# Performance work log

Hardware: AMD Instinct MI355X
Metric: run time of the kernel (lower is better)

## Reference

```python
"""One inference step of a 4-layer interleaved hybrid decoder trunk, run with shared
weights for a prompt group and a sample group.

Layer i uses token mixer (i mod 3): 0 = RWKV-7 time mixing, 1 = multi-head latent
attention (DeepSeek-V3 style, with per-head QK RMS-norm), 2 = Mamba-2 SSD. Every
mixer is preceded by RMSNorm and followed by a pre-RMSNorm squared-ReLU MLP, all
residual. DEPTH = 4 gives the pattern RWKV, MLA, Mamba2, RWKV.

Inputs
  x_prompt        (BATCH, SEQ, D_MODEL)          positions 0..SEQ-1, empty past
  x_sample        (DEC_BATCH, DEC_SEQ, D_MODEL)  positions PAST_LEN..PAST_LEN+DEC_SEQ-1
  cache_mla_ckv   (N_MLA, N_POOL, PAGE_SIZE, MLA_KV_LORA)  normalised KV latent, paged
  cache_mla_kpe   (N_MLA, N_POOL, PAGE_SIZE, MLA_ROPE)     normalised+rotated shared rope key, paged
  state_rwkv_wkv  (N_RWKV, DEC_BATCH, RW_HEADS, RW_HEAD, RW_HEAD)  wkv matrix [value, key]
  state_rwkv_shift(N_RWKV, DEC_BATCH, D_MODEL)    last normalised input row (token shift)
  state_ssm       (N_MAMBA, DEC_BATCH, MB_HEADS, MB_HEAD, MB_STATE)
  state_conv      (N_MAMBA, DEC_BATCH, MB_CONV - 1, MB_CONV_DIM)  last pre-conv x/B/C rows
  page_table      (DEC_BATCH, PAST_LEN // PAGE_SIZE) int32, logical page -> physical page
  then the weights.
Returns the tuple
  (y_prompt (BATCH, SEQ, D_MODEL), y_sample (DEC_BATCH, DEC_SEQ, D_MODEL),
   mla_ckv_prompt (N_MLA, BATCH, SEQ, MLA_KV_LORA), mla_kpe_prompt (N_MLA, BATCH, SEQ, MLA_ROPE),
   mla_ckv_sample (N_MLA, DEC_BATCH, DEC_SEQ, MLA_KV_LORA), mla_kpe_sample (N_MLA, DEC_BATCH, DEC_SEQ, MLA_ROPE),
   rwkv_wkv_prompt (N_RWKV, BATCH, RW_HEADS, RW_HEAD, RW_HEAD), rwkv_shift_prompt (N_RWKV, BATCH, D_MODEL),
   rwkv_wkv_sample (N_RWKV, DEC_BATCH, RW_HEADS, RW_HEAD, RW_HEAD), rwkv_shift_sample (N_RWKV, DEC_BATCH, D_MODEL),
   ssm_prompt (N_MAMBA, BATCH, MB_HEADS, MB_HEAD, MB_STATE), conv_prompt (N_MAMBA, BATCH, MB_CONV-1, MB_CONV_DIM),
   ssm_sample (N_MAMBA, DEC_BATCH, MB_HEADS, MB_HEAD, MB_STATE), conv_sample (N_MAMBA, DEC_BATCH, MB_CONV-1, MB_CONV_DIM))
"""
import math
import jax
import jax.numpy as jnp
from jax import lax

D_MODEL = 1024
BATCH = 16
SEQ = 2048
DEPTH = 4
DEC_BATCH = 128
DEC_SEQ = 8
PAST_LEN = 8192
PAGE_SIZE = 128

N_MIXERS = 3
N_RWKV = (DEPTH + 2) // 3
N_MLA = (DEPTH + 1) // 3
N_MAMBA = DEPTH // 3

RW_HEAD = 64
RW_HEADS = D_MODEL // RW_HEAD
RW_DECAY_LORA = 64
RW_AAA_LORA = 64
RW_MV_LORA = 32
RW_GATE_LORA = 160
RW_LNX_EPS = 64e-5

MLA_HEADS = 16
MLA_Q_LORA = 512
MLA_KV_LORA = 256
MLA_NOPE = 64
MLA_ROPE = 32
MLA_V = 64
MLA_SCALE = 1.0 / math.sqrt(MLA_NOPE + MLA_ROPE)
ROPE_THETA = 10000.0
Q_BLOCK = 128

MB_INNER = 2 * D_MODEL
MB_HEAD = 64
MB_HEADS = MB_INNER // MB_HEAD
MB_GROUPS = 4
MB_STATE = 128
MB_CONV = 4
MB_CONV_DIM = MB_INNER + 2 * MB_GROUPS * MB_STATE
MB_IN_DIM = MB_INNER + MB_CONV_DIM + MB_HEADS
MB_CHUNK = 128

FFN_HIDDEN = 4 * D_MODEL
NORM_EPS = 1e-6
F32 = jnp.float32


def rmsnorm(x, g):
    xf = x.astype(F32)
    y = xf * lax.rsqrt(jnp.mean(xf * xf, axis=-1, keepdims=True) + NORM_EPS)
    return (y * g.astype(F32)).astype(x.dtype)


def rope(x, pos):
    half = MLA_ROPE // 2
    inv = ROPE_THETA ** (-jnp.arange(half, dtype=F32) / half)
    ang = pos.astype(F32)[:, None] * inv[None, :]
    shape = (pos.shape[0],) + (1,) * (x.ndim - 3) + (half,)
    cos = jnp.cos(ang).reshape(shape).astype(x.dtype)
    sin = jnp.sin(ang).reshape(shape).astype(x.dtype)
    x1, x2 = x[..., :half], x[..., half:]
    return jnp.concatenate([x1 * cos - x2 * sin, x2 * cos + x1 * sin], axis=-1)


def sqrelu_ffn(x, w1, w2):
    return jnp.square(jax.nn.relu(x @ w1)) @ w2


def _wkv_step(S, inp):
    r_t, w_t, k_t, v_t, a_t, b_t = inp
    sa = jnp.einsum('bhij,bhj->bhi', S, a_t)
    S = S * w_t[:, :, None, :] + sa[..., None] * b_t[:, :, None, :] + v_t[..., None] * k_t[:, :, None, :]
    return S, jnp.einsum('bhij,bhj->bhi', S, r_t)


def rwkv_mix(x, shift, wkv, v_first, vres, mu, w_rkv, w0, w1, w2, a0, a1, a2,
             g1, g2, k_k, k_a, r_k, lnx_w, lnx_b, w_o):
    b, t, c = x.shape
    hd = (b, t, RW_HEADS, RW_HEAD)
    x_prev = jnp.concatenate([shift[:, None].astype(x.dtype), x[:, :-1]], axis=1)
    xm = x[None] + (x_prev - x)[None] * mu[:, None, None, :]
    rkv = jnp.einsum('pbtc,pcd->pbtd', xm[:3], w_rkv)
    r, k, v = rkv[0], rkv[1], rkv[2]
    w_log = -jax.nn.softplus(-(w0 + jnp.tanh(xm[3] @ w1) @ w2)) - 0.5
    decay = jnp.exp(-jnp.exp(w_log.astype(F32)))
    if vres is None:
        v_first = v
    else:
        v0, v1, v2 = vres
        v = v + (v_first - v) * jax.nn.sigmoid(v0 + (xm[2] @ v1) @ v2)
    a = jax.nn.sigmoid(a0 + (xm[4] @ a1) @ a2)
    g = jax.nn.sigmoid(xm[5] @ g1) @ g2
    kk = (k * k_k).reshape(hd).astype(F32)
    kk = kk / jnp.maximum(jnp.linalg.norm(kk, axis=-1, keepdims=True), 1e-12)
    k = k * (1.0 + (a - 1.0) * k_a)
    rh, kh, vh, ah = [z.reshape(hd).astype(F32) for z in (r, k, v, a)]
    seq = tuple(jnp.moveaxis(z, 1, 0) for z in (rh, decay.reshape(hd), kh, vh, -kk, kk * ah))
    S, y = lax.scan(_wkv_step, wkv.astype(F32), seq)
    y = jnp.moveaxis(y, 0, 1)
    mean = jnp.mean(y, axis=-1, keepdims=True)
    var = jnp.mean(jnp.square(y - mean), axis=-1, keepdims=True)
    y = (y - mean) * lax.rsqrt(var + RW_LNX_EPS) * lnx_w.reshape(RW_HEADS, RW_HEAD) \
        + lnx_b.reshape(RW_HEADS, RW_HEAD)
    y = y + jnp.sum(rh * kh * r_k, axis=-1, keepdims=True) * vh
    out = (y.reshape(b, t, c).astype(x.dtype) * g) @ w_o
    return out, S, x[:, -1], v_first


def mla_project(x, pos, w_in, q_norm, kv_norm, w_uq, qn_norm, qr_norm, kr_norm):
    h = x @ w_in
    q_a = h[..., :MLA_Q_LORA]
    c_raw = h[..., MLA_Q_LORA:MLA_Q_LORA + MLA_KV_LORA]
    kp_raw = h[..., MLA_Q_LORA + MLA_KV_LORA:]
    q = jnp.einsum('btl,lhd->bthd', rmsnorm(q_a, q_norm), w_uq)
    q_nope = rmsnorm(q[..., :MLA_NOPE], qn_norm)
    q_pe = rope(rmsnorm(q[..., MLA_NOPE:], qr_norm), pos)
    c = rmsnorm(c_raw, kv_norm)
    k_pe = rope(rmsnorm(kp_raw, kr_norm), pos)
    return q_nope, q_pe, c, k_pe


def mla_keys(c, w_uk, kn_norm):
    return rmsnorm(jnp.einsum('...r,rhd->...hd', c, w_uk), kn_norm)


def mla_attend(q_nope, q_pe, k_nope, k_pe, c, mask, w_uv):
    s = jnp.einsum('bqhd,bkhd->bhqk', q_nope, k_nope) + jnp.einsum('bqhd,bkd->bhqk', q_pe, k_pe)
    s = jnp.where(mask, s.astype(F32) * MLA_SCALE, -jnp.inf)
    p = jax.nn.softmax(s, axis=-1).astype(c.dtype)
    o_lat = jnp.einsum('bhqk,bkr->bqhr', p, c)
    return jnp.einsum('bqhr,rhd->bqhd', o_lat, w_uv)


def mla_prompt(x, w_in, q_norm, kv_norm, w_uq, w_uk, w_uv, qn_norm, qr_norm, kn_norm, kr_norm, w_o):
    b, t, _ = x.shape
    pos = jnp.arange(t)
    qn, qp, c, kp = mla_project(x, pos, w_in, q_norm, kv_norm, w_uq, qn_norm, qr_norm, kr_norm)
    kn = mla_keys(c, w_uk, kn_norm)
    nb = t // Q_BLOCK
    qn_b = jnp.swapaxes(qn.reshape(b, nb, Q_BLOCK, MLA_HEADS, MLA_NOPE), 0, 1)
    qp_b = jnp.swapaxes(qp.reshape(b, nb, Q_BLOCK, MLA_HEADS, MLA_ROPE), 0, 1)
    kpos = jnp.arange(t)

    def block(args):
        qn_i, qp_i, i = args
        qpos = i * Q_BLOCK + jnp.arange(Q_BLOCK)
        return mla_attend(qn_i, qp_i, kn, kp, c, kpos[None, :] <= qpos[:, None], w_uv)

    o = lax.map(block, (qn_b, qp_b, jnp.arange(nb)))
    o = jnp.swapaxes(o, 0, 1).reshape(b, t, MLA_HEADS * MLA_V)
    return o @ w_o, c, kp


def mla_sample(x, pool_c, pool_kp, page_table, w_in, q_norm, kv_norm, w_uq, w_uk, w_uv,
               qn_norm, qr_norm, kn_norm, kr_norm, w_o):
    b, t, _ = x.shape
    pos = PAST_LEN + jnp.arange(t)
    qn, qp, c, kp = mla_project(x, pos, w_in, q_norm, kv_norm, w_uq, qn_norm, qr_norm, kr_norm)
    n_past = page_table.shape[1] * PAGE_SIZE
    mask = jnp.concatenate([jnp.ones((t, n_past), bool), jnp.tril(jnp.ones((t, t), bool))], axis=1)

    def one_seq(args):
        pt, qn_s, qp_s, c_s, kp_s = args
        c_all = jnp.concatenate([pool_c[pt].reshape(n_past, MLA_KV_LORA), c_s.astype(pool_c.dtype)], axis=0)
        kp_all = jnp.concatenate([pool_kp[pt].reshape(n_past, MLA_ROPE), kp_s.astype(pool_kp.dtype)], axis=0)
        kn_all = mla_keys(c_all, w_uk, kn_norm)
        return mla_attend(qn_s[None], qp_s[None], kn_all[None], kp_all[None], c_all[None], mask, w_uv)[0]

    o = lax.map(one_seq, (page_table, qn, qp, c, kp))
    return o.reshape(b, t, MLA_HEADS * MLA_V) @ w_o, c, kp


def ssd_scan(xh, dt, A, Bm, Cm, h0, chunk):
    b, t = xh.shape[0], xh.shape[1]
    nc = t // chunk
    r = MB_HEADS // MB_GROUPS

    def to_chunks(z):
        return jnp.moveaxis(z.reshape((b, nc, chunk) + z.shape[2:]), 1, 0)

    xc = to_chunks(xh.astype(F32).reshape(b, t, MB_GROUPS, r, MB_HEAD))
    dtc = to_chunks(dt.astype(F32).reshape(b, t, MB_GROUPS, r))
    Bc = to_chunks(Bm.astype(F32))
    Cc = to_chunks(Cm.astype(F32))
    a_gr = A.reshape(MB_GROUPS, r)
    causal = jnp.tril(jnp.ones((chunk, chunk), bool))[None, :, :, None, None]

    def step(h, inp):
        x_q, dt_q, b_q, c_q = inp
        acum = jnp.cumsum(dt_q * a_gr, axis=1)
        seg = acum[:, :, None] - acum[:, None, :]
        lmat = jnp.exp(jnp.where(causal, seg, -jnp.inf))
        xdt = x_q * dt_q[..., None]
        cb = jnp.einsum('bign,bjgn->bijg', c_q, b_q)
        y = jnp.einsum('bijgr,bjgrp->bigrp', cb[..., None] * lmat, xdt)
        y = y + jnp.einsum('bign,bgrpn->bigrp', c_q, h) * jnp.exp(acum)[..., None]
        to_end = jnp.exp(acum[:, -1:] - acum)
        h = h * jnp.exp(acum[:, -1])[..., None, None] \
            + jnp.einsum('bjgn,bjgrp->bgrpn', b_q, xdt * to_end[..., None])
        return h, y

    h, ys = lax.scan(step, h0.astype(F32).reshape(b, MB_GROUPS, r, MB_HEAD, MB_STATE), (xc, dtc, Bc, Cc))
    y = jnp.moveaxis(ys, 0, 1).reshape(b, t, MB_HEADS, MB_HEAD)
    return y, h.reshape(b, MB_HEADS, MB_HEAD, MB_STATE)


def mamba_mix(x, conv_state, ssm_state, w_in, conv_w, conv_b, dt_bias, a_log, d_skip, norm_w, w_o):
    b, t, _ = x.shape
    zxbcdt = x @ w_in
    z = zxbcdt[..., :MB_INNER]
    xbc = zxbcdt[..., MB_INNER:MB_INNER + MB_CONV_DIM]
    dt_raw = zxbcdt[..., MB_INNER + MB_CONV_DIM:]
    xpad = jnp.concatenate([conv_state.astype(xbc.dtype), xbc], axis=1)
    conv = conv_b + sum(xpad[:, j:j + t] * conv_w[j] for j in range(MB_CONV))
    xbc = jax.nn.silu(conv)
    new_conv = xpad[:, t:]
    gn = MB_GROUPS * MB_STATE
    xs = xbc[..., :MB_INNER].reshape(b, t, MB_HEADS, MB_HEAD)
    Bm = xbc[..., MB_INNER:MB_INNER + gn].reshape(b, t, MB_GROUPS, MB_STATE)
    Cm = xbc[..., MB_INNER + gn:].reshape(b, t, MB_GROUPS, MB_STATE)
    dt = jax.nn.softplus(dt_raw.astype(F32) + dt_bias.astype(F32))
    A = -jnp.exp(a_log.astype(F32))
    y, h = ssd_scan(xs, dt, A, Bm, Cm, ssm_state, math.gcd(t, MB_CHUNK))
    y = y + d_skip.astype(F32)[:, None] * xs.astype(F32)
    yz = (y.reshape(b, t, MB_INNER) * jax.nn.silu(z.astype(F32))).reshape(b, t, MB_GROUPS, MB_INNER // MB_GROUPS)
    yz = rmsnorm(yz, norm_w.reshape(MB_GROUPS, MB_INNER // MB_GROUPS)).reshape(b, t, MB_INNER)
    return yz.astype(x.dtype) @ w_o, new_conv, h


def setup_inputs(seed: int = 0) -> dict:
    key = jax.random.key(seed)
    ks = iter(jax.random.split(key, 64))
    C = D_MODEL
    n_pages = PAST_LEN // PAGE_SIZE
    n_pool = (DEC_BATCH * n_pages * 5) // 4
    nv = max(N_RWKV - 1, 0)

    def nrm(shape, scale):
        return scale * jax.random.normal(next(ks), shape, F32)

    def gain(shape):
        return 1.0 + 0.02 * jax.random.normal(next(ks), shape, F32)

    def unif(shape, lo, hi):
        return jax.random.uniform(next(ks), shape, F32, lo, hi)

    dt0 = jnp.exp(unif((N_MAMBA, MB_HEADS), math.log(1e-3), math.log(1e-1)))
    page_table = jax.random.permutation(next(ks), n_pool)[:DEC_BATCH * n_pages]
    page_table = page_table.reshape(DEC_BATCH, n_pages).astype(jnp.int32)
    return {
        'x_prompt': nrm((BATCH, SEQ, C), 1.0),
        'x_sample': nrm((DEC_BATCH, DEC_SEQ, C), 1.0),
        'cache_mla_ckv': nrm((N_MLA, n_pool, PAGE_SIZE, MLA_KV_LORA), 1.0),
        'cache_mla_kpe': nrm((N_MLA, n_pool, PAGE_SIZE, MLA_ROPE), 1.0),
        'state_rwkv_wkv': nrm((N_RWKV, DEC_BATCH, RW_HEADS, RW_HEAD, RW_HEAD), 0.5),
        'state_rwkv_shift': nrm((N_RWKV, DEC_BATCH, C), 1.0),
        'state_ssm': nrm((N_MAMBA, DEC_BATCH, MB_HEADS, MB_HEAD, MB_STATE), 0.5),
        'state_conv': nrm((N_MAMBA, DEC_BATCH, MB_CONV - 1, MB_CONV_DIM), 1.0),
        'page_table': page_table,
        'norm_mix': gain((DEPTH, C)),
        'norm_ffn': gain((DEPTH, C)),
        'ffn_w1': nrm((DEPTH, C, FFN_HIDDEN), C ** -0.5),
        'ffn_w2': nrm((DEPTH, FFN_HIDDEN, C), FFN_HIDDEN ** -0.5),
        'rwkv_mu': unif((N_RWKV, 6, C), 0.0, 1.0),
        'rwkv_w_rkv': nrm((N_RWKV, 3, C, C), C ** -0.5),
        'rwkv_w0': unif((N_RWKV, C), -6.0, 1.0),
        'rwkv_w1': nrm((N_RWKV, C, RW_DECAY_LORA), C ** -0.5),
        'rwkv_w2': nrm((N_RWKV, RW_DECAY_LORA, C), 0.1 * RW_DECAY_LORA ** -0.5),
        'rwkv_a0': nrm((N_RWKV, C), 0.1),
        'rwkv_a1': nrm((N_RWKV, C, RW_AAA_LORA), C ** -0.5),
        'rwkv_a2': nrm((N_RWKV, RW_AAA_LORA, C), 0.1 * RW_AAA_LORA ** -0.5),
        'rwkv_v0': nrm((nv, C), 0.1),
        'rwkv_v1': nrm((nv, C, RW_MV_LORA), C ** -0.5),
        'rwkv_v2': nrm((nv, RW_MV_LORA, C), 0.1 * RW_MV_LORA ** -0.5),
        'rwkv_g1': nrm((N_RWKV, C, RW_GATE_LORA), C ** -0.5),
        'rwkv_g2': nrm((N_RWKV, RW_GATE_LORA, C), RW_GATE_LORA ** -0.5),
        'rwkv_k_k': 0.85 + nrm((N_RWKV, C), 0.05),
        'rwkv_k_a': 1.0 + nrm((N_RWKV, C), 0.05),
        'rwkv_r_k': nrm((N_RWKV, RW_HEADS, RW_HEAD), 0.1),
        'rwkv_lnx_w': gain((N_RWKV, C)),
        'rwkv_lnx_b': nrm((N_RWKV, C), 0.01),
        'rwkv_w_o': nrm((N_RWKV, C, C), C ** -0.5),
        'mla_w_in': nrm((N_MLA, C, MLA_Q_LORA + MLA_KV_LORA + MLA_ROPE), C ** -0.5),
        'mla_q_norm': gain((N_MLA, MLA_Q_LORA)),
        'mla_kv_norm': gain((N_MLA, MLA_KV_LORA)),
        'mla_w_uq': nrm((N_MLA, MLA_Q_LORA, MLA_HEADS, MLA_NOPE + MLA_ROPE), MLA_Q_LORA ** -0.5),
        'mla_w_uk': nrm((N_MLA, MLA_KV_LORA, MLA_HEADS, MLA_NOPE), MLA_KV_LORA ** -0.5),
        'mla_w_uv': nrm((N_MLA, MLA_KV_LORA, MLA_HEADS, MLA_V), MLA_KV_LORA ** -0.5),
        'mla_qn_norm': gain((N_MLA, MLA_NOPE)),
        'mla_qr_norm': gain((N_MLA, MLA_ROPE)),
        'mla_kn_norm': gain((N_MLA, MLA_NOPE)),
        'mla_kr_norm': gain((N_MLA, MLA_ROPE)),
        'mla_w_o': nrm((N_MLA, MLA_HEADS * MLA_V, C), (MLA_HEADS * MLA_V) ** -0.5),
        'mamba_w_in': nrm((N_MAMBA, C, MB_IN_DIM), C ** -0.5),
        'mamba_conv_w': nrm((N_MAMBA, MB_CONV, MB_CONV_DIM), MB_CONV ** -0.5),
        'mamba_conv_b': nrm((N_MAMBA, MB_CONV_DIM), 0.01),
        'mamba_dt_bias': dt0 + jnp.log(-jnp.expm1(-dt0)),
        'mamba_a_log': jnp.log(unif((N_MAMBA, MB_HEADS), 1.0, 16.0)),
        'mamba_d': 1.0 + nrm((N_MAMBA, MB_HEADS), 0.1),
        'mamba_norm': gain((N_MAMBA, MB_INNER)),
        'mamba_w_o': nrm((N_MAMBA, MB_INNER, C), MB_INNER ** -0.5),
    }


def reference(x_prompt, x_sample, cache_mla_ckv, cache_mla_kpe, state_rwkv_wkv, state_rwkv_shift,
              state_ssm, state_conv, page_table, norm_mix, norm_ffn, ffn_w1, ffn_w2,
              rwkv_mu, rwkv_w_rkv, rwkv_w0, rwkv_w1, rwkv_w2, rwkv_a0, rwkv_a1, rwkv_a2,
              rwkv_v0, rwkv_v1, rwkv_v2, rwkv_g1, rwkv_g2, rwkv_k_k, rwkv_k_a, rwkv_r_k,
              rwkv_lnx_w, rwkv_lnx_b, rwkv_w_o, mla_w_in, mla_q_norm, mla_kv_norm, mla_w_uq,
              mla_w_uk, mla_w_uv, mla_qn_norm, mla_qr_norm, mla_kn_norm, mla_kr_norm, mla_w_o,
              mamba_w_in, mamba_conv_w, mamba_conv_b, mamba_dt_bias, mamba_a_log, mamba_d,
              mamba_norm, mamba_w_o):
    bp = x_prompt.shape[0]
    hp, hs = x_prompt, x_sample
    vf_p, vf_s = None, None
    ckv_p, kpe_p, ckv_s, kpe_s = [], [], [], []
    wkv_p, sh_p, wkv_s, sh_s = [], [], [], []
    ssm_p, conv_p, ssm_s, conv_s = [], [], [], []
    for i in range(DEPTH):
        kind, j = i % N_MIXERS, i // N_MIXERS
        xp = rmsnorm(hp, norm_mix[i])
        xs = rmsnorm(hs, norm_mix[i])
        if kind == 0:
            rw = (rwkv_mu[j], rwkv_w_rkv[j], rwkv_w0[j], rwkv_w1[j], rwkv_w2[j], rwkv_a0[j],
                  rwkv_a1[j], rwkv_a2[j], rwkv_g1[j], rwkv_g2[j], rwkv_k_k[j], rwkv_k_a[j],
                  rwkv_r_k[j], rwkv_lnx_w[j], rwkv_lnx_b[j], rwkv_w_o[j])
            vres = None if j == 0 else (rwkv_v0[j - 1], rwkv_v1[j - 1], rwkv_v2[j - 1])
            op, s_p, l_p, vf_p = rwkv_mix(xp, jnp.zeros((bp, D_MODEL), xp.dtype),
                                          jnp.zeros((bp, RW_HEADS, RW_HEAD, RW_HEAD), F32),
                                          vf_p, vres, *rw)
            os_, s_s, l_s, vf_s = rwkv_mix(xs, state_rwkv_shift[j], state_rwkv_wkv[j], vf_s, vres, *rw)
            wkv_p.append(s_p); sh_p.append(l_p); wkv_s.append(s_s); sh_s.append(l_s)
        elif kind == 1:
            ml = (mla_w_in[j], mla_q_norm[j], mla_kv_norm[j], mla_w_uq[j], mla_w_uk[j], mla_w_uv[j],
                  mla_qn_norm[j], mla_qr_norm[j], mla_kn_norm[j], mla_kr_norm[j], mla_w_o[j])
            op, c_p, k_p = mla_prompt(xp, *ml)
            os_, c_s, k_s = mla_sample(xs, cache_mla_ckv[j], cache_mla_kpe[j], page_table, *ml)
            ckv_p.append(c_p); kpe_p.append(k_p); ckv_s.append(c_s); kpe_s.append(k_s)
        else:
            mb = (mamba_w_in[j], mamba_conv_w[j], mamba_conv_b[j], mamba_dt_bias[j],
                  mamba_a_log[j], mamba_d[j], mamba_norm[j], mamba_w_o[j])
            op, cv_p, h_p = mamba_mix(xp, jnp.zeros((bp, MB_CONV - 1, MB_CONV_DIM), xp.dtype),
                                      jnp.zeros((bp, MB_HEADS, MB_HEAD, MB_STATE), F32), *mb)
            os_, cv_s, h_s = mamba_mix(xs, state_conv[j], state_ssm[j], *mb)
            ssm_p.append(h_p); conv_p.append(cv_p); ssm_s.append(h_s); conv_s.append(cv_s)
        hp = hp + op.astype(hp.dtype)
        hs = hs + os_.astype(hs.dtype)
        hp = hp + sqrelu_ffn(rmsnorm(hp, norm_ffn[i]), ffn_w1[i], ffn_w2[i]).astype(hp.dtype)
        hs = hs + sqrelu_ffn(rmsnorm(hs, norm_ffn[i]), ffn_w1[i], ffn_w2[i]).astype(hs.dtype)
    return (hp, hs,
            jnp.stack(ckv_p), jnp.stack(kpe_p), jnp.stack(ckv_s), jnp.stack(kpe_s),
            jnp.stack(wkv_p), jnp.stack(sh_p), jnp.stack(wkv_s), jnp.stack(sh_s),
            jnp.stack(ssm_p), jnp.stack(conv_p), jnp.stack(ssm_s), jnp.stack(conv_s))
```

## Files before the change

kernel.hip:

```cpp
#include <hip/hip_runtime.h>
#include <cstdio>
#include <math.h>
#include <stdint.h>
#include <stddef.h>
#ifdef CPU_EMU
#define DEV inline
#else
#define DEV __device__ __forceinline__
#endif

namespace cfg {
#ifdef CFG_SMALL
constexpr int D = 128, BATCH = 2, SEQ = 32, DEPTH = 4, DB = 3, DS = 8, PAST = 64, PAGE = 16;
constexpr int RW_DL = 16, RW_AL = 16, RW_VL = 8, RW_GL = 24;
constexpr int MH = 2, QL = 64, KVL = 32;
constexpr int MB_GROUPS = 2;
#else
constexpr int D = 1024, BATCH = 16, SEQ = 2048, DEPTH = 4, DB = 128, DS = 8, PAST = 8192, PAGE = 128;
constexpr int RW_DL = 64, RW_AL = 64, RW_VL = 32, RW_GL = 160;
constexpr int MH = 16, QL = 512, KVL = 256;
constexpr int MB_GROUPS = 4;
#endif
constexpr int N_RWKV = (DEPTH + 2) / 3, N_MLA = (DEPTH + 1) / 3, N_MAMBA = DEPTH / 3;
constexpr int RH = 64, RHEADS = D / RH;
// ... 518 lines not shown
    for (int a = 0; a < 2; ++a)
#pragma unroll
        for (int b = 0; b < 2; ++b)
#pragma unroll
            for (int m = 0; m < 4; ++m)
#pragma unroll
                for (int n = 0; n < 2; ++n) acc[a][b][m][n] = (f32x4){0.f, 0.f, 0.f, 0.f};
    bf16x8 At[4][2], B0[2][2], B1[2][2];
    const char* cA = PG8_ABASE(cur); const char* cB = PG8_BBASE(cur);
    PG8_STAGE(PG8_SB(0, 0), cB, voffB); PG8_STAGE(PG8_SA(0, 0), cA, voffA); PG8_STAGE(PG8_SB(0, 1), cB + hstepB, voffB); PG8_STAGE(PG8_SA(0, 1), cA + hstepA, voffA);
    if (wr == 1) PG8_BAR;
    PG8_WAIT_V(4); PG8_BAR;
    PG8_STAGE(PG8_SB(1, 0), cB + kstep, voffB); PG8_STAGE(PG8_SA(1, 0), cA + kstep, voffA); PG8_STAGE(PG8_SB(1, 1), cB + hstepB + kstep, voffB);
    PG8_WAIT_V(6); PG8_BAR;
    for (;;) {
        const bool has_next = S.next(ui + 1, nxt);
        const char* nA = has_next ? PG8_ABASE(nxt) : cA; const char* nB = has_next ? PG8_BBASE(nxt) : cB;
        const int nt = cur.nt;
        for (int t = 0; t < nt; t += 2) {
            const bool last = (t == nt - 2);
            const char* a1 = cA + (size_t)(t + 1) * kstep;
            const char* a2 = last ? nA : cA + (size_t)(t + 2) * kstep; const char* b2 = last ? nB : cB + (size_t)(t + 2) * kstep;
            const char* a3 = a2 + kstep; const char* b3 = b2 + kstep;
            PG8_LDB(B0, 0, 0); PG8_SCHED; PG8_LDA(At, 0, 0); PG8_STAGE(PG8_SA(1, 1), a1 + hstepA, voffA);
            PG8_WAIT_L(8); PG8_BAR; PG8_WAIT_L(0); PG8_MMA(0, 0, At, B0); PG8_BAR; PG8_SCHED;
            PG8_LDB(B1, 0, 1); PG8_STAGE(PG8_SB(0, 0), b2, voffB);
            PG8_BAR; PG8_WAIT_L(0); PG8_MMA(0, 1, At, B1); PG8_BAR;
            PG8_LDA(At, 0, 1); PG8_STAGE(PG8_SA(0, 0), a2, voffA);
            PG8_BAR; PG8_WAIT_L(0); PG8_MMA(1, 0, At, B0); PG8_BAR; PG8_SCHED;
            PG8_STAGE(PG8_SB(0, 1), b2 + hstepB, voffB);
            PG8_WAIT_V(6); PG8_BAR; PG8_MMA(1, 1, At, B1); PG8_BAR;
            PG8_LDB(B0, 1, 0); PG8_SCHED; PG8_LDA(At, 1, 0); PG8_STAGE(PG8_SA(0, 1), a2 + hstepA, voffA);
            PG8_WAIT_L(8); PG8_BAR; PG8_WAIT_L(0); PG8_MMA(0, 0, At, B0); PG8_BAR; PG8_SCHED;
            PG8_LDB(B1, 1, 1); PG8_STAGE(PG8_SB(1, 0), b3, voffB);
            PG8_BAR; PG8_WAIT_L(0); PG8_MMA(0, 1, At, B1); PG8_BAR;
            PG8_LDA(At, 1, 1); PG8_STAGE(PG8_SA(1, 0), a3, voffA);
            PG8_BAR; PG8_WAIT_L(0); PG8_MMA(1, 0, At, B0); PG8_BAR; PG8_SCHED;
            PG8_STAGE(PG8_SB(1, 1), b3 + hstepB, voffB);
            PG8_WAIT_V(6); PG8_BAR; PG8_MMA(1, 1, At, B1); PG8_BAR;
        }
        E(acc, cur, wr, wc, fr, fq);
        if (!has_next) break;
#pragma unroll
        for (int a = 0; a < 2; ++a)
#pragma unroll
            for (int b = 0; b < 2; ++b)
#pragma unroll
                for (int m = 0; m < 4; ++m)
#pragma unroll
                    for (int n = 0; n < 2; ++n) acc[a][b][m][n] = (f32x4){0.f, 0.f, 0.f, 0.f};
        cur = nxt; cA = nA; cB = nB; ++ui;
    }
    PG8_WAIT_V(0);
    if (wr == 0) PG8_BAR;
    PG8_BAR;
#undef PG8_SA
#undef PG8_SB
#undef PG8_STAGE
#undef PG8_LDA
#undef PG8_LDB
#undef PG8_MMA
#undef PG8_WAIT_V
#undef PG8_WAIT_L
#undef PG8_BAR
#undef PG8_SCHED
#undef PG8_ABASE
#undef PG8_BBASE
}

struct EpiAccF32 {
    static constexpr bool PERM = false;
    float* C; int ldc; float* slab; int pm0, nMs, ksplit;
    __device__ __forceinline__ void operator()(const f32x4 (&acc)[2][2][4][2], const Unit& u, int wr, int wc, int fr, int fq) const {
        if (u.part) {
            float* sl = slab + ((size_t)((u.pn * nMs + (u.pm - pm0)) * ksplit + u.k0 / (u.nt * BK)) * BM + wr * 64 + fr) * BM + wc * 32 + 4 * fq;
#pragma unroll
            for (int ai = 0; ai < 2; ++ai)
#pragma unroll
                for (int m = 0; m < 4; ++m) { float* rowp = sl + (size_t)(ai * HALF + m * 16) * BM;
#pragma unroll
                    for (int bj = 0; bj < 2; ++bj)
#pragma unroll
                        for (int n = 0; n < 2; ++n) *(f32x4*)(rowp + bj * HALF + n * 16) = acc[ai][bj][m][n]; }
        } else {
            const int row0 = u.pm * BM + wr * 64 + fr, col0 = u.pn * BM + wc * 32 + 4 * fq;
#pragma unroll
            for (int ai = 0; ai < 2; ++ai)
#pragma unroll
                for (int m2 = 0; m2 < 4; m2 += 2) {
                    f32x4 t[2][2][2];
#pragma unroll
                    for (int mm = 0; mm < 2; ++mm) { const float* rowp = C + (size_t)(row0 + ai * HALF + (m2 + mm) * 16) * ldc + col0;
#pragma unroll
                        for (int bj = 0; bj < 2; ++bj)
#pragma unroll
                            for (int n = 0; n < 2; ++n) t[mm][bj][n] = *(const f32x4*)(rowp + bj * HALF + n * 16); }
#pragma unroll
                    for (int mm = 0; mm < 2; ++mm) { float* rowp = C + (size_t)(row0 + ai * HALF + (m2 + mm) * 16) * ldc + col0;
#pragma unroll
                        for (int bj = 0; bj < 2; ++bj)
#pragma unroll
                            for (int n = 0; n < 2; ++n) *(f32x4*)(rowp + bj * HALF + n * 16) = t[mm][bj][n] + acc[ai][bj][m2 + mm][n]; }
                }
        }
    }
};
struct EpiF32 {
    static constexpr bool PERM = false;
    float* C; int ldc; int ncols;
    __device__ __forceinline__ void operator()(const f32x4 (&acc)[2][2][4][2], const Unit& u, int wr, int wc, int fr, int fq) const {
        const int row0 = u.pm * BM + wr * 64 + fr, col0 = u.pn * BM + wc * 32 + 4 * fq;
#pragma unroll
        for (int ai = 0; ai < 2; ++ai)
#pragma unroll
            for (int m = 0; m < 4; ++m) { float* rowp = C + (size_t)(row0 + ai * HALF + m * 16) * ldc + col0;
#pragma unroll
                for (int bj = 0; bj < 2; ++bj)
#pragma unroll
                    for (int n = 0; n < 2; ++n) if (col0 + bj * HALF + n * 16 < ncols) *(f32x4*)(rowp + bj * HALF + n * 16) = acc[ai][bj][m][n]; }
    }
};
template <int ACT> struct EpiBf16 {
    static constexpr bool PERM = true;
    bf16_t* O; int ldc;
    __device__ __forceinline__ void operator()(const f32x4 (&acc)[2][2][4][2], const Unit& u, int wr, int wc, int fr, int fq) const {
        const int row0 = u.pm * BM + wr * 64 + fr, col0 = u.pn * BM + wc * 32 + 8 * fq;
#pragma unroll
        for (int ai = 0; ai < 2; ++ai)
#pragma unroll
            for (int m = 0; m < 4; ++m) { bf16_t* rowp = O + (size_t)(row0 + ai * HALF + m * 16) * ldc + col0;
#pragma unroll
                for (int bj = 0; bj < 2; ++bj) { f32x4 v0 = acc[ai][bj][m][0], v1 = acc[ai][bj][m][1];
                    if (ACT == 3) {
#pragma unroll
                        for (int j = 0; j < 4; ++j) { const float a = fmaxf(v0[j], 0.f), b = fmaxf(v1[j], 0.f); v0[j] = a * a; v1[j] = b * b; } }
                    u32x4 w; w.x = cvt_pk_bf16(v0[0], v0[1]); w.y = cvt_pk_bf16(v0[2], v0[3]); w.z = cvt_pk_bf16(v1[0], v1[1]); w.w = cvt_pk_bf16(v1[2], v1[3]);
                    *(u32x4*)(rowp + bj * HALF) = w; } }
    }
};
}
typedef pg8::bf16_t bf16_t;
#define LDSP __attribute__((address_space(3)))
struct Fast {
    bf16_t *xnb, *hmidb;
    bf16_t *w1t, *w2t;
    float* slab;
};
__device__ __forceinline__ unsigned pk2bf(float lo, float hi) { return pg8::cvt_pk_bf16(lo, hi); }
__device__ __forceinline__ float wave_sum64(float v) {
#pragma unroll
    for (int o = 1; o < 64; o <<= 1) v += __shfl_xor(v, o);
    return v;
}
__device__ __forceinline__ void tr_item(const float* __restrict__ W, int ldw, int K, bf16_t* WT, int nvalid, const float* __restrict__ kscale, LDSP float* scr, int item, int nblk, int lane) {
    const int kb = item / nblk, nb = item % nblk, k0 = 64 * kb, n0 = 32 * nb;
    const bool ok = n0 < nvalid;
#pragma unroll
    for (int i = 0; i < 8; ++i) { const int kk = 8 * i + (lane >> 3), nn = 4 * (lane & 7); pg8::f32x4 v = ok ? *(const pg8::f32x4*)(W + (size_t)(k0 + kk) * ldw + n0 + nn) : (pg8::f32x4){0.f, 0.f, 0.f, 0.f};
        if (kscale) v = v * kscale[k0 + kk];
        scr[kk * 33 + nn] = v[0]; scr[kk * 33 + nn + 1] = v[1]; scr[kk * 33 + nn + 2] = v[2]; scr[kk * 33 + nn + 3] = v[3]; }
    asm volatile("s_waitcnt lgkmcnt(0)" ::: "memory");
    const int c = lane & 7;
#pragma unroll
    for (int j = 0; j < 4; ++j) { const int n = (lane >> 3) + 8 * j; const LDSP float* s = scr + (8 * c) * 33 + n;
        pg8::u32x4 o; o.x = pk2bf(s[0 * 33], s[1 * 33]); o.y = pk2bf(s[2 * 33], s[3 * 33]); o.z = pk2bf(s[4 * 33], s[5 * 33]); o.w = pk2bf(s[6 * 33], s[7 * 33]);
        *(pg8::u32x4*)(WT + (size_t)(n0 + n) * K + k0 + 8 * c) = o; }
    asm volatile("s_waitcnt lgkmcnt(0)" ::: "memory");
}
__device__ __forceinline__ void tr_weight(const float* W, int K, int N, int npad, bf16_t* WT, const float* kscale, LDSP float* scr, int gw, int ngw, int lane) {
    const int nblk = npad / 32, items = (K / 64) * nblk;
    for (int it = gw; it < items; it += ngw) tr_item(W, N, K, WT, N, kscale, scr, it, nblk, lane);
}
__device__ __forceinline__ pg8::f32x4 slab_sum(const float* __restrict__ slab, int ksplit, int m, int q, int lane) {
    using namespace cfg; const int rs = m - MP, pms = rs >> 8, row = rs & 255;
    const float* p = slab + ((size_t)((q * (MS / 256) + pms) * ksplit) * 256 + row) * 256 + 4 * lane;
    pg8::f32x4 s = {0.f, 0.f, 0.f, 0.f};
    for (int k = 0; k < ksplit; ++k) s = s + *(const pg8::f32x4*)(p + (size_t)k * 65536);
    return s;
}
__device__ __forceinline__ void norm_rows_bf16(float* __restrict__ x, const float* __restrict__ gain, bf16_t* xn, const float* __restrict__ slab, int ksplit, int gw, int ngw, int lane) {
    using namespace cfg;
    pg8::f32x4 gv[4];
#pragma unroll
    for (int j = 0; j < 4; ++j) gv[j] = *(const pg8::f32x4*)(gain + 4 * lane + 256 * j);
    for (int m = gw; m < MTOT; m += ngw) {
        float* xr = x + (size_t)m * D; pg8::f32x4 v[4]; float s = 0.f;
#pragma unroll
        for (int j = 0; j < 4; ++j) { v[j] = *(const pg8::f32x4*)(xr + 4 * lane + 256 * j);
            if (ksplit > 1 && m >= MP) { v[j] = v[j] + slab_sum(slab, ksplit, m, j, lane); *(pg8::f32x4*)(xr + 4 * lane + 256 * j) = v[j]; }
            s += (v[j][0] * v[j][0] + v[j][1] * v[j][1]) + (v[j][2] * v[j][2] + v[j][3] * v[j][3]); }
        const float rs = 1.0f / sqrtf(wave_sum64(s) * (1.0f / D) + NORM_EPS);
#pragma unroll
        for (int j = 0; j < 4; ++j) { pg8::u32x2 o; o.x = pk2bf(v[j][0] * rs * gv[j][0], v[j][1] * rs * gv[j][1]); o.y = pk2bf(v[j][2] * rs * gv[j][2], v[j][3] * rs * gv[j][3]);
            *(pg8::u32x2*)(xn + (size_t)m * D + 4 * lane + 256 * j) = o; }
    }
}

__device__ __forceinline__ void fold_sample_rows(float* __restrict__ x, const float* __restrict__ slab, int ksplit, int gw, int ngw, int lane) {
    using namespace cfg;
    for (int m = MP + gw; m < MTOT; m += ngw) {
#pragma unroll
        for (int j = 0; j < 4; ++j) { float* p = x + (size_t)m * D + 4 * lane + 256 * j; *(pg8::f32x4*)p = *(const pg8::f32x4*)p + slab_sum(slab, ksplit, m, j, lane); }
    }
}
struct FastMla {
    float* mh;
    bf16_t *qan, *cb, *kpb;
    bf16_t *qraw, *kvraw;
    bf16_t *qf, *knb, *aob, *vT, *qs;
    float *opart, *lpart;
    bf16_t *wint, *wuqt, *wukvt, *wot;
};
__device__ __forceinline__ void rope_cs(int pos, int i, float& cs, float& sn) {
    const float inv = exp2f(-(float)i * (13.287712379549449f / 16.0f));
    const float ang = (float)pos * inv, kq = rintf(ang * 0.15915494309189535f);
    float rr = fmaf(-kq, 6.28125f, ang); rr = fmaf(-kq, 1.9353071795864769e-3f, rr);
    cs = __cosf(rr); sn = __sinf(rr);
}
__device__ __forceinline__ float bf2f(unsigned short b) { return __uint_as_float(((unsigned)b) << 16); }
__device__ __forceinline__ void mla_norm1_fast(const Ctx& c, const FastMla& fm, int j, int gw, int ngw, int lane) {
    using namespace cfg;
    for (int m = gw; m < MTOT; m += ngw) {
        const float* h = fm.mh + (size_t)m * 1024;
        pg8::f32x4 qv[2]; float s = 0.f;
#pragma unroll
        for (int t = 0; t < 2; ++t) { qv[t] = *(const pg8::f32x4*)(h + 4 * lane + 256 * t); s += (qv[t][0] * qv[t][0] + qv[t][1] * qv[t][1]) + (qv[t][2] * qv[t][2] + qv[t][3] * qv[t][3]); }
        const float rq = 1.0f / sqrtf(wave_sum64(s) * (1.0f / QL) + NORM_EPS);
#pragma unroll
        for (int t = 0; t < 2; ++t) { const pg8::f32x4 g = *(const pg8::f32x4*)(c.in[I_QNORM] + j * QL + 4 * lane + 256 * t);
            pg8::u32x2 o; o.x = pk2bf(qv[t][0] * rq * g[0], qv[t][1] * rq * g[1]); o.y = pk2bf(qv[t][2] * rq * g[2], qv[t][3] * rq * g[3]);
            *(pg8::u32x2*)(fm.qan + (size_t)m * QL + 4 * lane + 256 * t) = o; }
        const pg8::f32x4 cv = *(const pg8::f32x4*)(h + QL + 4 * lane);
        const float rc = 1.0f / sqrtf(wave_sum64((cv[0] * cv[0] + cv[1] * cv[1]) + (cv[2] * cv[2] + cv[3] * cv[3])) * (1.0f / KVL) + NORM_EPS);
        const pg8::f32x4 gc = *(const pg8::f32x4*)(c.in[I_KVNORM] + j * KVL + 4 * lane);
        const pg8::f32x4 cn = {cv[0] * rc * gc[0], cv[1] * rc * gc[1], cv[2] * rc * gc[2], cv[3] * rc * gc[3]};
        float* co = m < MP ? c.out + O_CKVP + ((size_t)j * MP + m) * KVL : c.out + O_CKVS + ((size_t)j * MS + (m - MP)) * KVL;
        *(pg8::f32x4*)(co + 4 * lane) = cn; *(pg8::f32x4*)(c.c + (size_t)m * KVL + 4 * lane) = cn;
        { pg8::u32x2 o; o.x = pk2bf(cn[0], cn[1]); o.y = pk2bf(cn[2], cn[3]); *(pg8::u32x2*)(fm.cb + (size_t)m * KVL + 4 * lane) = o; }
        const float kv = lane < ROPE ? h[QL + KVL + lane] : 0.f;
        const float rk = 1.0f / sqrtf(wave_sum64(kv * kv) * (1.0f / ROPE) + NORM_EPS);
        const float kn = kv * rk * (lane < ROPE ? c.in[I_KRN][j * ROPE + lane] : 0.f);
        const float other = __shfl_xor(kn, 16);
        float cs, sn; rope_cs(row_pos(m), lane & 15, cs, sn);
        const float ro = lane < 16 ? kn * cs - other * sn : kn * cs + other * sn;
        if (lane < ROPE) {
            float* ko = m < MP ? c.out + O_KPEP + ((size_t)j * MP + m) * ROPE : c.out + O_KPES + ((size_t)j * MS + (m - MP)) * ROPE;
            ko[lane] = ro; c.kp[(size_t)m * ROPE + lane] = ro;
            fm.kpb[(size_t)m * ROPE + lane] = (bf16_t)(pk2bf(ro, 0.f) & 0xffffu);
        }
    }
}
__device__ __forceinline__ void mla_norm2_fast(const Ctx& c, const FastMla& fm, int j, int gw, int ngw, int lane) {
    using namespace cfg;
    const int hd = lane >> 2, qt = lane & 3;
    const float QSC = 0.10206207261596575f * 1.4426950408889634f;
    for (int m = gw; m < MTOT; m += ngw) {
        const bf16_t* qr = fm.qraw + (size_t)m * (MH * QD) + hd * QD;
        float v[16]; float s = 0.f;
        { const pg8::u32x4 a = *(const pg8::u32x4*)(qr + 16 * qt), b = *(const pg8::u32x4*)(qr + 16 * qt + 8); const unsigned w[8] = {a.x, a.y, a.z, a.w, b.x, b.y, b.z, b.w};
#pragma unroll
          for (int i = 0; i < 8; ++i) { v[2 * i] = __uint_as_float(w[i] << 16); v[2 * i + 1] = __uint_as_float(w[i] & 0xffff0000u); } }
#pragma unroll
        for (int i = 0; i < 16; ++i) s += v[i] * v[i];
        s += __shfl_xor(s, 1); s += __shfl_xor(s, 2);
        float rs = 1.0f / sqrtf(s * (1.0f / NOPE) + NORM_EPS);
        bf16_t* qo = fm.qf + (size_t)m * (MH * QD) + hd * QD; float* qo32 = c.q + (size_t)m * (MH * QD) + hd * QD;
        { unsigned w[8], w2[8];
#pragma unroll
          for (int i = 0; i < 8; ++i) { const float a = v[2 * i] * rs * c.in[I_QNN][j * NOPE + 16 * qt + 2 * i], b = v[2 * i + 1] * rs * c.in[I_QNN][j * NOPE + 16 * qt + 2 * i + 1];
              w[i] = pk2bf(a * QSC, b * QSC); qo32[16 * qt + 2 * i] = a; qo32[16 * qt + 2 * i + 1] = b;
              w2[i] = pk2bf(a * QSC * c.in[I_KNN][j * NOPE + 16 * qt + 2 * i], b * QSC * c.in[I_KNN][j * NOPE + 16 * qt + 2 * i + 1]); }
          *(pg8::u32x4*)(qo + 16 * qt) = (pg8::u32x4){w[0], w[1], w[2], w[3]}; *(pg8::u32x4*)(qo + 16 * qt + 8) = (pg8::u32x4){w[4], w[5], w[6], w[7]};
          if (m >= MP) { bf16_t* q2 = fm.qs + (size_t)(m - MP) * (MH * QD) + hd * QD;
              *(pg8::u32x4*)(q2 + 16 * qt) = (pg8::u32x4){w2[0], w2[1], w2[2], w2[3]}; *(pg8::u32x4*)(q2 + 16 * qt + 8) = (pg8::u32x4){w2[4], w2[5], w2[6], w2[7]}; } }
        float r8[8]; s = 0.f;
        { const pg8::u32x4 a = *(const pg8::u32x4*)(qr + NOPE + 8 * qt); const unsigned w[4] = {a.x, a.y, a.z, a.w};
#pragma unroll
          for (int i = 0; i < 4; ++i) { r8[2 * i] = __uint_as_float(w[i] << 16); r8[2 * i + 1] = __uint_as_float(w[i] & 0xffff0000u); } }
#pragma unroll
        for (int i = 0; i < 8; ++i) s += r8[i] * r8[i];
        s += __shfl_xor(s, 1); s += __shfl_xor(s, 2);
        rs = 1.0f / sqrtf(s * (1.0f / ROPE) + NORM_EPS);
        { unsigned w[4]; float o8[8];
#pragma unroll
          for (int i = 0; i < 8; ++i) { const float mine = r8[i] * rs * c.in[I_QRN][j * ROPE + 8 * qt + i]; const float oth = __shfl_xor(mine, 2);
              float cs, sn; rope_cs(row_pos(m), (8 * qt + i) & 15, cs, sn);
              o8[i] = qt < 2 ? mine * cs - oth * sn : mine * cs + oth * sn; qo32[NOPE + 8 * qt + i] = o8[i]; }
#pragma unroll
          for (int i = 0; i < 4; ++i) w[i] = pk2bf(o8[2 * i] * QSC, o8[2 * i + 1] * QSC);
          *(pg8::u32x4*)(qo + NOPE + 8 * qt) = (pg8::u32x4){w[0], w[1], w[2], w[3]};
          if (m >= MP) *(pg8::u32x4*)(fm.qs + (size_t)(m - MP) * (MH * QD) + hd * QD + NOPE + 8 * qt) = (pg8::u32x4){w[0], w[1], w[2], w[3]}; }
        const bf16_t* kr = fm.kvraw + (size_t)m * 2048 + hd * NOPE; s = 0.f;
        { const pg8::u32x4 a = *(const pg8::u32x4*)(kr + 16 * qt), b = *(const pg8::u32x4*)(kr + 16 * qt + 8); const unsigned w[8] = {a.x, a.y, a.z, a.w, b.x, b.y, b.z, b.w};
#pragma unroll
          for (int i = 0; i < 8; ++i) { v[2 * i] = __uint_as_float(w[i] << 16); v[2 * i + 1] = __uint_as_float(w[i] & 0xffff0000u); } }
#pragma unroll
        for (int i = 0; i < 16; ++i) s += v[i] * v[i];
        s += __shfl_xor(s, 1); s += __shfl_xor(s, 2);
        rs = 1.0f / sqrtf(s * (1.0f / NOPE) + NORM_EPS);
        bf16_t* ko = fm.knb + (size_t)m * (MH * NOPE) + hd * NOPE;
        { unsigned w[8];
#pragma unroll
          for (int i = 0; i < 8; ++i) { const float a = v[2 * i] * rs * c.in[I_KNN][j * NOPE + 16 * qt + 2 * i], b = v[2 * i + 1] * rs * c.in[I_KNN][j * NOPE + 16 * qt + 2 * i + 1];
              w[i] = pk2bf(a, b); }
          *(pg8::u32x4*)(ko + 16 * qt) = (pg8::u32x4){w[0], w[1], w[2], w[3]}; *(pg8::u32x4*)(ko + 16 * qt + 8) = (pg8::u32x4){w[4], w[5], w[6], w[7]}; }
    }
}
__device__ __forceinline__ void cvt_f32_bf16(const float* __restrict__ s, bf16_t* d, size_t n, size_t gtid, size_t gsz) {
    for (size_t i = gtid * 4; i < n; i += gsz * 4) { const pg8::f32x4 v = *(const pg8::f32x4*)(s + i); pg8::u32x2 o; o.x = pk2bf(v[0], v[1]); o.y = pk2bf(v[2], v[3]); *(pg8::u32x2*)(d + i) = o; }
}
typedef float f32x16_t __attribute__((ext_vector_type(16)));
typedef pg8::bf16x8 bf16x8v;
constexpr int AT_KROW = 208, AT_VROW = 136, AT_KBUF = 64 * AT_KROW, AT_VBUF = 64 * AT_VROW, AT_LDS = 2 * AT_KBUF + 2 * AT_VBUF;
__device__ __forceinline__ void attn_prompt_fast(const bf16_t* __restrict__ qf, const bf16_t* __restrict__ knb, const bf16_t* __restrict__ kpb, const bf16_t* __restrict__ vT, bf16_t* aob, LDSP unsigned char* lds) {
    using namespace cfg;
    const int tid = (int)tid_now(), w = __builtin_amdgcn_readfirstlane(tid >> 6), lane = tid & 63, l31 = lane & 31, h5 = lane >> 5;
    for (int it = blockIdx.x; it < BATCH * MH * 4; it += gridDim.x) {
        const int bh = it >> 2, pr = it & 3, b = bh / MH, h = bh % MH;
        for (int half = 0; half < 2; ++half) {
            const int qb = half ? 7 - pr : pr, q0 = 256 * qb, nt = 4 * qb + 4;
            const int qg = q0 + 32 * w + l31;
            const size_t mrow = (size_t)b * SEQ + qg;
            bf16x8v qfr[6];
#pragma unroll
            for (int s = 0; s < 6; ++s) qfr[s] = *(const bf16x8v*)(qf + mrow * (MH * QD) + h * QD + 16 * s + 8 * h5);
            f32x16_t O[2];
#pragma unroll
            for (int db = 0; db < 2; ++db)
#pragma unroll
                for (int r = 0; r < 16; ++r) O[db][r] = 0.f;
            float mrun = -1e30f, lrun = 0.f;
            pg8::u32x4 rk, rp, rv;
            const int kkey = tid >> 3, kc8 = tid & 7, pkey = tid >> 2, pc4 = tid & 3;
#define AT_LOAD(t) do { const size_t mk = (size_t)b * SEQ + 64 * (t); \
                rk = *(const pg8::u32x4*)(knb + (mk + kkey) * (MH * NOPE) + h * NOPE + kc8 * 8); \
                if (tid < 256) rp = *(const pg8::u32x4*)(kpb + (mk + pkey) * ROPE + pc4 * 8); \
                rv = *(const pg8::u32x4*)(vT + (size_t)(h * VD + kkey) * MTOT + mk + kc8 * 8); } while (0)
#define AT_STORE(buf) do { LDSP unsigned char* kb_ = lds + (buf) * AT_KBUF; LDSP unsigned char* vb_ = lds + 2 * AT_KBUF + (buf) * AT_VBUF; \
                *(LDSP pg8::u32x4*)(kb_ + kkey * AT_KROW + kc8 * 16) = rk; \
                if (tid < 256) *(LDSP pg8::u32x4*)(kb_ + pkey * AT_KROW + 128 + pc4 * 16) = rp; \
                *(LDSP pg8::u32x2*)(vb_ + kkey * AT_VROW + kc8 * 16) = (pg8::u32x2){rv.x, rv.y}; *(LDSP pg8::u32x2*)(vb_ + kkey * AT_VROW + kc8 * 16 + 8) = (pg8::u32x2){rv.z, rv.w}; } while (0)
            AT_LOAD(0); AT_STORE(0);
            __syncthreads();
            for (int t = 0; t < nt; ++t) {
                if (t + 1 < nt) AT_LOAD(t + 1);
                if (64 * t <= q0 + 32 * w + 31) {
                    const LDSP unsigned char* kb_ = lds + (t & 1) * AT_KBUF; const LDSP unsigned char* vb_ = lds + 2 * AT_KBUF + (t & 1) * AT_VBUF;
                    f32x16_t S[2];
#pragma unroll
                    for (int kb = 0; kb < 2; ++kb)
#pragma unroll
                        for (int r = 0; r < 16; ++r) S[kb][r] = 0.f;
#pragma unroll
                    for (int s = 0; s < 6; ++s)
#pragma unroll
                        for (int kb = 0; kb < 2; ++kb) {
                            const bf16x8v a = *(const LDSP bf16x8v*)(kb_ + (32 * kb + l31) * AT_KROW + (16 * s + 8 * h5) * 2);
                            S[kb] = __builtin_amdgcn_mfma_f32_32x32x16_bf16(a, qfr[s], S[kb], 0, 0, 0);
                        }
                    if (64 * t + 63 > q0 + 32 * w) {
#pragma unroll
                        for (int kb = 0; kb < 2; ++kb)
#pragma unroll
                            for (int r = 0; r < 16; ++r) { const int key = 64 * t + 32 * kb + (r & 3) + 8 * (r >> 2) + 4 * h5; if (key > qg) S[kb][r] = -1e30f; }
                    }
                    float mt = -1e30f;
#pragma unroll
                    for (int kb = 0; kb < 2; ++kb)
#pragma unroll
                        for (int r = 0; r < 16; ++r) mt = fmaxf(mt, S[kb][r]);
                    mt = fmaxf(mt, __shfl_xor(mt, 32));
                    const float mnew = fmaxf(mrun, mt), alpha = exp2f(mrun - mnew);
                    float ls = 0.f;
#pragma unroll
                    for (int kb = 0; kb < 2; ++kb)
#pragma unroll
                        for (int r = 0; r < 16; ++r) { const float p = exp2f(S[kb][r] - mnew); S[kb][r] = p; ls += p; }
                    lrun = lrun * alpha + ls; mrun = mnew;
#pragma unroll
                    for (int db = 0; db < 2; ++db)
#pragma unroll
                        for (int r = 0; r < 16; ++r) O[db][r] *= alpha;
#pragma unroll
                    for (int kb = 0; kb < 2; ++kb)
#pragma unroll
                        for (int s = 0; s < 2; ++s) {
                            pg8::u32x4 pw; pw.x = pk2bf(S[kb][8 * s + 0], S[kb][8 * s + 1]); pw.y = pk2bf(S[kb][8 * s + 2], S[kb][8 * s + 3]); pw.z = pk2bf(S[kb][8 * s + 4], S[kb][8 * s + 5]); pw.w = pk2bf(S[kb][8 * s + 6], S[kb][8 * s + 7]);
                            const bf16x8v pf = __builtin_bit_cast(bf16x8v, pw);
#pragma unroll
                            for (int db = 0; db < 2; ++db) {
                                const LDSP unsigned char* vp = vb_ + (32 * db + l31) * AT_VROW + (32 * kb + 16 * s + 4 * h5) * 2;
                                const pg8::u32x2 v0 = *(const LDSP pg8::u32x2*)vp, v1 = *(const LDSP pg8::u32x2*)(vp + 16);
                                const bf16x8v a = __builtin_bit_cast(bf16x8v, (pg8::u32x4){v0.x, v0.y, v1.x, v1.y});
                                O[db] = __builtin_amdgcn_mfma_f32_32x32x16_bf16(a, pf, O[db], 0, 0, 0);
                            }
                        }
                }
                if (t + 1 < nt) AT_STORE((t + 1) & 1);
                __syncthreads();
            }
#undef AT_LOAD
#undef AT_STORE
            const float inv = 1.0f / (lrun + __shfl_xor(lrun, 32));
            bf16_t* orow = aob + mrow * (MH * VD) + h * VD;
#pragma unroll
            for (int db = 0; db < 2; ++db)
#pragma unroll
                for (int g = 0; g < 4; ++g) { pg8::u32x2 o; o.x = pk2bf(O[db][4 * g] * inv, O[db][4 * g + 1] * inv); o.y = pk2bf(O[db][4 * g + 2] * inv, O[db][4 * g + 3] * inv);
                    *(pg8::u32x2*)(orow + 32 * db + 8 * g + 4 * h5) = o; }
        }
    }
}
constexpr int SD_CROW = 528, SD_WROW = 528, SD_PROW = 272;
constexpr int SD_CIMG = 0, SD_CIMG_SZ = 128 * SD_CROW;
constexpr int SD_WBUF = SD_CIMG + SD_CIMG_SZ, SD_WBUF_SZ = 32 * 1040;
constexpr int SD_XCH = SD_WBUF + 2 * SD_WBUF_SZ, SD_XCH_SZ = 4 * 5 * 64 * 4;
constexpr int SD_PIMG = SD_XCH + 2 * SD_XCH_SZ, SD_PIMG_SZ = 32 * SD_PROW;
constexpr int SD_END = SD_PIMG + 2 * SD_PIMG_SZ;
typedef short s16x4 __attribute__((ext_vector_type(4)));
#define MFMA32(a, b, c) __builtin_amdgcn_mfma_f32_32x32x16_bf16(a, b, c, 0, 0, 0)

__device__ __forceinline__ float mla_b2_bound(const Ctx& c, int j, int lane) {
    using namespace cfg;
    float gq = fabsf(c.in[I_QNN][j * NOPE + lane]), gk = fabsf(c.in[I_KNN][j * NOPE + lane]), gqr = fabsf(c.in[I_QRN][j * ROPE + (lane & 31)]), gkr = fabsf(c.in[I_KRN][j * ROPE + (lane & 31)]);
#pragma unroll
    for (int o = 1; o < 64; o <<= 1) { gq = fmaxf(gq, __shfl_xor(gq, o)); gk = fmaxf(gk, __shfl_xor(gk, o)); gqr = fmaxf(gqr, __shfl_xor(gqr, o)); gkr = fmaxf(gkr, __shfl_xor(gkr, o)); }
    return (64.f * gq * gk + 32.f * gqr * gkr) * (0.10206207261596575f * 1.4426950408889634f);
}

__device__ __forceinline__ void sd_pv_core(const int G, f32x16_t& Og, f32x16_t& Lacc, LDSP unsigned char* lds, int w, int lane, int l31, int h5) {
    asm volatile("" : "+v"(lane)); l31 = lane & 31; h5 = lane >> 5;
    const LDSP unsigned char* pimg = lds + SD_PIMG + (G & 1) * SD_PIMG_SZ;
    const unsigned onesw = (l31 == G) ? 0x3F803F80u : 0u;
    const bf16x8v onesv = __builtin_bit_cast(bf16x8v, (pg8::u32x4){onesw, onesw, onesw, onesw});
#pragma unroll
    for (int sp = 0; sp < 8; ++sp) {
        const bf16x8v a = *(const LDSP bf16x8v*)(pimg + l31 * SD_PROW + (16 * sp + 8 * h5) * 2);
        const int key0 = 16 * sp + 8 * h5 + ((lane & 15) >> 2), col = 32 * w + 16 * ((lane >> 4) & 1) + 4 * (lane & 3);
        const s16x4 t0 = __builtin_amdgcn_ds_read_tr16_b64_v4i16((LDSP s16x4*)(lds + SD_CIMG + key0 * SD_CROW + col * 2));
        const s16x4 t1 = __builtin_amdgcn_ds_read_tr16_b64_v4i16((LDSP s16x4*)(lds + SD_CIMG + (key0 + 4) * SD_CROW + col * 2));
        const bf16x8v b = (bf16x8v){t0[0], t0[1], t0[2], t0[3], t1[0], t1[1], t1[2], t1[3]};
        Og = MFMA32(a, b, Og);
        if (sp == w) Lacc = MFMA32(a, onesv, Lacc);
        if (sp & 1) __builtin_amdgcn_sched_barrier(0);
    }
}

__device__ __forceinline__ void sd_pv(const int G, f32x16_t& Og, f32x16_t& Lacc, LDSP unsigned char* lds, int w, int lane, int l31, int h5) {
    sd_pv_core(G, Og, Lacc, lds, w, lane, l31, h5);
#if defined(PROBE_DUP) && (PROBE_DUP & (1 << 21))
    f32x16_t D0, D1;
#pragma unroll
    for (int r = 0; r < 16; ++r) { D0[r] = 0.f; D1[r] = 0.f; }
    sd_pv_core(G, D0, D1, lds, w, lane, l31, h5); asm volatile("" :: "v"(D0), "v"(D1));
#endif
}
#define SD_WLOAD(h, buf) do { if (w >= 4) { const char* wsrc_ = (const char*)(fm.wukvt + (size_t)(h) * NOPE * KVL); int ln_ = lane; asm volatile("" : "+v"(ln_)); _Pragma("unroll") for (int k = 0; k < 8; ++k) { \
        const unsigned voff_ = (unsigned)(((8 * (w - 4) + k) + 32 * (ln_ >> 5)) * KVL + (ln_ & 31) * 8) * 2u; \
        __builtin_amdgcn_global_load_lds((const unsigned*)(wsrc_ + voff_), (LDSP unsigned*)(lds + SD_WBUF + (buf) * SD_WBUF_SZ + (8 * (w - 4) + k) * 1040), 16, 0, 0); } } } while (0)
template <int G>
__device__ __forceinline__ void sd_group(const FastMla& fm, const bf16_t* __restrict__ qs, const int s, LDSP unsigned char* lds, const int w, const int lane, const int l31_, const int h5_, const int kb, const int dh,
                                         const bf16x8v (&cfr)[16], const bf16x8v (&kpfr)[2], bf16x8v (&qn)[2], bf16x8v (&qp)[2], f32x16_t (&O)[4], f32x16_t& Lacc, const float B2) {
    using namespace cfg;
        _Pragma("unroll 1") for (int hh = 0; hh < 4; ++hh) {
            const int h = 4 * G + hh;
            int lane_ = lane; asm volatile("" : "+v"(lane_)); const int l31 = lane_ & 31, h5 = lane_ >> 5;
            if (h + 1 < MH) SD_WLOAD(h + 1, (h + 1) & 1);
#if defined(PROBE_DUP) && (PROBE_DUP & (1 << 22))
            if (h + 1 < MH) SD_WLOAD(h + 1, (h + 1) & 1);
#endif
            const bf16x8v qn0 = qn[0], qn1 = qn[1], qp0 = qp[0], qp1 = qp[1];
            { const int hn = (h + 1) & (MH - 1); const bf16_t* qrow = qs + ((size_t)(s * DS + (l31 & 7)) * MH + hn) * QD;
#pragma unroll
              for (int s_ = 0; s_ < 2; ++s_) { const int d0 = 32 * dh + 16 * s_ + 4 * h5; pg8::u32x2 a = *(const pg8::u32x2*)(qrow + d0), b = *(const pg8::u32x2*)(qrow + d0 + 8);
                  if (l31 >= 8) { a = (pg8::u32x2){0u, 0u}; b = a; }
                  qn[s_] = __builtin_bit_cast(bf16x8v, (pg8::u32x4){a.x, a.y, b.x, b.y});
                  pg8::u32x4 e = *(const pg8::u32x4*)(qrow + NOPE + 16 * s_ + 8 * h5); if (l31 >= 8) e = (pg8::u32x4){0u, 0u, 0u, 0u};
                  qp[s_] = __builtin_bit_cast(bf16x8v, e); } }
            f32x16_t KN;
#pragma unroll
            for (int r = 0; r < 16; ++r) KN[r] = 0.f;
            { const LDSP unsigned char* wb = lds + SD_WBUF + (h & 1) * SD_WBUF_SZ + l31 * 1040 + dh * 512 + h5 * 16;
#pragma unroll
              for (int s_ = 0; s_ < 16; ++s_) { const bf16x8v a = *(const LDSP bf16x8v*)(wb + 32 * s_); KN = MFMA32(a, cfr[s_], KN); if ((s_ & 3) == 3) __builtin_amdgcn_sched_barrier(0); } }
#if defined(PROBE_DUP) && (PROBE_DUP & (1 << 19))
            { const LDSP unsigned char* wb = lds + SD_WBUF + (h & 1) * SD_WBUF_SZ + l31 * 1040 + dh * 512 + h5 * 16;
#pragma unroll
              for (int s_ = 0; s_ < 16; ++s_) { const bf16x8v a = *(const LDSP bf16x8v*)(wb + 32 * s_); KN = MFMA32(a, cfr[s_], KN); if ((s_ & 3) == 3) __builtin_amdgcn_sched_barrier(0); }
#pragma unroll
              for (int r = 0; r < 16; ++r) KN[r] *= 0.5f; }
#endif
            float ssq = 0.f;
#pragma unroll
            for (int r = 0; r < 16; ++r) ssq += KN[r] * KN[r];
            ssq += __shfl_xor(ssq, 32);
            {
            f32x16_t S;
#pragma unroll
            for (int r = 0; r < 16; ++r) S[r] = 0.f;
#pragma unroll
            for (int s_ = 0; s_ < 2; ++s_) { const bf16x8v kf = __builtin_bit_cast(bf16x8v, (pg8::u32x4){pk2bf(KN[8 * s_], KN[8 * s_ + 1]), pk2bf(KN[8 * s_ + 2], KN[8 * s_ + 3]), pk2bf(KN[8 * s_ + 4], KN[8 * s_ + 5]), pk2bf(KN[8 * s_ + 6], KN[8 * s_ + 7])});
                S = MFMA32(s_ == 0 ? qn0 : qn1, kf, S); }
            LDSP float* xch = (LDSP float*)(lds + SD_XCH + (h & 1) * SD_XCH_SZ) + kb * 320;
            if (dh == 1) { xch[lane_] = S[0]; xch[64 + lane_] = S[1]; xch[128 + lane_] = S[2]; xch[192 + lane_] = S[3]; xch[256 + lane_] = ssq; }
            asm volatile("s_waitcnt vmcnt(0)" ::: "memory");
            __syncthreads();
            if (dh == 0) {
                const float rstd = __builtin_amdgcn_rsqf((ssq + xch[256 + lane_]) * (1.0f / NOPE) + NORM_EPS);
                f32x16_t T;
#pragma unroll
                for (int r = 0; r < 16; ++r) T[r] = 0.f;
                T[0] = (S[0] + xch[lane_]) * rstd; T[1] = (S[1] + xch[64 + lane_]) * rstd; T[2] = (S[2] + xch[128 + lane_]) * rstd; T[3] = (S[3] + xch[192 + lane_]) * rstd;
                T = MFMA32(qp0, kpfr[0], T); T = MFMA32(qp1, kpfr[1], T);
                LDSP bf16_t* prow = (LDSP bf16_t*)(lds + SD_PIMG + (G & 1) * SD_PIMG_SZ + (hh * 8 + 4 * h5) * SD_PROW) + 32 * kb + l31;
#pragma unroll
                for (int q = 0; q < 4; ++q) prow[q * (SD_PROW / 2)] = (bf16_t)(pk2bf(exp2f(T[q] - B2), 0.f) & 0xffffu);
            }
            }
        }
        if (G > 0) sd_pv(G > 0 ? G - 1 : 0, O[G > 0 ? G - 1 : 0], Lacc, lds, w, lane, l31_, h5_);
}

__device__ __forceinline__ void mla_sample_decode(const Ctx& c, const FastMla& fm, const bf16_t* __restrict__ qs, float* opart, float* lpart, int j, LDSP unsigned char* lds) {
    using namespace cfg;
    const int tid = (int)tid_now(), tid_ = tid, w = __builtin_amdgcn_readfirstlane(tid >> 6), lane = tid & 63, l31 = lane & 31, h5 = lane >> 5, kb = w & 3, dh = w >> 2;
    const float* ckv = c.in[I_CKV] + (size_t)j * NPOOL * PAGE * KVL; const float* kpe = c.in[I_KPE] + (size_t)j * NPOOL * PAGE * ROPE;
    const float B2 = mla_b2_bound(c, j, lane);
    for (int it = blockIdx.x; it < DB * 2; it += gridDim.x) {
        const int s = it >> 1, hf = it & 1;
        f32x16_t O[4], Lacc;
#pragma unroll
        for (int r = 0; r < 16; ++r) { O[0][r] = 0.f; O[1][r] = 0.f; O[2][r] = 0.f; O[3][r] = 0.f; Lacc[r] = 0.f; }
        bf16x8v qn[2], qp[2];
        { const bf16_t* qrow = qs + ((size_t)(s * DS + (l31 & 7)) * MH + 0) * QD;
#pragma unroll
          for (int s_ = 0; s_ < 2; ++s_) { const int d0 = 32 * dh + 16 * s_ + 4 * h5; pg8::u32x2 a = *(const pg8::u32x2*)(qrow + d0), b = *(const pg8::u32x2*)(qrow + d0 + 8);
              if (l31 >= 8) { a = (pg8::u32x2){0u, 0u}; b = a; }
              qn[s_] = __builtin_bit_cast(bf16x8v, (pg8::u32x4){a.x, a.y, b.x, b.y});
              pg8::u32x4 e = *(const pg8::u32x4*)(qrow + NOPE + 16 * s_ + 8 * h5); if (l31 >= 8) e = (pg8::u32x4){0u, 0u, 0u, 0u};
              qp[s_] = __builtin_bit_cast(bf16x8v, e); } }
        for (int pi = 0; pi < NPAGES / 2; ++pi) {
            const int pg = __builtin_amdgcn_readfirstlane(c.page_table[s * NPAGES + hf * (NPAGES / 2) + pi]);
            __syncthreads();
            { const char* src = (const char*)(ckv + (size_t)pg * PAGE * KVL); int tid = tid_; asm volatile("" : "+v"(tid));
              pg8::f32x4 v[16];
#pragma unroll
              for (int k = 0; k < 16; ++k) v[k] = *(const pg8::f32x4*)(src + (size_t)k * 8192 + (unsigned)tid * 16u);
#pragma unroll
              for (int k = 0; k < 16; ++k) { pg8::u32x2 o; o.x = pk2bf(v[k][0], v[k][1]); o.y = pk2bf(v[k][2], v[k][3]);
                  *(LDSP pg8::u32x2*)(lds + SD_CIMG + ((tid >> 6) + 8 * k) * SD_CROW + (tid & 63) * 8) = o; } }
#if defined(PROBE_DUP) && (PROBE_DUP & (1 << 20))
            { const char* src = (const char*)(ckv + (size_t)pg * PAGE * KVL); int tid = tid_; asm volatile("" : "+v"(tid));
              pg8::f32x4 v[16];
#pragma unroll
              for (int k = 0; k < 16; ++k) v[k] = *(const pg8::f32x4*)(src + (size_t)k * 8192 + (unsigned)tid * 16u);
#pragma unroll
              for (int k = 0; k < 16; ++k) { pg8::u32x2 o; o.x = pk2bf(v[k][0], v[k][1]); o.y = pk2bf(v[k][2], v[k][3]);
                  *(LDSP pg8::u32x2*)(lds + SD_CIMG + ((tid >> 6) + 8 * k) * SD_CROW + (tid & 63) * 8) = o; } }
#endif
            SD_WLOAD(0, 0);
            bf16x8v kpfr[2];
            if (dh == 0) {
#pragma unroll
                for (int s_ = 0; s_ < 2; ++s_) { const float* kp = kpe + ((size_t)pg * PAGE + 32 * kb + l31) * ROPE + 16 * s_ + 8 * h5; const pg8::f32x4 a = *(const pg8::f32x4*)kp, b = *(const pg8::f32x4*)(kp + 4);
                    kpfr[s_] = __builtin_bit_cast(bf16x8v, (pg8::u32x4){pk2bf(a[0], a[1]), pk2bf(a[2], a[3]), pk2bf(b[0], b[1]), pk2bf(b[2], b[3])}); }
            }
            asm volatile("s_waitcnt vmcnt(0)" ::: "memory");
            __syncthreads();
            bf16x8v cfr[16];
#pragma unroll
            for (int s_ = 0; s_ < 16; ++s_) cfr[s_] = *(const LDSP bf16x8v*)(lds + SD_CIMG + (32 * kb + l31) * SD_CROW + (16 * s_ + 8 * h5) * 2);
            sd_group<0>(fm, qs, s, lds, w, lane, l31, h5, kb, dh, cfr, kpfr, qn, qp, O, Lacc, B2);
            sd_group<1>(fm, qs, s, lds, w, lane, l31, h5, kb, dh, cfr, kpfr, qn, qp, O, Lacc, B2);
            sd_group<2>(fm, qs, s, lds, w, lane, l31, h5, kb, dh, cfr, kpfr, qn, qp, O, Lacc, B2);
            sd_group<3>(fm, qs, s, lds, w, lane, l31, h5, kb, dh, cfr, kpfr, qn, qp, O, Lacc, B2);
            __syncthreads();
            sd_pv(3, O[3], Lacc, lds, w, lane, l31, h5);
        }
        {float* op = opart + (size_t)it * (MH * DS) * KVL; int lo_ = lane; asm volatile("" : "+v"(lo_)); const int l31 = lo_ & 31, h5 = lo_ >> 5;
#pragma unroll
        for (int g = 0; g < 4; ++g)
#pragma unroll
            for (int r = 0; r < 16; ++r) op[(size_t)(32 * g + (r & 3) + 8 * (r >> 2) + 4 * h5) * KVL + 32 * w + l31] = O[g][r];
        __syncthreads();
        LDSP float* ltab = (LDSP float*)(lds + SD_XCH);
        if (l31 < 4) {
#pragma unroll
            for (int r = 0; r < 16; ++r) ltab[w * 128 + l31 * 32 + (r & 3) + 8 * (r >> 2) + 4 * h5] = Lacc[r];
        }
        __syncthreads();
        if (tid < 128) { float a = 0.f;
#pragma unroll
            for (int ww = 0; ww < 8; ++ww) a += ltab[ww * 128 + tid];
            lpart[(size_t)it * 128 + tid] = a; }
        }
    }
}

__device__ __forceinline__ void mla_sample_combine(const Ctx& c, const FastMla& fm, const float* __restrict__ opart, const float* __restrict__ lpart, int j, LDSP unsigned char* lds) {
    using namespace cfg;
    const int tid = (int)tid_now(), w = tid >> 6, lane = tid & 63, gw = blockIdx.x * 8 + w, ngw = gridDim.x * 8;
    const float B2 = mla_b2_bound(c, j, lane);
    LDSP float* ol = (LDSP float*)(lds + w * 8704); LDSP float* ptab = ol + 8 * KVL; LDSP float* lt = ptab + 64;
    const float* wuv = c.in[I_WUV] + (size_t)j * KVL * MH * VD;
    for (int item = gw; item < DB * MH; item += ngw) {
        const int s = item / MH, h = item % MH, q = lane >> 3, jn = lane & 7;
        const size_t rq = (size_t)MP + s * DS + q, rk = (size_t)MP + s * DS + jn;
        const bf16_t* qv = fm.qf + rq * (MH * QD) + h * QD; const bf16_t* kn = fm.knb + rk * (MH * NOPE) + h * NOPE; const bf16_t* kp = fm.kpb + rk * ROPE;
        float sc = 0.f;
#pragma unroll
        for (int d8 = 0; d8 < QD / 8; ++d8) { const pg8::u32x4 a = *(const pg8::u32x4*)(qv + 8 * d8), b = d8 < NOPE / 8 ? *(const pg8::u32x4*)(kn + 8 * d8) : *(const pg8::u32x4*)(kp + 8 * (d8 - NOPE / 8));
            const unsigned aw[4] = {a.x, a.y, a.z, a.w}, bw[4] = {b.x, b.y, b.z, b.w};
#pragma unroll
            for (int e = 0; e < 4; ++e) sc += __uint_as_float(aw[e] << 16) * __uint_as_float(bw[e] << 16) + __uint_as_float(aw[e] & 0xffff0000u) * __uint_as_float(bw[e] & 0xffff0000u); }
        const float p = jn <= q ? exp2f(sc - B2) : 0.f;
        float ls = p; ls += __shfl_xor(ls, 1); ls += __shfl_xor(ls, 2); ls += __shfl_xor(ls, 4);
        ptab[lane] = p;
        if (jn == 0) lt[q] = ls + lpart[(size_t)(2 * s) * 128 + h * DS + q] + lpart[(size_t)(2 * s + 1) * 128 + h * DS + q];
        asm volatile("s_waitcnt lgkmcnt(0)" ::: "memory");
        float cn[DS][4];
#pragma unroll
        for (int jj = 0; jj < DS; ++jj)
#pragma unroll
            for (int k = 0; k < 4; ++k) cn[jj][k] = bf2f(fm.cb[((size_t)MP + s * DS + jj) * KVL + lane + 64 * k]);
#pragma unroll
        for (int qq = 0; qq < DS; ++qq)
#pragma unroll
            for (int k = 0; k < 4; ++k) { const int r = lane + 64 * k;
                float a = opart[((size_t)(2 * s) * 128 + h * DS + qq) * KVL + r] + opart[((size_t)(2 * s + 1) * 128 + h * DS + qq) * KVL + r];
#pragma unroll
                for (int jj = 0; jj < DS; ++jj) a += ptab[qq * 8 + jj] * cn[jj][k];
                ol[qq * KVL + r] = a; }
        asm volatile("s_waitcnt lgkmcnt(0)" ::: "memory");
        float acc[DS];
#pragma unroll
        for (int qq = 0; qq < DS; ++qq) acc[qq] = 0.f;
        for (int r = 0; r < KVL; ++r) { const float wv = wuv[((size_t)r * MH + h) * VD + lane];
#pragma unroll
            for (int qq = 0; qq < DS; ++qq) acc[qq] += ol[qq * KVL + r] * wv; }
#pragma unroll
        for (int qq = 0; qq < DS; ++qq) fm.aob[((size_t)MP + s * DS + qq) * (MH * VD) + h * VD + lane] = (bf16_t)(pk2bf(acc[qq] / lt[qq], 0.f) & 0xffffu);
        asm volatile("s_waitcnt lgkmcnt(0)" ::: "memory");
    }
}
struct FastRw {
    bf16_t* xm;
    bf16_t* rkv;
    bf16_t* hb;
    bf16_t* lu;
    float* vf;
    float* ops;
    bf16_t* yo;
    bf16_t *wrkvt, *lorat, *wot;
};
constexpr int RW_REC = 464;
constexpr int RW_CH = 32;
constexpr int RW_BUF = RW_CH * RW_REC * 4;
struct RwSel { __device__ static __forceinline__ int sel(int pn) { return pn < 12 ? (pn >> 2) : (pn == 15 ? 2 : pn - 9); } };

__device__ __forceinline__ void rw_mix_fast(const Ctx& c, const FastRw& fr, int l, int gw, int ngw, int lane) {
    using namespace cfg; const int j = l / 3;
    const float* gain = c.in[I_NMIX] + l * D;
    for (int m = gw; m < MTOT; m += ngw) {
        const int t = row_t(m), sq = row_seq(m);
        pg8::f32x4 xc[4], xp[4], gv[4]; float s = 0.f, sp = 0.f;
#pragma unroll
        for (int q = 0; q < 4; ++q) { gv[q] = *(const pg8::f32x4*)(gain + 4 * lane + 256 * q); xc[q] = *(const pg8::f32x4*)(c.x + (size_t)m * D + 4 * lane + 256 * q);
            s += (xc[q][0] * xc[q][0] + xc[q][1] * xc[q][1]) + (xc[q][2] * xc[q][2] + xc[q][3] * xc[q][3]); }
        if (t > 0) {
#pragma unroll
            for (int q = 0; q < 4; ++q) { xp[q] = *(const pg8::f32x4*)(c.x + (size_t)(m - 1) * D + 4 * lane + 256 * q); sp += (xp[q][0] * xp[q][0] + xp[q][1] * xp[q][1]) + (xp[q][2] * xp[q][2] + xp[q][3] * xp[q][3]); }
        }
        const float rs = 1.0f / sqrtf(wave_sum64(s) * (1.0f / D) + NORM_EPS), rsp = 1.0f / sqrtf(wave_sum64(sp) * (1.0f / D) + NORM_EPS);
#pragma unroll
        for (int q = 0; q < 4; ++q) {
#pragma unroll
            for (int e = 0; e < 4; ++e) xc[q][e] = xc[q][e] * rs * gv[q][e];
            if (t > 0) {
#pragma unroll
                for (int e = 0; e < 4; ++e) xp[q][e] = xp[q][e] * rsp * gv[q][e];
            } else if (sq < BATCH) xp[q] = (pg8::f32x4){0.f, 0.f, 0.f, 0.f};
            else xp[q] = *(const pg8::f32x4*)(c.in[I_SHIFT] + ((size_t)j * DB + (sq - BATCH)) * D + 4 * lane + 256 * q);
        }
        if (t == seq_len(sq) - 1) {
            float* so = sq < BATCH ? c.out + O_SHP + ((size_t)j * BATCH + sq) * D : c.out + O_SHS + ((size_t)j * DB + (sq - BATCH)) * D;
#pragma unroll
            for (int q = 0; q < 4; ++q) *(pg8::f32x4*)(so + 4 * lane + 256 * q) = xc[q];
        }
#pragma unroll
        for (int p = 0; p < 6; ++p)
#pragma unroll
            for (int q = 0; q < 4; ++q) { const pg8::f32x4 mu = *(const pg8::f32x4*)(c.in[I_MU] + ((size_t)j * 6 + p) * D + 4 * lane + 256 * q);
                pg8::u32x2 o; o.x = pk2bf(xc[q][0] + (xp[q][0] - xc[q][0]) * mu[0], xc[q][1] + (xp[q][1] - xc[q][1]) * mu[1]); o.y = pk2bf(xc[q][2] + (xp[q][2] - xc[q][2]) * mu[2], xc[q][3] + (xp[q][3] - xc[q][3]) * mu[3]);
                *(pg8::u32x2*)(fr.xm + ((size_t)p * MTOT + m) * D + 4 * lane + 256 * q) = o; }
        if (lane < 32) *(unsigned*)(fr.hb + (size_t)m * 384 + 320 + 2 * lane) = 0u;
    }
}
struct EpiRwkv {
    static constexpr bool PERM = true;
    bf16_t* rkv; bf16_t* hb;
    __device__ __forceinline__ void operator()(const pg8::f32x4 (&acc)[2][2][4][2], const pg8::Unit& u, int wr, int wc, int fr, int fq) const {
        using namespace pg8;
        const int row0 = u.pm * BM + wr * 64 + fr, cl0 = wc * 32 + 8 * fq;
        const int pn = u.pn;
        bf16_t* base; int ldc, coff, nvalid, act = 0;
        if (pn < 12) { base = rkv; ldc = 3072; coff = pn * 256; nvalid = 256; }
        else { base = hb; ldc = 384; if (pn == 12) { coff = 0; nvalid = 64; act = 1; } else if (pn == 13) { coff = 64; nvalid = 64; } else if (pn == 14) { coff = 128; nvalid = 160; act = 2; } else { coff = 288; nvalid = 32; } }
#pragma unroll
        for (int ai = 0; ai < 2; ++ai)
#pragma unroll
            for (int m = 0; m < 4; ++m) { bf16_t* rowp = base + (size_t)(row0 + ai * HALF + m * 16) * ldc + coff;
#pragma unroll
                for (int bj = 0; bj < 2; ++bj) { const int cl = cl0 + bj * HALF; if (cl >= nvalid) continue;
                    f32x4 v0 = acc[ai][bj][m][0], v1 = acc[ai][bj][m][1];
                    if (act == 1) {
#pragma unroll
                        for (int e = 0; e < 4; ++e) { v0[e] = tanhf(v0[e]); v1[e] = tanhf(v1[e]); } }
                    else if (act == 2) {
#pragma unroll
                        for (int e = 0; e < 4; ++e) { v0[e] = 1.0f / (1.0f + __expf(-v0[e])); v1[e] = 1.0f / (1.0f + __expf(-v1[e])); } }
                    u32x4 w; w.x = cvt_pk_bf16(v0[0], v0[1]); w.y = cvt_pk_bf16(v0[2], v0[3]); w.z = cvt_pk_bf16(v1[0], v1[1]); w.w = cvt_pk_bf16(v1[2], v1[3]);
                    *(u32x4*)(rowp + cl) = w; } }
    }
};
__device__ __forceinline__ void rw_build_lorat(const Ctx& c, bf16_t* lorat, int j, size_t gtid, size_t gsz) {
    using namespace cfg;
    for (size_t i = gtid; i < (size_t)4096 * 384; i += gsz) {
        const int n = (int)(i / 384), k = (int)(i % 384), grp = n >> 10, ch = n & 1023; float v = 0.f;
        if (grp == 0 && k < 64) v = c.in[I_W2][((size_t)j * RW_DL + k) * D + ch];
        else if (grp == 1 && k >= 64 && k < 128) v = c.in[I_A2][((size_t)j * RW_AL + (k - 64)) * D + ch];
        else if (grp == 2 && k >= 128 && k < 288) v = c.in[I_G2][((size_t)j * RW_GL + (k - 128)) * D + ch];
        else if (grp == 3 && k >= 288 && k < 320 && j > 0) v = c.in[I_V2][((size_t)(j - 1) * RW_VL + (k - 288)) * D + ch];
        lorat[i] = (bf16_t)(pk2bf(v, 0.f) & 0xffffu);
    }
}
__device__ __forceinline__ size_t rw_rec_base(int sq, int h) {
    using namespace cfg;
    return sq < BATCH ? ((size_t)sq * RHEADS + h) * SEQ : (size_t)MP * RHEADS + ((size_t)(sq - BATCH) * RHEADS + h) * DS;
}
__device__ __forceinline__ void rw_prep_fast(const Ctx& c, const FastRw& fr, int l, int gw, int ngw, int lane) {
    using namespace cfg; const int j = l / 3;
    for (int it = gw; it < MTOT * RHEADS; it += ngw) {
        const int m = it / RHEADS, h = it % RHEADS, ch = h * RH + lane;
        const bf16_t* rk = fr.rkv + (size_t)m * 3072 + ch; const bf16_t* lu = fr.lu + (size_t)m * 4096 + ch;
        const float r = bf2f(rk[0]), k0 = bf2f(rk[1024]); float v = bf2f(rk[2048]);
        const float wpre = bf2f(lu[0]), apre = bf2f(lu[1024]), gg = bf2f(lu[2048]), vpre = bf2f(lu[3072]);
        const float wl = -softplusf_(-(c.in[I_W0][j * D + ch] + wpre)) - 0.5f;
        const float w = expf(-expf(wl));
        if (j == 0) fr.vf[(size_t)m * D + ch] = v;
        else v = v + (fr.vf[(size_t)m * D + ch] - v) * sigmoidf_(c.in[I_V0][(j - 1) * D + ch] + vpre);
        const float a = sigmoidf_(c.in[I_A0][j * D + ch] + apre);
        float kk = k0 * c.in[I_KK][j * D + ch];
        const float nn = wave_sum64(kk * kk);
        kk *= 1.0f / fmaxf(sqrtf(nn), 1e-12f);
        const float k2 = k0 * (1.0f + (a - 1.0f) * c.in[I_KA][j * D + ch]);
        const float bo = kk * a;
        const float br = wave_sum64(bo * r), kr = wave_sum64(k2 * r), bonus = wave_sum64(r * k2 * c.in[I_RK][(size_t)j * D + ch]);
        const int sq = row_seq(m), t = row_t(m);
        float* rec = fr.ops + (rw_rec_base(sq, h) + t) * RW_REC;
        rec[lane] = -kk; rec[64 + lane] = w * r; rec[128 + lane] = w; rec[192 + lane] = bo; rec[256 + lane] = k2; rec[320 + lane] = v; rec[384 + lane] = gg;
        if (lane == 0) { rec[448] = br; rec[449] = kr; rec[450] = bonus; }
    }
}
template <int CTRL> __device__ __forceinline__ float dppf(float v) { return __int_as_float(__builtin_amdgcn_update_dpp(0, __float_as_int(v), CTRL, 0xF, 0xF, true)); }
__device__ __forceinline__ float red16(float x) { x += dppf<0xB1>(x); x += dppf<0x4E>(x); x += dppf<0x124>(x); x += dppf<0x128>(x); return x; }
__device__ __forceinline__ void rw_scan_fast(const Ctx& c, const FastRw& fr, int l, LDSP unsigned char* lds) {
    using namespace cfg; const int j = l / 3;
    const int tid = (int)tid_now(), w = __builtin_amdgcn_readfirstlane(tid >> 6), lane = tid & 63, cs = lane & 15, rp = 4 * w + (lane >> 4);
    LDSP float* ybuf = (LDSP float*)(lds + 2 * RW_BUF);
    for (int chain = blockIdx.x; chain < NSEQ * RHEADS; chain += gridDim.x) {
        const int sq = chain / RHEADS, h = chain % RHEADS, T = seq_len(sq), m0 = seq_row0(sq);
        const char* src = (const char*)(fr.ops + rw_rec_base(sq, h) * RW_REC);
        pg8::f32x4 S0, S1;
        if (sq < BATCH) { S0 = (pg8::f32x4){0.f, 0.f, 0.f, 0.f}; S1 = S0; }
        else { const float* s0 = c.in[I_WKV] + ((((size_t)j * DB + (sq - BATCH)) * RHEADS + h) * RH + 2 * rp) * RH + 4 * cs; S0 = *(const pg8::f32x4*)s0; S1 = *(const pg8::f32x4*)(s0 + RH); }
        const int nch = (T + RW_CH - 1) / RW_CH;
#define RW_DMA(n, buf) do { const int nb_ = ((T - (n) * RW_CH < RW_CH ? T - (n) * RW_CH : RW_CH) * RW_REC * 4 + 1023) >> 10; \
            for (int q_ = w; q_ < nb_; q_ += 8) __builtin_amdgcn_global_load_lds((const unsigned*)(src + (size_t)(n) * RW_BUF + (size_t)q_ * 1024 + (unsigned)lane * 16u), (LDSP unsigned*)(lds + (buf) * RW_BUF + q_ * 1024), 16, 0, 0); } while (0)
        __syncthreads();
        RW_DMA(0, 0);
        asm volatile("s_waitcnt vmcnt(0)" ::: "memory");
        __syncthreads();
        for (int n = 0; n < nch; ++n) {
            if (n + 1 < nch) RW_DMA(n + 1, (n + 1) & 1);
            const int tn = T - n * RW_CH < RW_CH ? T - n * RW_CH : RW_CH;
            const LDSP unsigned char* bufp = lds + (n & 1) * RW_BUF;
            for (int t = 0; t < tn; ++t) {
                const LDSP unsigned char* rec = bufp + t * (RW_REC * 4);
                const pg8::f32x4 A = *(const LDSP pg8::f32x4*)(rec + cs * 16), WR = *(const LDSP pg8::f32x4*)(rec + 256 + cs * 16), W = *(const LDSP pg8::f32x4*)(rec + 512 + cs * 16),
                                 B = *(const LDSP pg8::f32x4*)(rec + 768 + cs * 16), K = *(const LDSP pg8::f32x4*)(rec + 1024 + cs * 16);
                const pg8::f32x2 V2 = *(const LDSP pg8::f32x2*)(rec + 1280 + rp * 8), SC = *(const LDSP pg8::f32x2*)(rec + 1792);
                float sa0 = (S0[0] * A[0] + S0[1] * A[1]) + (S0[2] * A[2] + S0[3] * A[3]), y0 = (S0[0] * WR[0] + S0[1] * WR[1]) + (S0[2] * WR[2] + S0[3] * WR[3]);
                float sa1 = (S1[0] * A[0] + S1[1] * A[1]) + (S1[2] * A[2] + S1[3] * A[3]), y1 = (S1[0] * WR[0] + S1[1] * WR[1]) + (S1[2] * WR[2] + S1[3] * WR[3]);
                sa0 = red16(sa0); sa1 = red16(sa1); y0 = red16(y0); y1 = red16(y1);
                S0 = S0 * W + sa0 * B + V2[0] * K; S1 = S1 * W + sa1 * B + V2[1] * K;
                if (cs == 0) *(LDSP pg8::f32x2*)(ybuf + t * RH + 2 * rp) = (pg8::f32x2){y0 + sa0 * SC[0] + V2[0] * SC[1], y1 + sa1 * SC[0] + V2[1] * SC[1]};
            }
            asm volatile("s_waitcnt vmcnt(0)" ::: "memory");
            __syncthreads();
            for (int t = w; t < tn; t += 8) {
                const LDSP float* rec = (const LDSP float*)(bufp + t * (RW_REC * 4));
                const float y = ybuf[t * RH + lane], mean = wave_sum64(y) * (1.0f / RH), d = y - mean, var = wave_sum64(d * d) * (1.0f / RH);
                const int ch = h * RH + lane;
                const float yn = d * (1.0f / sqrtf(var + LNX_EPS)) * c.in[I_LNW][j * D + ch] + c.in[I_LNB][j * D + ch];
                const float o = (yn + rec[450] * rec[320 + lane]) * rec[384 + lane];
                fr.yo[(size_t)(m0 + n * RW_CH + t) * D + ch] = (bf16_t)(pk2bf(o, 0.f) & 0xffffu);
            }
            __syncthreads();
        }
#undef RW_DMA
        float* so = (sq < BATCH ? c.out + O_WKVP + (((size_t)j * BATCH + sq) * RHEADS + h) * RH * RH : c.out + O_WKVS + (((size_t)j * DB + (sq - BATCH)) * RHEADS + h) * RH * RH) + (size_t)(2 * rp) * RH + 4 * cs;
        *(pg8::f32x4*)so = S0; *(pg8::f32x4*)(so + RH) = S1;
    }
}
__device__ __forceinline__ float fsigmoid(float x) { return __builtin_amdgcn_rcpf(1.0f + __expf(-x)); }
__device__ __forceinline__ float fsoftplus(float x) { return x > 20.f ? x : __logf(1.0f + __expf(x)); }
__device__ __forceinline__ float rdl(float v, int l) { return __int_as_float(__builtin_amdgcn_readlane(__float_as_int(v), l)); }
__device__ __forceinline__ float wsum_dpp(float x) {
    x = red16(x);
    return (rdl(x, 0) + rdl(x, 16)) + (rdl(x, 32) + rdl(x, 48));
}

__device__ __forceinline__ void red16x4(float& a, float& b, float& c, float& d) {
    asm volatile("s_nop 1\n"
        "v_add_f32_dpp %0, %0, %0 quad_perm:[1,0,3,2] row_mask:0xf bank_mask:0xf\n" "v_add_f32_dpp %1, %1, %1 quad_perm:[1,0,3,2] row_mask:0xf bank_mask:0xf\n"
        "v_add_f32_dpp %2, %2, %2 quad_perm:[1,0,3,2] row_mask:0xf bank_mask:0xf\n" "v_add_f32_dpp %3, %3, %3 quad_perm:[1,0,3,2] row_mask:0xf bank_mask:0xf\n"
        "v_add_f32_dpp %0, %0, %0 quad_perm:[2,3,0,1] row_mask:0xf bank_mask:0xf\n" "v_add_f32_dpp %1, %1, %1 quad_perm:[2,3,0,1] row_mask:0xf bank_mask:0xf\n"
        "v_add_f32_dpp %2, %2, %2 quad_perm:[2,3,0,1] row_mask:0xf bank_mask:0xf\n" "v_add_f32_dpp %3, %3, %3 quad_perm:[2,3,0,1] row_mask:0xf bank_mask:0xf\n"
        "v_add_f32_dpp %0, %0, %0 row_ror:4 row_mask:0xf bank_mask:0xf\n" "v_add_f32_dpp %1, %1, %1 row_ror:4 row_mask:0xf bank_mask:0xf\n"
        "v_add_f32_dpp %2, %2, %2 row_ror:4 row_mask:0xf bank_mask:0xf\n" "v_add_f32_dpp %3, %3, %3 row_ror:4 row_mask:0xf bank_mask:0xf\n"
        "v_add_f32_dpp %0, %0, %0 row_ror:8 row_mask:0xf bank_mask:0xf\n" "v_add_f32_dpp %1, %1, %1 row_ror:8 row_mask:0xf bank_mask:0xf\n"
        "v_add_f32_dpp %2, %2, %2 row_ror:8 row_mask:0xf bank_mask:0xf\n" "v_add_f32_dpp %3, %3, %3 row_ror:8 row_mask:0xf bank_mask:0xf\n"
        "s_nop 1"
        : "+v"(a), "+v"(b), "+v"(c), "+v"(d));
}
struct RwOp { pg8::f32x4 A, WR, W, B, K; pg8::f32x2 V2, SC; };
__device__ __forceinline__ void rw_ldop(RwOp& o, const LDSP unsigned char* rec, int cs, int rp) {
    o.A = *(const LDSP pg8::f32x4*)(rec + cs * 16); o.WR = *(const LDSP pg8::f32x4*)(rec + 256 + cs * 16); o.W = *(const LDSP pg8::f32x4*)(rec + 512 + cs * 16);
    o.B = *(const LDSP pg8::f32x4*)(rec + 768 + cs * 16); o.K = *(const LDSP pg8::f32x4*)(rec + 1024 + cs * 16);
    o.V2 = *(const LDSP pg8::f32x2*)(rec + 1280 + rp * 8); o.SC = *(const LDSP pg8::f32x2*)(rec + 1792);
}
__device__ __forceinline__ float fma_s(float a, float b, float c) { float d; asm("v_fma_f32 %0, %1, %2, %3" : "=v"(d) : "v"(a), "v"(b), "v"(c)); return d; }
__device__ __forceinline__ float mul_s(float a, float b) { float d; asm("v_mul_f32 %0, %1, %2" : "=v"(d) : "v"(a), "v"(b)); return d; }
__device__ __forceinline__ void rw_step(pg8::f32x4& S0, pg8::f32x4& S1, const RwOp& o, LDSP float* yrow, bool wr) {
    float sa0 = fma_s(S0[3], o.A[3], fma_s(S0[2], o.A[2], fma_s(S0[1], o.A[1], mul_s(S0[0], o.A[0]))));
    float sa1 = fma_s(S1[3], o.A[3], fma_s(S1[2], o.A[2], fma_s(S1[1], o.A[1], mul_s(S1[0], o.A[0]))));
    float y0 = fma_s(S0[3], o.WR[3], fma_s(S0[2], o.WR[2], fma_s(S0[1], o.WR[1], mul_s(S0[0], o.WR[0]))));
    float y1 = fma_s(S1[3], o.WR[3], fma_s(S1[2], o.WR[2], fma_s(S1[1], o.WR[1], mul_s(S1[0], o.WR[0]))));
    float t0[4], t1[4];
#pragma unroll
    for (int e = 0; e < 4; ++e) { t0[e] = fma_s(o.K[e], o.V2[0], mul_s(S0[e], o.W[e])); t1[e] = fma_s(o.K[e], o.V2[1], mul_s(S1[e], o.W[e])); }
    red16x4(sa0, sa1, y0, y1);
#pragma unroll
    for (int e = 0; e < 4; ++e) { S0[e] = fma_s(o.B[e], sa0, t0[e]); S1[e] = fma_s(o.B[e], sa1, t1[e]); }
    if (wr) *(LDSP pg8::f32x2*)yrow = (pg8::f32x2){fma_s(o.V2[0], o.SC[1], fma_s(sa0, o.SC[0], y0)), fma_s(o.V2[1], o.SC[1], fma_s(sa1, o.SC[0], y1))};
}
struct RwIn { unsigned short r, k, v, wp, ap, g, vp; float vf; };
template <int J>
__device__ __forceinline__ void rw_scan_fused(const Ctx& c, const FastRw& fr, LDSP unsigned char* lds) {
    using namespace cfg; constexpr int j = J;
    const int tid = (int)tid_now(), w = __builtin_amdgcn_readfirstlane(tid >> 6), lane = tid & 63, cs = lane & 15, rp = 4 * w + (lane >> 4);
    LDSP float* ybuf = (LDSP float*)(lds + 2 * RW_BUF);
    for (int chain = blockIdx.x; chain < NSEQ * RHEADS; chain += gridDim.x) {
        const int sq = chain / RHEADS, h = chain % RHEADS, T = seq_len(sq), m0 = seq_row0(sq), ch = h * RH + lane;
        const float p_w0 = c.in[I_W0][j * D + ch], p_a0 = c.in[I_A0][j * D + ch], p_kk = c.in[I_KK][j * D + ch], p_ka = c.in[I_KA][j * D + ch], p_rk = c.in[I_RK][(size_t)j * D + ch],
                    p_lnw = c.in[I_LNW][j * D + ch], p_lnb = c.in[I_LNB][j * D + ch], p_v0 = j > 0 ? c.in[I_V0][(j - 1) * D + ch] : 0.f;
        pg8::f32x4 S0, S1;
        if (sq < BATCH) { S0 = (pg8::f32x4){0.f, 0.f, 0.f, 0.f}; S1 = S0; }
        else { const float* s0 = c.in[I_WKV] + ((((size_t)j * DB + (sq - BATCH)) * RHEADS + h) * RH + 2 * rp) * RH + 4 * cs; S0 = *(const pg8::f32x4*)s0; S1 = *(const pg8::f32x4*)(s0 + RH); }
        const int nch = (T + RW_CH - 1) / RW_CH;
        RwIn in[4];
#define RW_LOADIN(n) do { _Pragma("unroll") for (int q = 0; q < 4; ++q) { const int t_ = (n) * RW_CH + 4 * w + q; if (t_ < T) { const size_t m_ = (size_t)(m0 + t_); \
                const bf16_t* rk_ = fr.rkv + m_ * 3072 + ch; const bf16_t* lu_ = fr.lu + m_ * 4096 + ch; \
                in[q].r = rk_[0]; in[q].k = rk_[1024]; in[q].v = rk_[2048]; in[q].wp = lu_[0]; in[q].ap = lu_[1024]; in[q].g = lu_[2048]; in[q].vp = lu_[3072]; \
                in[q].vf = j > 0 ? fr.vf[m_ * D + ch] : 0.f; } } } while (0)
#define RW_PREP(n, buf) do { _Pragma("unroll") for (int q = 0; q < 4; ++q) { const int tl_ = 4 * w + q, t_ = (n) * RW_CH + tl_; if (t_ < T) { \
                const float r_ = bf2f(in[q].r), k0_ = bf2f(in[q].k); float v_ = bf2f(in[q].v); \
                const float wl_ = -fsoftplus(-(p_w0 + bf2f(in[q].wp))) - 0.5f, w_ = __expf(-__expf(wl_)); \
                if (j == 0) fr.vf[(size_t)(m0 + t_) * D + ch] = v_; else v_ = v_ + (in[q].vf - v_) * fsigmoid(p_v0 + bf2f(in[q].vp)); \
                const float a_ = fsigmoid(p_a0 + bf2f(in[q].ap)); float kk_ = k0_ * p_kk; \
                const float k2_ = k0_ * (1.0f + (a_ - 1.0f) * p_ka); \
                float n_ = red16(kk_ * kk_), e1_ = red16(r_ * k2_ * p_rk), e2_ = red16(k2_ * r_); \
                n_ = (rdl(n_, 0) + rdl(n_, 16)) + (rdl(n_, 32) + rdl(n_, 48)); e1_ = (rdl(e1_, 0) + rdl(e1_, 16)) + (rdl(e1_, 32) + rdl(e1_, 48)); e2_ = (rdl(e2_, 0) + rdl(e2_, 16)) + (rdl(e2_, 32) + rdl(e2_, 48)); \
                kk_ *= __builtin_amdgcn_rcpf(fmaxf(__builtin_amdgcn_sqrtf(n_), 1e-12f)); const float bo_ = kk_ * a_; const float e3_ = wsum_dpp(bo_ * r_); \
                LDSP float* rec_ = (LDSP float*)(lds + (buf) * RW_BUF + tl_ * (RW_REC * 4)); \
                rec_[lane] = -kk_; rec_[64 + lane] = w_ * r_; rec_[128 + lane] = w_; rec_[192 + lane] = bo_; rec_[256 + lane] = k2_; rec_[320 + lane] = v_; rec_[384 + lane] = bf2f(in[q].g); \
                if (lane == 0) { rec_[448] = e3_; rec_[449] = e2_; rec_[450] = e1_; } } } } while (0)
        __syncthreads();
        RW_LOADIN(0); RW_PREP(0, 0);
        __syncthreads();
        for (int n = 0; n < nch; ++n) {
            if (n + 1 < nch) RW_LOADIN(n + 1);
            const int tn = T - n * RW_CH < RW_CH ? T - n * RW_CH : RW_CH;
            const LDSP unsigned char* bufp = lds + (n & 1) * RW_BUF;
#if defined(PROBE_DUP) && (PROBE_DUP & (1 << 17))
            { RwOp o0, o1; rw_ldop(o0, bufp, cs, rp); pg8::f32x4 T0 = S0, T1 = S1;
              for (int t = 0; t < tn; t += 2) {
                  rw_ldop(o1, bufp + (t + 1) * (RW_REC * 4), cs, rp);
                  rw_step(T0, T1, o0, ybuf + t * RH + 2 * rp, cs == 0);
                  rw_ldop(o0, bufp + (t + 2 < tn ? t + 2 : t) * (RW_REC * 4), cs, rp);
                  rw_step(T0, T1, o1, ybuf + (t + 1) * RH + 2 * rp, cs == 0);
              } asm volatile("" :: "v"(T0), "v"(T1)); }
#endif
            { RwOp o0, o1; rw_ldop(o0, bufp, cs, rp);
              for (int t = 0; t < tn; t += 2) {
                  rw_ldop(o1, bufp + (t + 1) * (RW_REC * 4), cs, rp);
                  rw_step(S0, S1, o0, ybuf + t * RH + 2 * rp, cs == 0);
                  rw_ldop(o0, bufp + (t + 2 < tn ? t + 2 : t) * (RW_REC * 4), cs, rp);
                  rw_step(S0, S1, o1, ybuf + (t + 1) * RH + 2 * rp, cs == 0);
              } }
            if (n + 1 < nch) RW_PREP(n + 1, (n + 1) & 1);
#if defined(PROBE_DUP) && (PROBE_DUP & (1 << 18))
            if (n + 1 < nch) RW_PREP(n + 1, (n + 1) & 1);
#endif
            __syncthreads();
            for (int t = w; t < tn; t += 8) {
                const LDSP float* rec = (const LDSP float*)(bufp + t * (RW_REC * 4));
                const float y = ybuf[t * RH + lane], mean = wsum_dpp(y) * (1.0f / RH), d = y - mean, var = wsum_dpp(d * d) * (1.0f / RH);
                const float yn = d * __builtin_amdgcn_rsqf(var + LNX_EPS) * p_lnw + p_lnb;
                const float o = (yn + rec[450] * rec[320 + lane]) * rec[384 + lane];
                fr.yo[(size_t)(m0 + n * RW_CH + t) * D + ch] = (bf16_t)(pk2bf(o, 0.f) & 0xffffu);
            }
            __syncthreads();
        }
#undef RW_LOADIN
#undef RW_PREP
        float* so = (sq < BATCH ? c.out + O_WKVP + (((size_t)j * BATCH + sq) * RHEADS + h) * RH * RH : c.out + O_WKVS + (((size_t)j * DB + (sq - BATCH)) * RHEADS + h) * RH * RH) + (size_t)(2 * rp) * RH + 4 * cs;
        *(pg8::f32x4*)so = S0; *(pg8::f32x4*)(so + RH) = S1;
    }
}
struct FastMb {
    bf16_t* zb;
    bf16_t* xbcr;
    float* dtraw;
    bf16_t* xbcb;
    float* dt;
    float* y;
    bf16_t* yzn;
    bf16_t *wbint, *wbot;
};
struct EpiMamba {
    static constexpr bool PERM = true;
    bf16_t* zb; bf16_t* xbcr; float* dtraw;
    __device__ __forceinline__ void operator()(const pg8::f32x4 (&acc)[2][2][4][2], const pg8::Unit& u, int wr, int wc, int fr, int fq) const {
        using namespace pg8;
        const int row0 = u.pm * BM + wr * 64 + fr, cl0 = wc * 32 + 8 * fq, pn = u.pn;
        if (pn < 20) {
            bf16_t* base = pn < 8 ? zb : xbcr; const int ldc = pn < 8 ? 2048 : 3072, coff = pn < 8 ? pn * 256 : (pn - 8) * 256;
#pragma unroll
            for (int ai = 0; ai < 2; ++ai)
#pragma unroll
                for (int m = 0; m < 4; ++m) { bf16_t* rowp = base + (size_t)(row0 + ai * HALF + m * 16) * ldc + coff + cl0;
#pragma unroll
                    for (int bj = 0; bj < 2; ++bj) { const f32x4 v0 = acc[ai][bj][m][0], v1 = acc[ai][bj][m][1];
                        u32x4 w; w.x = cvt_pk_bf16(v0[0], v0[1]); w.y = cvt_pk_bf16(v0[2], v0[3]); w.z = cvt_pk_bf16(v1[0], v1[1]); w.w = cvt_pk_bf16(v1[2], v1[3]);
                        *(u32x4*)(rowp + bj * HALF) = w; } }
        } else if (cl0 < 32) {
#pragma unroll
            for (int ai = 0; ai < 2; ++ai)
#pragma unroll
                for (int m = 0; m < 4; ++m) { float* rowp = dtraw + (size_t)(row0 + ai * HALF + m * 16) * 32 + cl0;
                    *(f32x4*)rowp = acc[ai][0][m][0]; *(f32x4*)(rowp + 4) = acc[ai][0][m][1]; }
        }
    }
};
__device__ __forceinline__ void mb_conv_fast(const Ctx& c, const FastMb& fb, int l, size_t gtid, size_t gsz, bool write_f32) {
    using namespace cfg; const int j = l / 3; constexpr int NB = MB_CD / 8, TB = 8;
    for (size_t i = gtid; i < (size_t)(MTOT / TB) * NB; i += gsz) {
        const int mb = (int)(i / NB) * TB, cb = (int)(i % NB) * 8, t0 = row_t(mb), sq = row_seq(mb), T = seq_len(sq);
        float wt[MB_CONV][8], bias[8], win[MB_CONV][8];
#pragma unroll
        for (int e = 0; e < 8; ++e) bias[e] = c.in[I_CONVB][j * MB_CD + cb + e];
#pragma unroll
        for (int jj = 0; jj < MB_CONV; ++jj)
#pragma unroll
            for (int e = 0; e < 8; ++e) wt[jj][e] = c.in[I_CONVW][((size_t)j * MB_CONV + jj) * MB_CD + cb + e];
#pragma unroll
        for (int jj = 0; jj < MB_CONV - 1; ++jj) {
            const int tt = t0 + jj - (MB_CONV - 1);
            if (tt >= 0) { const pg8::u32x4 raw = *(const pg8::u32x4*)(fb.xbcr + (size_t)(mb + jj - (MB_CONV - 1)) * MB_CD + cb); const unsigned wv[4] = {raw.x, raw.y, raw.z, raw.w};
#pragma unroll
                for (int q = 0; q < 4; ++q) { win[jj][2 * q] = __uint_as_float(wv[q] << 16); win[jj][2 * q + 1] = __uint_as_float(wv[q] & 0xffff0000u); } }
            else if (sq >= BATCH) { const float* st = c.in[I_CONV] + (((size_t)j * DB + (sq - BATCH)) * (MB_CONV - 1) + (tt + MB_CONV - 1)) * MB_CD + cb;
#pragma unroll
                for (int e = 0; e < 8; ++e) win[jj][e] = st[e]; }
            else {
#pragma unroll
                for (int e = 0; e < 8; ++e) win[jj][e] = 0.f; }
        }
#pragma unroll
        for (int tb = 0; tb < TB; ++tb) {
            const int m = mb + tb, t = t0 + tb;
            { const pg8::u32x4 raw = *(const pg8::u32x4*)(fb.xbcr + (size_t)m * MB_CD + cb); const unsigned wv[4] = {raw.x, raw.y, raw.z, raw.w};
#pragma unroll
              for (int q = 0; q < 4; ++q) { win[3][2 * q] = __uint_as_float(wv[q] << 16); win[3][2 * q + 1] = __uint_as_float(wv[q] & 0xffff0000u); } }
            if (t >= T - (MB_CONV - 1)) {
                float* so = (sq < BATCH ? c.out + O_CONVP + (((size_t)j * BATCH + sq) * (MB_CONV - 1) + (t - (T - (MB_CONV - 1)))) * MB_CD
                                        : c.out + O_CONVS + (((size_t)j * DB + (sq - BATCH)) * (MB_CONV - 1) + (t - (T - (MB_CONV - 1)))) * MB_CD) + cb;
#pragma unroll
                for (int e = 0; e < 8; ++e) so[e] = win[3][e];
            }
            unsigned w[4];
#pragma unroll
            for (int q = 0; q < 4; ++q) {
                float a0 = bias[2 * q], a1 = bias[2 * q + 1];
#pragma unroll
                for (int jj = 0; jj < MB_CONV; ++jj) { a0 += win[jj][2 * q] * wt[jj][2 * q]; a1 += win[jj][2 * q + 1] * wt[jj][2 * q + 1]; }
                a0 = a0 * __builtin_amdgcn_rcpf(1.0f + __expf(-a0)); a1 = a1 * __builtin_amdgcn_rcpf(1.0f + __expf(-a1));
                w[q] = pk2bf(a0, a1); if (write_f32) { c.xbc[(size_t)m * MB_CD + cb + 2 * q] = a0; c.xbc[(size_t)m * MB_CD + cb + 2 * q + 1] = a1; } }
            *(pg8::u32x4*)(fb.xbcb + (size_t)m * MB_CD + cb) = (pg8::u32x4){w[0], w[1], w[2], w[3]};
#pragma unroll
            for (int jj = 0; jj < MB_CONV - 1; ++jj)
#pragma unroll
                for (int e = 0; e < 8; ++e) win[jj][e] = win[jj + 1][e];
        }
    }
    for (size_t i = gtid; i < (size_t)MTOT * MB_HEADS; i += gsz) {
        const float v = softplusf_(fb.dtraw[i] + c.in[I_DTB][j * MB_HEADS + (int)(i % MB_HEADS)]);
        fb.dt[i] = v; if (write_f32) c.dt[i] = v;
    }
}
__device__ __forceinline__ void mb_gate_fast(const Ctx& c, const FastMb& fb, const float* __restrict__ y, int l, int gw, int ngw, int lane) {
    using namespace cfg; const int j = l / 3; constexpr int GW_ = MB_INNER / MB_GROUPS;
    for (int it = gw; it < MTOT * MB_GROUPS; it += ngw) {
        const int m = it / MB_GROUPS, g = it % MB_GROUPS; const size_t o = (size_t)m * MB_INNER + g * GW_ + 8 * lane;
        const pg8::f32x4 y0 = *(const pg8::f32x4*)(y + o), y1 = *(const pg8::f32x4*)(y + o + 4); const pg8::u32x4 zr = *(const pg8::u32x4*)(fb.zb + o);
        const unsigned zw[4] = {zr.x, zr.y, zr.z, zr.w}; float v[8]; float s = 0.f;
#pragma unroll
        for (int q = 0; q < 4; ++q) { const float z0 = __uint_as_float(zw[q] << 16), z1 = __uint_as_float(zw[q] & 0xffff0000u);
            v[2 * q] = (q < 2 ? y0[2 * q] : y1[2 * q - 4]) * siluf_(z0); v[2 * q + 1] = (q < 2 ? y0[2 * q + 1] : y1[2 * q - 3]) * siluf_(z1); s += v[2 * q] * v[2 * q] + v[2 * q + 1] * v[2 * q + 1]; }
        const float rs = 1.0f / sqrtf(wave_sum64(s) * (1.0f / GW_) + NORM_EPS);
        const float* nw = c.in[I_BNORM] + j * MB_INNER + g * GW_ + 8 * lane; unsigned w[4];
#pragma unroll
        for (int q = 0; q < 4; ++q) w[q] = pk2bf(v[2 * q] * rs * nw[2 * q], v[2 * q + 1] * rs * nw[2 * q + 1]);
        *(pg8::u32x4*)(fb.yzn + o) = (pg8::u32x4){w[0], w[1], w[2], w[3]};
    }
}
constexpr int SS_XR = 144, SS_BR = 272;
constexpr int SS_XIM = 0, SS_XSM = SS_XIM + 128 * SS_XR, SS_BIM = SS_XSM + 128 * SS_XR, SS_CIM = SS_BIM + 128 * SS_BR, SS_MTM = SS_CIM + 128 * SS_BR, SS_HBM = SS_MTM + 128 * SS_BR, SS_TAB = SS_HBM + 128 * SS_XR, SS_END = SS_TAB + 2048;
__device__ __forceinline__ bf16x8v ss_trfrag(const LDSP unsigned char* img, int rowstride, int k0, int col0, int lane) {
    const int r0 = k0 + 8 * (lane >> 5) + ((lane & 15) >> 2), cc = col0 + 16 * ((lane >> 4) & 1) + 4 * (lane & 3);
    const s16x4 t0 = __builtin_amdgcn_ds_read_tr16_b64_v4i16((LDSP s16x4*)(img + r0 * rowstride + cc * 2));
    const s16x4 t1 = __builtin_amdgcn_ds_read_tr16_b64_v4i16((LDSP s16x4*)(img + (r0 + 4) * rowstride + cc * 2));
    return (bf16x8v){t0[0], t0[1], t0[2], t0[3], t1[0], t1[1], t1[2], t1[3]};
}
__device__ __forceinline__ void mb_ssd_prompt(const Ctx& c, const FastMb& fb, int l, LDSP unsigned char* lds) {
    using namespace cfg; const int j = l / 3;
    const int tid = (int)tid_now(), w = __builtin_amdgcn_readfirstlane(tid >> 6), lane = tid & 63, l31 = lane & 31, h5 = lane >> 5;
    LDSP float* tab = (LDSP float*)(lds + SS_TAB);
    for (int chain = blockIdx.x; chain < BATCH * MB_HEADS; chain += gridDim.x) {
        const int b = chain / MB_HEADS, hd = chain % MB_HEADS, g = hd / (MB_HEADS / MB_GROUPS);
        const float Ah = -expf(c.in[I_ALOG][j * MB_HEADS + hd]), Dh = c.in[I_BD][j * MB_HEADS + hd];
        f32x16_t H;
#pragma unroll
        for (int r = 0; r < 16; ++r) H[r] = 0.f;
        pg8::u32x4 nx[2], nB[4], nC[4]; float ndt = 0.f;
#define SS_LOAD(ck_) do { const size_t mm_ = (size_t)b * SEQ + 128 * (ck_); int tq_ = tid; asm volatile("" : "+v"(tq_)); \
            _Pragma("unroll") for (int q = 0; q < 2; ++q) { const int ci = tq_ + 512 * q; nx[q] = *(const pg8::u32x4*)(fb.xbcb + (mm_ + (ci >> 3)) * MB_CD + hd * MB_HEAD + (ci & 7) * 8); } \
            _Pragma("unroll") for (int q = 0; q < 4; ++q) { const int ci = tq_ + 512 * q; const bf16_t* rowp = fb.xbcb + (mm_ + (ci >> 4)) * MB_CD + MB_INNER + g * MB_STATE + (ci & 15) * 8; \
                nB[q] = *(const pg8::u32x4*)rowp; nC[q] = *(const pg8::u32x4*)(rowp + MB_GN); } \
            if (tq_ < 128) ndt = fb.dt[(mm_ + tq_) * MB_HEADS + hd]; } while (0)
        SS_LOAD(0);
        for (int ck = 0; ck < SEQ / 128; ++ck) {
            const size_t m0 = (size_t)b * SEQ + 128 * ck;
            int tl = tid; asm volatile("" : "+v"(tl));
            pg8::u32x4 xr[2];
#pragma unroll
            for (int q = 0; q < 2; ++q) { const int ci = tl + 512 * q; xr[q] = nx[q];
                *(LDSP pg8::u32x2*)(lds + SS_XIM + (ci >> 3) * SS_XR + (ci & 7) * 16) = (pg8::u32x2){xr[q].x, xr[q].y}; *(LDSP pg8::u32x2*)(lds + SS_XIM + (ci >> 3) * SS_XR + (ci & 7) * 16 + 8) = (pg8::u32x2){xr[q].z, xr[q].w}; }
#pragma unroll
            for (int q = 0; q < 4; ++q) { const int ci = tl + 512 * q;
                *(LDSP pg8::u32x4*)(lds + SS_BIM + (ci >> 4) * SS_BR + (ci & 15) * 16) = nB[q];
                *(LDSP pg8::u32x4*)(lds + SS_CIM + (ci >> 4) * SS_BR + (ci & 15) * 16) = nC[q]; }
            if (tl < 128) { tab[128 + tl] = ndt; tab[384 + tl] = ndt * Ah; }
            if (ck + 1 < SEQ / 128) SS_LOAD(ck + 1);
            __syncthreads();
            if (w == 0) {
                const float v0 = tab[384 + 2 * lane], v1 = tab[384 + 2 * lane + 1]; float s = v0 + v1;
#pragma unroll
                for (int o = 1; o < 64; o <<= 1) { const float u = __shfl_up(s, o); if (lane >= o) s += u; }
                tab[2 * lane] = s - v1; tab[2 * lane + 1] = s;
            }
            __syncthreads();
            const float alast = tab[127];
#pragma unroll
            for (int q = 0; q < 2; ++q) { const int ci = tl + 512 * q, row = ci >> 3; const float sc = __expf(alast - tab[row]) * tab[128 + row]; const unsigned xw[4] = {xr[q].x, xr[q].y, xr[q].z, xr[q].w}; unsigned ow[4];
#pragma unroll
                for (int e = 0; e < 4; ++e) ow[e] = pk2bf(__uint_as_float(xw[e] << 16) * sc, __uint_as_float(xw[e] & 0xffff0000u) * sc);
                *(LDSP pg8::u32x2*)(lds + SS_XSM + row * SS_XR + (ci & 7) * 16) = (pg8::u32x2){ow[0], ow[1]}; *(LDSP pg8::u32x2*)(lds + SS_XSM + row * SS_XR + (ci & 7) * 16 + 8) = (pg8::u32x2){ow[2], ow[3]}; }
            { int ln = lane; asm volatile("" : "+v"(ln)); const int a31 = ln & 31, a5 = ln >> 5;
              for (int tt = w; tt < 10; tt += 8) {
                int ib = tt < 1 ? 0 : (tt < 3 ? 1 : (tt < 6 ? 2 : 3)); const int jb = tt - (ib * (ib + 1)) / 2;
                f32x16_t ST;
#pragma unroll
                for (int r = 0; r < 16; ++r) ST[r] = 0.f;
#pragma unroll
                for (int s = 0; s < 8; ++s) { const bf16x8v a = *(const LDSP bf16x8v*)(lds + SS_BIM + (32 * jb + a31) * SS_BR + (16 * s + 8 * a5) * 2), bb = *(const LDSP bf16x8v*)(lds + SS_CIM + (32 * ib + a31) * SS_BR + (16 * s + 8 * a5) * 2);
                    ST = MFMA32(a, bb, ST); }
                const float ai = tab[32 * ib + a31];
#pragma unroll
                for (int g4 = 0; g4 < 4; ++g4) { const int jr = 32 * jb + 8 * g4 + 4 * a5; const pg8::f32x4 aj = *(const LDSP pg8::f32x4*)(tab + jr), dj = *(const LDSP pg8::f32x4*)(tab + 128 + jr);
#pragma unroll
                    for (int e = 0; e < 4; ++e) { const int jj = jr + e, ii = 32 * ib + a31; const float mv = jj <= ii ? ST[4 * g4 + e] * __expf(ai - aj[e]) * dj[e] : 0.f;
                        *(LDSP bf16_t*)(lds + SS_MTM + jj * SS_BR + ii * 2) = (bf16_t)(pk2bf(mv, 0.f) & 0xffffu); } }
              }
              const int nb = w >> 1, pb = w & 1;
#pragma unroll
              for (int r = 0; r < 16; ++r) *(LDSP bf16_t*)(lds + SS_HBM + (32 * nb + (r & 3) + 8 * (r >> 2) + 4 * a5) * SS_XR + (32 * pb + a31) * 2) = (bf16_t)(pk2bf(H[r], 0.f) & 0xffffu);
            }
            __syncthreads();
            { int ln = lane; asm volatile("" : "+v"(ln)); const int a31 = ln & 31, a5 = ln >> 5;
              const int pb = w & 1, ib = w >> 1, nb = w >> 1;
              f32x16_t Y;
#pragma unroll
              for (int r = 0; r < 16; ++r) Y[r] = 0.f;
#pragma unroll
              for (int s = 0; s < 8; ++s) { const bf16x8v a = ss_trfrag(lds + SS_HBM, SS_XR, 16 * s, 32 * pb, ln), bb = *(const LDSP bf16x8v*)(lds + SS_CIM + (32 * ib + a31) * SS_BR + (16 * s + 8 * a5) * 2);
                  Y = MFMA32(a, bb, Y); if (s & 1) __builtin_amdgcn_sched_barrier(0); }
              const float ei = __expf(tab[32 * ib + a31]);
#pragma unroll
              for (int r = 0; r < 16; ++r) Y[r] *= ei;
              for (int s = 0; s < 2 * (ib + 1); ++s) { const bf16x8v a = ss_trfrag(lds + SS_XIM, SS_XR, 16 * s, 32 * pb, ln), bb = ss_trfrag(lds + SS_MTM, SS_BR, 16 * s, 32 * ib, ln);
                  Y = MFMA32(a, bb, Y); }
              { const size_t mrow = m0 + 32 * ib + a31; float* yrow = fb.y + mrow * MB_INNER + hd * MB_HEAD + 32 * pb + 4 * a5;
#pragma unroll
                for (int g4 = 0; g4 < 4; ++g4) { const pg8::u32x2 xv = *(const LDSP pg8::u32x2*)(lds + SS_XIM + (32 * ib + a31) * SS_XR + (32 * pb + 8 * g4 + 4 * a5) * 2);
                    pg8::f32x4 o; o[0] = Y[4 * g4] + Dh * __uint_as_float(xv.x << 16); o[1] = Y[4 * g4 + 1] + Dh * __uint_as_float(xv.x & 0xffff0000u); o[2] = Y[4 * g4 + 2] + Dh * __uint_as_float(xv.y << 16); o[3] = Y[4 * g4 + 3] + Dh * __uint_as_float(xv.y & 0xffff0000u);
                    *(pg8::f32x4*)(yrow + 8 * g4) = o; } }
              const float dec = __expf(tab[127]);
#pragma unroll
              for (int r = 0; r < 16; ++r) H[r] *= dec;
#pragma unroll
              for (int s = 0; s < 8; ++s) { const bf16x8v a = ss_trfrag(lds + SS_BIM, SS_BR, 16 * s, 32 * nb, ln), bb = ss_trfrag(lds + SS_XSM, SS_XR, 16 * s, 32 * pb, ln);
                  H = MFMA32(a, bb, H); if (s & 1) __builtin_amdgcn_sched_barrier(0); }
            }
            __syncthreads();
        }
#undef SS_LOAD
        { const int nb = w >> 1, pb = w & 1; float* so = c.out + O_SSMP + (((size_t)j * BATCH + b) * MB_HEADS + hd) * MB_HEAD * MB_STATE;
#pragma unroll
          for (int r = 0; r < 16; ++r) so[(size_t)(32 * pb + l31) * MB_STATE + 32 * nb + (r & 3) + 8 * (r >> 2) + 4 * h5] = H[r]; }
    }
}
__device__ __forceinline__ void mb_scan_sample(const Ctx& c, const FastMb& fb, int l) {
    using namespace cfg; const int j = l / 3;
    const int tid = (int)tid_now(), p = tid >> 3, ns = tid & 7;
    pg8::f32x4 hn[4];
    { const int chain = blockIdx.x; if (chain < DB * MB_HEADS) { const size_t so = ((((size_t)j * DB + chain / MB_HEADS) * MB_HEADS + chain % MB_HEADS) * MB_HEAD + p) * MB_STATE + 16 * ns;
#pragma unroll
        for (int q = 0; q < 4; ++q) hn[q] = *(const pg8::f32x4*)(c.in[I_SSM] + so + 4 * q); } }
    for (int chain = blockIdx.x; chain < DB * MB_HEADS; chain += gridDim.x) {
        const int s = chain / MB_HEADS, hd = chain % MB_HEADS, g = hd / (MB_HEADS / MB_GROUPS);
        const float Ah = -expf(c.in[I_ALOG][j * MB_HEADS + hd]), Dh = c.in[I_BD][j * MB_HEADS + hd];
        const size_t so = ((((size_t)j * DB + s) * MB_HEADS + hd) * MB_HEAD + p) * MB_STATE + 16 * ns;
        float hs[16];
#pragma unroll
        for (int q = 0; q < 4; ++q) { hs[4 * q] = hn[q][0]; hs[4 * q + 1] = hn[q][1]; hs[4 * q + 2] = hn[q][2]; hs[4 * q + 3] = hn[q][3]; }
        { const int cn = chain + gridDim.x; if (cn < DB * MB_HEADS) { const size_t sn = ((((size_t)j * DB + cn / MB_HEADS) * MB_HEADS + cn % MB_HEADS) * MB_HEAD + p) * MB_STATE + 16 * ns;
#pragma unroll
            for (int q = 0; q < 4; ++q) hn[q] = *(const pg8::f32x4*)(c.in[I_SSM] + sn + 4 * q); } }
        float dtv[DS]; unsigned short xr[DS]; pg8::u32x4 Bq[DS][2], Cq[DS][2];
#pragma unroll
        for (int t = 0; t < DS; ++t) { const size_t m = (size_t)MP + s * DS + t; dtv[t] = fb.dt[m * MB_HEADS + hd]; xr[t] = fb.xbcb[m * MB_CD + hd * MB_HEAD + p];
            const bf16_t* Bp = fb.xbcb + m * MB_CD + MB_INNER + g * MB_STATE + 16 * ns; Bq[t][0] = *(const pg8::u32x4*)Bp; Bq[t][1] = *(const pg8::u32x4*)(Bp + 8);
            Cq[t][0] = *(const pg8::u32x4*)(Bp + MB_GN); Cq[t][1] = *(const pg8::u32x4*)(Bp + MB_GN + 8); }
#pragma unroll
        for (int t = 0; t < DS; ++t) {
            const size_t m = (size_t)MP + s * DS + t;
            const float dA = __expf(dtv[t] * Ah), xv = bf2f(xr[t]), xdt = xv * dtv[t];
            const unsigned bw[8] = {Bq[t][0].x, Bq[t][0].y, Bq[t][0].z, Bq[t][0].w, Bq[t][1].x, Bq[t][1].y, Bq[t][1].z, Bq[t][1].w};
            const unsigned cw[8] = {Cq[t][0].x, Cq[t][0].y, Cq[t][0].z, Cq[t][0].w, Cq[t][1].x, Cq[t][1].y, Cq[t][1].z, Cq[t][1].w};
            float yy = 0.f;
#pragma unroll
            for (int k = 0; k < 8; ++k) { hs[2 * k] = hs[2 * k] * dA + xdt * __uint_as_float(bw[k] << 16); hs[2 * k + 1] = hs[2 * k + 1] * dA + xdt * __uint_as_float(bw[k] & 0xffff0000u);
                yy += __uint_as_float(cw[k] << 16) * hs[2 * k] + __uint_as_float(cw[k] & 0xffff0000u) * hs[2 * k + 1]; }
            yy += __shfl_xor(yy, 1); yy += __shfl_xor(yy, 2); yy += __shfl_xor(yy, 4);
            if (ns == 0) fb.y[m * MB_INNER + hd * MB_HEAD + p] = yy + Dh * xv;
        }
        float* oo = c.out + O_SSMS + so;
#pragma unroll
        for (int q = 0; q < 4; ++q) *(pg8::f32x4*)(oo + 4 * q) = (pg8::f32x4){hs[4 * q], hs[4 * q + 1], hs[4 * q + 2], hs[4 * q + 3]};
    }
}
constexpr int RC_RS = 144;
constexpr int RC_AT = 0, RC_RT = 4608, RC_BB = 9216, RC_KB = 13824, RC_BH = 18432, RC_KH = 23040, RC_VV = 27648, RC_UT = 32256, RC_GG = 36864;
constexpr int RC_SB = 41472;
constexpr int RC_NAK = 50688, RC_MRB = 53248, RC_MRK = 55808, RC_NS = 80;
constexpr int RC_NAB = 58368;
constexpr int RC_E = 62464;
constexpr int RC_YB = 70656;
constexpr int RC_GL = 78848, RC_BON = 79104, RC_VV2 = 79360, RC_GG2 = RC_VV2 + 4608, RC_END0 = RC_GG2 + 4608;
constexpr int RC_WW = RC_END0, RC_WA = RC_WW + 64 * 144, RC_WG = RC_WA + 64 * 144, RC_WV = RC_WG + 64 * 336, RC_LUO = RC_WV + 64 * 80, RC_END = RC_LUO + 4 * 4608;
constexpr int RC_HB = RC_AT, RC_HBS = 784;
__device__ __forceinline__ bf16x8v rc_nat(const LDSP unsigned char* img, int stride, int row, int kofs) { return *(const LDSP bf16x8v*)(img + row * stride + kofs * 2); }
__device__ __forceinline__ int rc_row(int r, int h5) { return (r & 3) + 8 * (r >> 2) + 4 * h5; }
__device__ __forceinline__ void rc_st16(LDSP unsigned char* p, float v) { *(LDSP bf16_t*)p = (bf16_t)(pk2bf(v, 0.f) & 0xffffu); }


template <int S>
struct RcSub {
    static __device__ __forceinline__ void run(float (&acc)[32], const LDSP float* NAB, LDSP unsigned char* lds, int lane) {
        const float us = acc[S]; rc_st16(lds + RC_UT + S * RC_RS + lane * 2, us);
#pragma unroll
        for (int g4 = 0; g4 < 8; ++g4) { if (4 * g4 + 3 > S) { const pg8::f32x4 nv = *(const LDSP pg8::f32x4*)(NAB + S * 32 + 4 * g4);
#pragma unroll
            for (int e = 0; e < 4; ++e) { if (4 * g4 + e > S) acc[4 * g4 + e] = fmaf(nv[e], us, acc[4 * g4 + e]); } } }
        RcSub<S + 1>::run(acc, NAB, lds, lane);
    }
};
template <> struct RcSub<32> { static __device__ __forceinline__ void run(float (&)[32], const LDSP float*, LDSP unsigned char*, int) {} };

template <int J>
__device__ __forceinline__ void rw_scan_chunked(const Ctx& c, const FastRw& fr, LDSP unsigned char* lds) {
    using namespace cfg; constexpr int j = J;
    const int tid = (int)tid_now(), w = __builtin_amdgcn_readfirstlane(tid >> 6), lane = tid & 63, l31 = lane & 31, h5 = lane >> 5;
    LDSP float* Ef = (LDSP float*)(lds + RC_E); LDSP float* YB = (LDSP float*)(lds + RC_YB); LDSP float* GL = (LDSP float*)(lds + RC_GL); LDSP float* BON = (LDSP float*)(lds + RC_BON);
    LDSP float* NAB = (LDSP float*)(lds + RC_NAB);
    int hcur = -1;
    for (int chain = blockIdx.x; chain < NSEQ * RHEADS; chain += gridDim.x) {
        const int sq = chain / RHEADS, h = chain % RHEADS, T = seq_len(sq), m0 = seq_row0(sq), ch = h * RH + lane;
        const float p_w0 = c.in[I_W0][j * D + ch], p_a0 = c.in[I_A0][j * D + ch], p_kk = c.in[I_KK][j * D + ch], p_ka = c.in[I_KA][j * D + ch], p_rk = c.in[I_RK][(size_t)j * D + ch],
                    p_lnw = c.in[I_LNW][j * D + ch], p_lnb = c.in[I_LNB][j * D + ch], p_v0 = j > 0 ? c.in[I_V0][(j - 1) * D + ch] : 0.f;
        const int ib = (w >> 1) & 1, jb = w & 1;
        f32x16_t ST;
#pragma unroll
        for (int r = 0; r < 16; ++r) ST[r] = 0.f;
        if (w < 4 && sq >= BATCH) { const float* s0 = c.in[I_WKV] + (((size_t)j * DB + (sq - BATCH)) * RHEADS + h) * RH * RH;
#pragma unroll
            for (int r = 0; r < 16; ++r) ST[r] = s0[(size_t)(32 * ib + rc_row(r, h5)) * RH + 32 * jb + l31]; }
        const int nch = (T + 31) / 32;
        if (h != hcur) {
            __syncthreads();
            const bf16_t* lw = fr.lorat + (size_t)j * 4096 * 384;
            for (int ci = tid; ci < 64 * 8; ci += 512) { const int row = ci >> 3, c8 = ci & 7;
                *(LDSP pg8::u32x4*)(lds + RC_WW + row * 144 + c8 * 16) = *(const pg8::u32x4*)(lw + (size_t)(0 * 1024 + h * 64 + row) * 384 + 0 + c8 * 8);
                *(LDSP pg8::u32x4*)(lds + RC_WA + row * 144 + c8 * 16) = *(const pg8::u32x4*)(lw + (size_t)(1 * 1024 + h * 64 + row) * 384 + 64 + c8 * 8); }
            for (int ci = tid; ci < 64 * 20; ci += 512) { const int row = ci / 20, c20 = ci % 20;
                *(LDSP pg8::u32x4*)(lds + RC_WG + row * 336 + c20 * 16) = *(const pg8::u32x4*)(lw + (size_t)(2 * 1024 + h * 64 + row) * 384 + 128 + c20 * 8); }
            for (int ci = tid; ci < 64 * 4; ci += 512) { const int row = ci >> 2, c4 = ci & 3;
                *(LDSP pg8::u32x4*)(lds + RC_WV + row * 80 + c4 * 16) = *(const pg8::u32x4*)(lw + (size_t)(3 * 1024 + h * 64 + row) * 384 + 288 + c4 * 8); }
            hcur = h;
        }
// ... 151 lines not shown
            for (int i = 0; i < 2; ++i) a[i] = *(const bf16x8_t*)&As[wr * 32 + i * 16 + fr][fq * 8];
#pragma unroll
            for (int j = 0; j < 4; ++j) b[j] = *(const bf16x8_t*)&Bs[wc * 64 + j * 16 + fr][fq * 8];
#pragma unroll
            for (int i = 0; i < 2; ++i)
#pragma unroll
                for (int j = 0; j < 4; ++j) acc[i][j] = __builtin_amdgcn_mfma_f32_16x16x32_bf16(a[i], b[j], acc[i][j], 0, 0, 0);
            __syncthreads();
        }
#pragma unroll
        for (int i = 0; i < 2; ++i)
#pragma unroll
            for (int j = 0; j < 4; ++j)
#pragma unroll
                for (int e = 0; e < 4; ++e) {
                    const int row = bm + wr * 32 + i * 16 + fq * 4 + e, col = bn + wc * 64 + j * 16 + fr;
                    if (row < M && col < N) {
                        float v = acc[i][j][e];
                        if (ACT == 1) v = tanhf(v); else if (ACT == 2) v = 1.0f / (1.0f + expf(-v)); else if (ACT == 3) v = v > 0.f ? v * v : 0.f;
                        float* cp = C + (size_t)row * ldc + col; *cp = ACC ? *cp + v : v;
                    }
                }
    }
}

#define MRUN(ph, l) do { ph(c, l, gtid, gsz); xcd_barrier(bar); } while (0)
#define MGEMM(ACT, ACC, A, lda, B, ldb, C, ldc, M, N, K) do { gemm_dev<ACT, ACC>(A, lda, B, ldb, C, ldc, M, N, K, As, Bs); xcd_barrier(bar); } while (0)
#define KS_FFN 16
#define KS_1K 4
#define KS_MB 8
#ifndef ACC_KSPLIT
#define ACC_KSPLIT 1
#endif
#ifndef FFN_DOWN_KSPLIT
#define FFN_DOWN_KSPLIT 1
#endif
#define GBAR() xcd_barrier(bar)
#ifndef PROBE_DUP
#define PROBE_DUP 0
#endif
#define DUP(bit, ...) do { __VA_ARGS__; if (PROBE_DUP & (1 << (bit))) { GBAR(); __VA_ARGS__; } } while (0)
#define GTID_NOW() ((size_t)blockIdx.x * 512 + tid_now())
#define GSZ_NOW() ((size_t)gridDim.x * 512)
#define GW_NOW() ((int)(blockIdx.x * 8 + (tid_now() >> 6)))
#define NGW_NOW() ((int)(gridDim.x * 8))
#define LANE_NOW() ((int)(tid_now() & 63))
#undef MRUN
#undef MGEMM
#define MRUN(ph, l) do { ph(c, l, GTID_NOW(), GSZ_NOW()); xcd_barrier(bar); } while (0)
#define MGEMM(ACT, ACC, A, lda, B, ldb, C, ldc, M, N, K) do { gemm_dev<ACT, ACC>(A, lda, B, ldb, C, ldc, M, N, K, (unsigned short (*)[40])dynlds, (unsigned short (*)[40])(dynlds + 128 * 40 * 2)); xcd_barrier(bar); } while (0)
extern __shared__ __attribute__((aligned(16))) unsigned char dynlds[];

struct MegaArgs { Ctx c; Fast f; FastMla fm; FastRw fr; FastMb fb; unsigned* bar; };
constexpr int LDS_STAGE = 0, LDS_XB = 163840 - 64, LDS_BYTES = 163840;
static_assert(SD_END <= LDS_XB && SS_END <= LDS_XB && RC_END <= LDS_XB, "LDS map");

template <int L>
__device__ __forceinline__ void layer_mix_naive(const Ctx& c, const XcdBarrier& bar) {
    using namespace cfg;
    constexpr int l = L, kind = L % 3, j = L / 3;
    MRUN(ph_norm_mix, l);
    if constexpr (kind == 0) {
        MRUN(ph_rw_mix, l);
        const float* W = c.in[I_WRKV] + (size_t)j * 3 * D * D;
        MGEMM(0, false, c.xm[0], D, W, D, c.r, D, MTOT, D, D);
        MGEMM(0, false, c.xm[1], D, W + (size_t)D * D, D, c.k, D, MTOT, D, D);
        MGEMM(0, false, c.xm[2], D, W + (size_t)2 * D * D, D, c.v, D, MTOT, D, D);
        MGEMM(1, false, c.xm[3], D, c.in[I_W1] + (size_t)j * D * RW_DL, RW_DL, c.hw, RW_DL, MTOT, RW_DL, D);
        MGEMM(0, false, c.hw, RW_DL, c.in[I_W2] + (size_t)j * RW_DL * D, D, c.wpre, D, MTOT, D, RW_DL);
        MGEMM(0, false, c.xm[4], D, c.in[I_A1] + (size_t)j * D * RW_AL, RW_AL, c.ha, RW_AL, MTOT, RW_AL, D);
        MGEMM(0, false, c.ha, RW_AL, c.in[I_A2] + (size_t)j * RW_AL * D, D, c.apre, D, MTOT, D, RW_AL);
        if constexpr (j > 0) {
            MGEMM(0, false, c.xm[2], D, c.in[I_V1] + (size_t)(j - 1) * D * RW_VL, RW_VL, c.hv, RW_VL, MTOT, RW_VL, D);
            MGEMM(0, false, c.hv, RW_VL, c.in[I_V2] + (size_t)(j - 1) * RW_VL * D, D, c.vpre, D, MTOT, D, RW_VL);
        }
        MGEMM(2, false, c.xm[5], D, c.in[I_G1] + (size_t)j * D * RW_GL, RW_GL, c.hg, RW_GL, MTOT, RW_GL, D);
        MGEMM(0, false, c.hg, RW_GL, c.in[I_G2] + (size_t)j * RW_GL * D, D, c.g, D, MTOT, D, RW_GL);
        MRUN(ph_rw_prep, l); MRUN(ph_rw_scan, l); MRUN(ph_rw_post, l);
        MGEMM(0, true, c.yo, D, c.in[I_RWO] + (size_t)j * D * D, D, c.x, D, MTOT, D, D);
    } else if constexpr (kind == 1) {
        MGEMM(0, false, c.xn, D, c.in[I_MWIN] + (size_t)j * D * MLA_IN, MLA_IN, c.mh, MLA_IN, MTOT, MLA_IN, D);
        MRUN(ph_mla_norm1, l);
        MGEMM(0, false, c.qan, QL, c.in[I_WUQ] + (size_t)j * QL * MH * QD, MH * QD, c.q, MH * QD, MTOT, MH * QD, QL);
        MGEMM(0, false, c.c, KVL, c.in[I_WUK] + (size_t)j * KVL * MH * NOPE, MH * NOPE, c.knr, MH * NOPE, MTOT, MH * NOPE, KVL);
        MGEMM(0, false, c.c, KVL, c.in[I_WUV] + (size_t)j * KVL * MH * VD, MH * VD, c.vv, MH * VD, MTOT, MH * VD, KVL);
        MRUN(ph_mla_norm2, l); MRUN(ph_mla_attn_prompt, l); MRUN(ph_mla_score_sample, l); MRUN(ph_mla_softmax_sample, l); MRUN(ph_mla_pv_sample, l); MRUN(ph_mla_out_sample, l);
        MGEMM(0, true, c.ao, MH * VD, c.in[I_MWO] + (size_t)j * MH * VD * D, D, c.x, D, MTOT, D, MH * VD);
    } else {
        MGEMM(0, false, c.xn, D, c.in[I_BWIN] + (size_t)j * D * MB_IN, MB_IN, c.zx, MB_IN, MTOT, MB_IN, D);
        MRUN(ph_mb_conv, l); MRUN(ph_mb_dt, l); MRUN(ph_mb_scan, l); MRUN(ph_mb_gate, l);
        MGEMM(0, true, c.yzn, MB_INNER, c.in[I_BWO] + (size_t)j * MB_INNER * D, D, c.x, D, MTOT, D, MB_INNER);
    }
}


template <int L>
__device__ __forceinline__ void layer_rwkv_fast(const Ctx& c, const Fast& f, const FastRw& fr, const XcdBarrier& bar, LDSP unsigned char* lds) {
    using namespace cfg;
    constexpr int l = L, j = L / 3;
    if (L > 0) { fold_sample_rows(c.x, f.slab, KS_FFN, GW_NOW(), NGW_NOW(), LANE_NOW()); GBAR(); }
    DUP(9, rw_mix_fast(c, fr, l, GW_NOW(), NGW_NOW(), LANE_NOW()));
    GBAR();
    DUP(7, { pg8::Order<RwSel> S; S.init(MP / 256, MS / 256, 16, D, 1, gridDim.x, blockIdx.x);
      pg8::gemm_phase(lds, pg8::Gemm{fr.xm, fr.wrkvt + (size_t)j * 4096 * D, D, D, (size_t)MTOT * D}, S, EpiRwkv{fr.rkv, fr.hb}); });
    GBAR();
    DUP(2, rw_scan_chunked<j>(c, fr, lds));
    GBAR();
    { pg8::Order<> S; S.init(MP / 256, MS / 256, 4, D, KS_1K, gridDim.x, blockIdx.x);
      pg8::gemm_phase(lds, pg8::Gemm{fr.yo, fr.wot + (size_t)j * D * D, D, D, 0}, S, pg8::EpiAccF32{c.x, D, f.slab, MP / 256, MS / 256, KS_1K}); }
    if (PROBE_DUP & (1 << 26)) { GBAR(); pg8::Order<> S; S.init(MP / 256, MS / 256, 4, D, KS_1K, gridDim.x, blockIdx.x);
      pg8::gemm_phase(lds, pg8::Gemm{fr.yo, fr.wot + (size_t)j * D * D, D, D, 0}, S, pg8::EpiAccF32{c.hmid, D, f.slab + (size_t)16 * 16 * 65536, MP / 256, MS / 256, KS_1K}); }
    GBAR();
}

__device__ __forceinline__ void layer_mamba_fast(const Ctx& c, const Fast& f, const FastMb& fb, const XcdBarrier& bar, LDSP unsigned char* lds) {
    using namespace cfg;
    constexpr int l = 2, j = 0;
    norm_rows_bf16(c.x, c.in[I_NMIX] + l * D, f.xnb, f.slab, KS_FFN, GW_NOW(), NGW_NOW(), LANE_NOW());
    GBAR();
    DUP(8, { pg8::Order<> S; S.init(MP / 256, MS / 256, 21, D, 1, gridDim.x, blockIdx.x);
      pg8::gemm_phase(lds, pg8::Gemm{f.xnb, fb.wbint, D, D, 0}, S, EpiMamba{fb.zb, fb.xbcr, fb.dtraw}); });
    GBAR();
    DUP(12, mb_conv_fast(c, fb, l, GTID_NOW(), GSZ_NOW(), false));
    GBAR();
    DUP(6, mb_ssd_prompt(c, fb, l, lds); mb_scan_sample(c, fb, l));
    GBAR();
    DUP(13, mb_gate_fast(c, fb, fb.y, l, GW_NOW(), NGW_NOW(), LANE_NOW()));
    GBAR();
    { pg8::Order<> S; S.init(MP / 256, MS / 256, 4, MB_INNER, KS_MB, gridDim.x, blockIdx.x);
      pg8::gemm_phase(lds, pg8::Gemm{fb.yzn, fb.wbot, MB_INNER, MB_INNER, 0}, S, pg8::EpiAccF32{c.x, D, f.slab, MP / 256, MS / 256, KS_MB}); }
    if (PROBE_DUP & (1 << 28)) { GBAR(); pg8::Order<> S; S.init(MP / 256, MS / 256, 4, MB_INNER, KS_MB, gridDim.x, blockIdx.x);
      pg8::gemm_phase(lds, pg8::Gemm{fb.yzn, fb.wbot, MB_INNER, MB_INNER, 0}, S, pg8::EpiAccF32{c.hmid, D, f.slab + (size_t)16 * 16 * 65536, MP / 256, MS / 256, KS_MB}); }
    GBAR();
}

__device__ __forceinline__ void layer_mla_fast(const Ctx& c, const Fast& f, const FastMla& fm, const XcdBarrier& bar, LDSP unsigned char* lds) {
    using namespace cfg;
    constexpr int l = 1, j = 0;
    norm_rows_bf16(c.x, c.in[I_NMIX] + l * D, f.xnb, f.slab, KS_FFN, GW_NOW(), NGW_NOW(), LANE_NOW());
    GBAR();
    DUP(27, { pg8::Order<> S; S.init(MP / 256, MS / 256, 4, D, 1, gridDim.x, blockIdx.x);
      pg8::gemm_phase(lds, pg8::Gemm{f.xnb, fm.wint, D, D, 0}, S, pg8::EpiF32{fm.mh, 1024, 1024}); });
    GBAR();
    DUP(14, mla_norm1_fast(c, fm, j, GW_NOW(), NGW_NOW(), LANE_NOW()));
    GBAR();
    DUP(27, { pg8::Order<> S; S.init(MP / 256, MS / 256, (MH * QD) / 256, QL, 1, gridDim.x, blockIdx.x);
      pg8::gemm_phase(lds, pg8::Gemm{fm.qan, fm.wuqt, QL, QL, 0}, S, pg8::EpiBf16<0>{fm.qraw, MH * QD}); }
    { pg8::Order<> S; S.init(MP / 256, MS / 256, 4, KVL, 1, gridDim.x, blockIdx.x);
      pg8::gemm_phase(lds, pg8::Gemm{fm.cb, fm.wukvt, KVL, KVL, 0}, S, pg8::EpiBf16<0>{fm.kvraw, 2048}); }
    { pg8::Order<> S; S.init(4, 0, MTOT / 256, KVL, 1, gridDim.x, blockIdx.x);
      pg8::gemm_phase(lds, pg8::Gemm{fm.wukvt + (size_t)1024 * KVL, fm.cb, KVL, KVL, 0}, S, pg8::EpiBf16<0>{fm.vT, MTOT}); });
    GBAR();
    DUP(15, mla_norm2_fast(c, fm, j, GW_NOW(), NGW_NOW(), LANE_NOW()));
    GBAR();
    DUP(5, attn_prompt_fast(fm.qf, fm.knb, fm.kpb, fm.vT, fm.aob, lds));
    __syncthreads();
    DUP(4, mla_sample_decode(c, fm, fm.qs, fm.opart, fm.lpart, j, lds));
    GBAR();
    DUP(16, mla_sample_combine(c, fm, fm.opart, fm.lpart, j, lds));
    GBAR();
    { pg8::Order<> S; S.init(MP / 256, MS / 256, 4, D, KS_1K, gridDim.x, blockIdx.x);
      pg8::gemm_phase(lds, pg8::Gemm{fm.aob, fm.wot, D, D, 0}, S, pg8::EpiAccF32{c.x, D, f.slab, MP / 256, MS / 256, KS_1K}); }
    if (PROBE_DUP & (1 << 27)) { GBAR(); pg8::Order<> S; S.init(MP / 256, MS / 256, 4, D, KS_1K, gridDim.x, blockIdx.x);
      pg8::gemm_phase(lds, pg8::Gemm{fm.aob, fm.wot, D, D, 0}, S, pg8::EpiAccF32{c.hmid, D, f.slab + (size_t)16 * 16 * 65536, MP / 256, MS / 256, KS_1K}); }
    GBAR();
}

template <int L>
__device__ __forceinline__ void layer_ffn_fast(const Ctx& c, const Fast& f, const XcdBarrier& bar, LDSP unsigned char* lds) {
    using namespace cfg;
    norm_rows_bf16(c.x, c.in[I_NFFN] + L * D, f.xnb, f.slab, (L % 3 == 2) ? KS_MB : KS_1K, GW_NOW(), NGW_NOW(), LANE_NOW());
    GBAR();
    DUP(0, { pg8::Order<> S; S.init(MP / 256, MS / 256, FFN / 256, D, 1, gridDim.x, blockIdx.x);
      pg8::gemm_phase(lds, pg8::Gemm{f.xnb, f.w1t + (size_t)L * FFN * D, D, D, 0}, S, pg8::EpiBf16<3>{f.hmidb, FFN}); });
    GBAR();
    { pg8::Order<> S; S.init(MP / 256, MS / 256, D / 256, FFN, (L == DEPTH - 1) ? 1 : KS_FFN, gridDim.x, blockIdx.x);
      pg8::gemm_phase(lds, pg8::Gemm{f.hmidb, f.w2t + (size_t)L * D * FFN, FFN, FFN, 0}, S, pg8::EpiAccF32{c.x, D, f.slab, MP / 256, MS / 256, (L == DEPTH - 1) ? 1 : KS_FFN}); }
    if (PROBE_DUP & (1 << 25)) { GBAR(); pg8::Order<> S; S.init(MP / 256, MS / 256, D / 256, FFN, (L == DEPTH - 1) ? 1 : KS_FFN, gridDim.x, blockIdx.x);
      pg8::gemm_phase(lds, pg8::Gemm{f.hmidb, f.w2t + (size_t)L * D * FFN, FFN, FFN, 0}, S, pg8::EpiAccF32{c.hmid, D, f.slab + (size_t)16 * 16 * 65536, MP / 256, MS / 256, (L == DEPTH - 1) ? 1 : KS_FFN}); }
    GBAR();
}

__global__ void __launch_bounds__(512, 2) mega10(MegaArgs a) {
    LDSP unsigned char* lds = (LDSP unsigned char*)dynlds;
    if (threadIdx.x < 4) ((LDSP unsigned*)(lds + LDS_XB))[threadIdx.x] = 0u;
    __syncthreads();
    XcdBarrier bar = xcd_barrier_post(a.bar, (volatile LAS unsigned*)(lds + LDS_XB));
    const Ctx& c = a.c; const Fast& f = a.f; const FastMla& fm = a.fm; const FastRw& fr = a.fr; const FastMb& fb = a.fb;
    using namespace cfg;
    DUP(10, {
        LDSP float* scr = (LDSP float*)(lds + LDS_STAGE) + (tid_now() >> 6) * (64 * 33);
        for (int l = 0; l < DEPTH; ++l) {
            tr_weight(c.in[I_FW1] + (size_t)l * D * FFN, D, FFN, FFN, f.w1t + (size_t)l * FFN * D, nullptr, scr, GW_NOW(), NGW_NOW(), LANE_NOW());
            tr_weight(c.in[I_FW2] + (size_t)l * FFN * D, FFN, D, D, f.w2t + (size_t)l * D * FFN, nullptr, scr, GW_NOW(), NGW_NOW(), LANE_NOW());
        }
        tr_weight(c.in[I_MWIN], D, MLA_IN, 1024, fm.wint, nullptr, scr, GW_NOW(), NGW_NOW(), LANE_NOW());
        tr_weight(c.in[I_WUQ], QL, MH * QD, MH * QD, fm.wuqt, nullptr, scr, GW_NOW(), NGW_NOW(), LANE_NOW());
        tr_weight(c.in[I_WUK], KVL, MH * NOPE, MH * NOPE, fm.wukvt, nullptr, scr, GW_NOW(), NGW_NOW(), LANE_NOW());
        tr_weight(c.in[I_WUV], KVL, MH * VD, MH * VD, fm.wukvt + (size_t)1024 * KVL, nullptr, scr, GW_NOW(), NGW_NOW(), LANE_NOW());
        tr_weight(c.in[I_MWO], MH * VD, D, D, fm.wot, nullptr, scr, GW_NOW(), NGW_NOW(), LANE_NOW());
        for (int j = 0; j < N_RWKV; ++j) {
            bf16_t* wt = fr.wrkvt + (size_t)j * 4096 * D;
            for (int p = 0; p < 3; ++p) tr_weight(c.in[I_WRKV] + ((size_t)j * 3 + p) * D * D, D, D, D, wt + (size_t)p * D * D, nullptr, scr, GW_NOW(), NGW_NOW(), LANE_NOW());
            tr_weight(c.in[I_W1] + (size_t)j * D * RW_DL, D, RW_DL, 256, wt + (size_t)3072 * D, nullptr, scr, GW_NOW(), NGW_NOW(), LANE_NOW());
            tr_weight(c.in[I_A1] + (size_t)j * D * RW_AL, D, RW_AL, 256, wt + (size_t)3328 * D, nullptr, scr, GW_NOW(), NGW_NOW(), LANE_NOW());
            tr_weight(c.in[I_G1] + (size_t)j * D * RW_GL, D, RW_GL, 256, wt + (size_t)3584 * D, nullptr, scr, GW_NOW(), NGW_NOW(), LANE_NOW());
            tr_weight(j > 0 ? c.in[I_V1] + (size_t)(j - 1) * D * RW_VL : c.in[I_W1], D, j > 0 ? RW_VL : 0, 256, wt + (size_t)3840 * D, nullptr, scr, GW_NOW(), NGW_NOW(), LANE_NOW());
            tr_weight(c.in[I_RWO] + (size_t)j * D * D, D, D, D, fr.wot + (size_t)j * D * D, nullptr, scr, GW_NOW(), NGW_NOW(), LANE_NOW());
            rw_build_lorat(c, fr.lorat + (size_t)j * 4096 * 384, j, GTID_NOW(), GSZ_NOW());
        }
        tr_weight(c.in[I_BWIN], D, MB_IN, 5376, fb.wbint, nullptr, scr, GW_NOW(), NGW_NOW(), LANE_NOW());
        tr_weight(c.in[I_BWO], MB_INNER, D, D, fb.wbot, nullptr, scr, GW_NOW(), NGW_NOW(), LANE_NOW());
        ph_copy_x(c, 0, GTID_NOW(), GSZ_NOW());
    });
    GBAR();
    layer_rwkv_fast<0>(c, f, fr, bar, lds); layer_ffn_fast<0>(c, f, bar, lds);
    layer_mla_fast(c, f, fm, bar, lds); layer_ffn_fast<1>(c, f, bar, lds);
    layer_mamba_fast(c, f, fb, bar, lds); layer_ffn_fast<2>(c, f, bar, lds);
    layer_rwkv_fast<3>(c, f, fr, bar, lds); layer_ffn_fast<3>(c, f, bar, lds);
}

extern "C" void kernel_launch(void* const* d_in, const int* in_sizes, int n_in, void* d_out, int out_size, void* d_ws, size_t ws_size, hipStream_t stream) {
    using namespace cfg;
    MegaArgs a{};
    size_t used = setup_ctx(a.c, d_in, d_out, d_ws);
    { Bump b{(char*)d_ws, (size_t)((char*)a.c.xm[0] - (char*)d_ws)}; FastRw& r = a.fr;
      r.xm = (bf16_t*)b.f((size_t)6 * MTOT * D / 2); r.rkv = (bf16_t*)b.f((size_t)MTOT * 3072 / 2); r.hb = (bf16_t*)b.f((size_t)MTOT * 384 / 2); r.lu = (bf16_t*)b.f((size_t)MTOT * 4096 / 2);
      r.ops = b.f((size_t)MTOT * RHEADS * RW_REC + 4096); r.yo = (bf16_t*)b.f((size_t)MTOT * D / 2); r.vf = a.c.vf;
      if (b.off > (size_t)((char*)a.c.hmid - (char*)d_ws) + (size_t)MTOT * FFN * 4) { fprintf(stderr, "RWKV overlay too large\n"); return; } }
    { Bump b{(char*)d_ws, used};
      a.f.xnb = (bf16_t*)b.f((size_t)MTOT * D / 2); a.f.hmidb = (bf16_t*)b.f((size_t)MTOT * FFN / 2);
      a.f.w1t = (bf16_t*)b.f((size_t)DEPTH * FFN * D / 2); a.f.w2t = (bf16_t*)b.f((size_t)DEPTH * FFN * D / 2); a.f.slab = b.f((size_t)2 * 16 * 16 * 65536);
      FastMla& m = a.fm;
      m.mh = b.f((size_t)MTOT * 1024); m.qan = (bf16_t*)b.f((size_t)MTOT * QL / 2); m.cb = (bf16_t*)b.f((size_t)MTOT * KVL / 2); m.kpb = (bf16_t*)b.f((size_t)MTOT * ROPE / 2);
      m.qraw = (bf16_t*)b.f((size_t)MTOT * 1536 / 2); m.kvraw = (bf16_t*)b.f((size_t)MTOT * 2048 / 2); m.qf = (bf16_t*)b.f((size_t)MTOT * 1536 / 2); m.knb = (bf16_t*)b.f((size_t)MTOT * 1024 / 2);
      m.aob = (bf16_t*)b.f((size_t)MTOT * 1024 / 2); m.vT = (bf16_t*)b.f((size_t)MTOT * 1024 / 2); m.qs = (bf16_t*)b.f((size_t)MS * 1536 / 2);
      m.opart = b.f((size_t)2 * DB * 128 * 256); m.lpart = b.f((size_t)2 * DB * 128);
      m.wint = (bf16_t*)b.f((size_t)1024 * 1024 / 2); m.wuqt = (bf16_t*)b.f((size_t)1536 * 512 / 2); m.wukvt = (bf16_t*)b.f((size_t)2048 * 256 / 2); m.wot = (bf16_t*)b.f((size_t)1024 * 1024 / 2);
      { FastMb& q = a.fb; q.zb = (bf16_t*)b.f((size_t)MTOT * 2048 / 2); q.xbcr = (bf16_t*)b.f((size_t)MTOT * 3072 / 2); q.dtraw = b.f((size_t)MTOT * 32); q.xbcb = (bf16_t*)b.f((size_t)MTOT * 3072 / 2);
        q.dt = b.f((size_t)MTOT * 32); q.y = a.c.my; q.yzn = (bf16_t*)b.f((size_t)MTOT * 2048 / 2); q.wbint = (bf16_t*)b.f((size_t)5376 * 1024 / 2); q.wbot = (bf16_t*)b.f((size_t)1024 * 2048 / 2); }
      a.fr.wrkvt = (bf16_t*)b.f((size_t)N_RWKV * 4096 * D / 2); a.fr.lorat = (bf16_t*)b.f((size_t)N_RWKV * 4096 * 384 / 2); a.fr.wot = (bf16_t*)b.f((size_t)N_RWKV * D * D / 2);
      used = b.off; }
    if (used > ws_size || n_in != 51) { fprintf(stderr, "workspace too small: need %zu have %zu (n_in %d)\n", used, ws_size, n_in); return; }
    a.bar = (unsigned*)d_ws;
    static int grid = 0;
    if (!grid) {
        int dev = 0, cus = 0, per_cu = 0;
        (void)hipGetDevice(&dev); (void)hipDeviceGetAttribute(&cus, hipDeviceAttributeMultiprocessorCount, dev);
        if (hipFuncSetAttribute((const void*)mega10, hipFuncAttributeMaxDynamicSharedMemorySize, LDS_BYTES) != hipSuccess) { fprintf(stderr, "hipFuncSetAttribute failed\n"); grid = -1; return; }
        (void)hipOccupancyMaxActiveBlocksPerMultiprocessor(&per_cu, (const void*)mega10, 512, LDS_BYTES);
        (void)hipGetLastError();
        grid = per_cu >= 1 ? (cus < 256 ? cus : 256) : -1;
    }
    if (grid <= 0) { fprintf(stderr, "kernel does not fit one workgroup per CU\n"); return; }
    (void)hipMemsetAsync(a.bar, 0, XCD_BAR_WORDS * sizeof(unsigned), stream);
    hipLaunchKernelGGL(mega10, dim3(grid), dim3(512), LDS_BYTES, stream, a);
}
```

Before: 8.685 ms.

## Rework MLA decode weight staging, Q layout, head rotation and SSD dt scan

Several unrelated changes at once. The MLA sample decode now stores the sampled Q in a fragment-friendly tiled layout, so loads no longer need lane masking (a zeroed pad region is read instead). It prefetches the per-head up-projection weights through registers rather than global-to-LDS loads, rotates the starting head per block to spread weight reads across blocks, uses nontemporal loads for the KV cache pages and replaces a full syncthreads with a lighter barrier. The Mamba SSD chunk loop now does the dt prefix scan redundantly in every wave, removing two block barriers per chunk. A table-driven, double-buffered weight-transpose job runner is also added. Together these add register pressure and extra indexing complexity in exchange for fewer barriers and more overlap.

```diff
diff --git a/kernel.hip b/kernel.hip
--- a/kernel.hip
+++ b/kernel.hip
@@ -694,6 +694,19 @@
     for (int o = 1; o < 64; o <<= 1) v += __shfl_xor(v, o);
     return v;
 }
+__device__ __forceinline__ void red16x4(float& a, float& b, float& c, float& d) {
+    asm volatile("s_nop 1\n"
+        "v_add_f32_dpp %0, %0, %0 quad_perm:[1,0,3,2] row_mask:0xf bank_mask:0xf\n" "v_add_f32_dpp %1, %1, %1 quad_perm:[1,0,3,2] row_mask:0xf bank_mask:0xf\n"
+        "v_add_f32_dpp %2, %2, %2 quad_perm:[1,0,3,2] row_mask:0xf bank_mask:0xf\n" "v_add_f32_dpp %3, %3, %3 quad_perm:[1,0,3,2] row_mask:0xf bank_mask:0xf\n"
+        "v_add_f32_dpp %0, %0, %0 quad_perm:[2,3,0,1] row_mask:0xf bank_mask:0xf\n" "v_add_f32_dpp %1, %1, %1 quad_perm:[2,3,0,1] row_mask:0xf bank_mask:0xf\n"
+        "v_add_f32_dpp %2, %2, %2 quad_perm:[2,3,0,1] row_mask:0xf bank_mask:0xf\n" "v_add_f32_dpp %3, %3, %3 quad_perm:[2,3,0,1] row_mask:0xf bank_mask:0xf\n"
+        "v_add_f32_dpp %0, %0, %0 row_ror:4 row_mask:0xf bank_mask:0xf\n" "v_add_f32_dpp %1, %1, %1 row_ror:4 row_mask:0xf bank_mask:0xf\n"
+        "v_add_f32_dpp %2, %2, %2 row_ror:4 row_mask:0xf bank_mask:0xf\n" "v_add_f32_dpp %3, %3, %3 row_ror:4 row_mask:0xf bank_mask:0xf\n"
+        "v_add_f32_dpp %0, %0, %0 row_ror:8 row_mask:0xf bank_mask:0xf\n" "v_add_f32_dpp %1, %1, %1 row_ror:8 row_mask:0xf bank_mask:0xf\n"
+        "v_add_f32_dpp %2, %2, %2 row_ror:8 row_mask:0xf bank_mask:0xf\n" "v_add_f32_dpp %3, %3, %3 row_ror:8 row_mask:0xf bank_mask:0xf\n"
+        "s_nop 1"
+        : "+v"(a), "+v"(b), "+v"(c), "+v"(d));
+}
 __device__ __forceinline__ void tr_item(const float* __restrict__ W, int ldw, int K, bf16_t* WT, int nvalid, const float* __restrict__ kscale, LDSP float* scr, int item, int nblk, int lane) {
     const int kb = item / nblk, nb = item % nblk, k0 = 64 * kb, n0 = 32 * nb;
     const bool ok = n0 < nvalid;
@@ -712,6 +725,53 @@
 __device__ __forceinline__ void tr_weight(const float* W, int K, int N, int npad, bf16_t* WT, const float* kscale, LDSP float* scr, int gw, int ngw, int lane) {
     const int nblk = npad / 32, items = (K / 64) * nblk;
     for (int it = gw; it < items; it += ngw) tr_item(W, N, K, WT, N, kscale, scr, it, nblk, lane);
+}
+constexpr int TRJ_W = 12;
+struct TrTab { LDSP int* t; int n; int total; };
+__device__ __forceinline__ void trj_put(TrTab& tb, const float* W, int K, int N, int npad, bf16_t* WT) {
+    LDSP int* e = tb.t + tb.n * TRJ_W; const unsigned long long w = (unsigned long long)(size_t)W, o = (unsigned long long)(size_t)WT;
+    const int nblk = npad / 32, items = (K / 64) * nblk;
+    e[0] = (int)(unsigned)w; e[1] = (int)(unsigned)(w >> 32); e[2] = (int)(unsigned)o; e[3] = (int)(unsigned)(o >> 32); e[4] = N; e[5] = K; e[6] = N; e[7] = nblk; e[8] = tb.total; e[9] = tb.total + items;
+    tb.total += items; ++tb.n;
+}
+struct TrCur { bf16_t* wt; int K, k0, n0; };
+__device__ __forceinline__ bool trj_issue(LDSP const int* tab, int njobs, int idx, int& j, pg8::f32x4 (&v)[8], TrCur& t, int lane) {
+    while (j < njobs && idx >= __builtin_amdgcn_readfirstlane(tab[j * TRJ_W + 9])) ++j;
+    if (j >= njobs) return false;
+    LDSP const int* e = tab + j * TRJ_W;
+    const unsigned wl = __builtin_amdgcn_readfirstlane(e[0]), wh = __builtin_amdgcn_readfirstlane(e[1]), ol = __builtin_amdgcn_readfirstlane(e[2]), oh = __builtin_amdgcn_readfirstlane(e[3]);
+    const int ldw = __builtin_amdgcn_readfirstlane(e[4]), K = __builtin_amdgcn_readfirstlane(e[5]), nvalid = __builtin_amdgcn_readfirstlane(e[6]), nblk = __builtin_amdgcn_readfirstlane(e[7]), it = idx - __builtin_amdgcn_readfirstlane(e[8]);
+    const float* W = (const float*)(size_t)(((unsigned long long)wh << 32) | wl);
+    const int kb = it / nblk, nb = it - kb * nblk, k0 = 64 * kb, n0 = 32 * nb;
+    t.wt = (bf16_t*)(size_t)(((unsigned long long)oh << 32) | ol); t.K = K; t.k0 = k0; t.n0 = n0;
+    const bool ok = n0 < nvalid;
+#pragma unroll
+    for (int i = 0; i < 8; ++i) { const int kk = 8 * i + (lane >> 3), nn = 4 * (lane & 7); v[i] = ok ? *(const pg8::f32x4*)(W + (size_t)(k0 + kk) * ldw + n0 + nn) : (pg8::f32x4){0.f, 0.f, 0.f, 0.f}; }
+    return true;
+}
+__device__ __forceinline__ void trj_finish(const pg8::f32x4 (&v)[8], const TrCur& t, LDSP float* scr, int lane) {
+#pragma unroll
+    for (int i = 0; i < 8; ++i) { const int kk = 8 * i + (lane >> 3), nn = 4 * (lane & 7);
+        scr[kk * 33 + nn] = v[i][0]; scr[kk * 33 + nn + 1] = v[i][1]; scr[kk * 33 + nn + 2] = v[i][2]; scr[kk * 33 + nn + 3] = v[i][3]; }
+    asm volatile("s_waitcnt lgkmcnt(0)" ::: "memory");
+    const int c = lane & 7;
+#pragma unroll
+    for (int j = 0; j < 4; ++j) { const int n = (lane >> 3) + 8 * j; const LDSP float* s = scr + (8 * c) * 33 + n;
+        pg8::u32x4 o; o.x = pk2bf(s[0 * 33], s[1 * 33]); o.y = pk2bf(s[2 * 33], s[3 * 33]); o.z = pk2bf(s[4 * 33], s[5 * 33]); o.w = pk2bf(s[6 * 33], s[7 * 33]);
+        *(pg8::u32x4*)(t.wt + (size_t)(t.n0 + n) * t.K + t.k0 + 8 * c) = o; }
+    asm volatile("s_waitcnt lgkmcnt(0)" ::: "memory");
+}
+__device__ __forceinline__ void trj_run(LDSP const int* tab, int njobs, int total, LDSP float* scr, int gw, int ngw, int lane) {
+    int j = 0; pg8::f32x4 va[8], vb[8]; TrCur ta, tb;
+    int idx = gw;
+    bool have = idx < total && trj_issue(tab, njobs, idx, j, va, ta, lane);
+    while (have) {
+        idx += ngw; const bool hb = idx < total && trj_issue(tab, njobs, idx, j, vb, tb, lane);
+        trj_finish(va, ta, scr, lane);
+        if (!hb) break;
+        idx += ngw; have = idx < total && trj_issue(tab, njobs, idx, j, va, ta, lane);
+        trj_finish(vb, tb, scr, lane);
+    }
 }
 __device__ __forceinline__ pg8::f32x4 slab_sum(const float* __restrict__ slab, int ksplit, int m, int q, int lane) {
     using namespace cfg; const int rs = m - MP, pms = rs >> 8, row = rs & 255;
@@ -813,8 +873,8 @@
               w[i] = pk2bf(a * QSC, b * QSC); qo32[16 * qt + 2 * i] = a; qo32[16 * qt + 2 * i + 1] = b;
               w2[i] = pk2bf(a * QSC * c.in[I_KNN][j * NOPE + 16 * qt + 2 * i], b * QSC * c.in[I_KNN][j * NOPE + 16 * qt + 2 * i + 1]); }
           *(pg8::u32x4*)(qo + 16 * qt) = (pg8::u32x4){w[0], w[1], w[2], w[3]}; *(pg8::u32x4*)(qo + 16 * qt + 8) = (pg8::u32x4){w[4], w[5], w[6], w[7]};
-          if (m >= MP) { bf16_t* q2 = fm.qs + (size_t)(m - MP) * (MH * QD) + hd * QD;
-              *(pg8::u32x4*)(q2 + 16 * qt) = (pg8::u32x4){w2[0], w2[1], w2[2], w2[3]}; *(pg8::u32x4*)(q2 + 16 * qt + 8) = (pg8::u32x4){w2[4], w2[5], w2[6], w2[7]}; } }
+          if (m >= MP) { bf16_t* q2 = fm.qs + ((size_t)(((m - MP) >> 3) * MH + hd) * 6 + qt) * 128 + ((m - MP) & 7) * 8;
+              *(pg8::u32x4*)(q2) = (pg8::u32x4){w2[0], w2[1], w2[4], w2[5]}; *(pg8::u32x4*)(q2 + 64) = (pg8::u32x4){w2[2], w2[3], w2[6], w2[7]}; } }
         float r8[8]; s = 0.f;
         { const pg8::u32x4 a = *(const pg8::u32x4*)(qr + NOPE + 8 * qt); const unsigned w[4] = {a.x, a.y, a.z, a.w};
 #pragma unroll
@@ -831,7 +891,7 @@
 #pragma unroll
           for (int i = 0; i < 4; ++i) w[i] = pk2bf(o8[2 * i] * QSC, o8[2 * i + 1] * QSC);
           *(pg8::u32x4*)(qo + NOPE + 8 * qt) = (pg8::u32x4){w[0], w[1], w[2], w[3]};
-          if (m >= MP) *(pg8::u32x4*)(fm.qs + (size_t)(m - MP) * (MH * QD) + hd * QD + NOPE + 8 * qt) = (pg8::u32x4){w[0], w[1], w[2], w[3]}; }
+          if (m >= MP) *(pg8::u32x4*)(fm.qs + ((size_t)(((m - MP) >> 3) * MH + hd) * 6 + 4 + (qt >> 1)) * 128 + (qt & 1) * 64 + ((m - MP) & 7) * 8) = (pg8::u32x4){w[0], w[1], w[2], w[3]}; }
         const bf16_t* kr = fm.kvraw + (size_t)m * 2048 + hd * NOPE; s = 0.f;
         { const pg8::u32x4 a = *(const pg8::u32x4*)(kr + 16 * qt), b = *(const pg8::u32x4*)(kr + 16 * qt + 8); const unsigned w[8] = {a.x, a.y, a.z, a.w, b.x, b.y, b.z, b.w};
 #pragma unroll
@@ -997,28 +1057,31 @@
     sd_pv_core(G, D0, D1, lds, w, lane, l31, h5); asm volatile("" :: "v"(D0), "v"(D1));
 #endif
 }
-#define SD_WLOAD(h, buf) do { if (w >= 4) { const char* wsrc_ = (const char*)(fm.wukvt + (size_t)(h) * NOPE * KVL); int ln_ = lane; asm volatile("" : "+v"(ln_)); _Pragma("unroll") for (int k = 0; k < 8; ++k) { \
+__device__ __forceinline__ void sd_glds16(const void* gsrc, unsigned lds_dst) {
+    unsigned keep;
+    asm volatile("s_mov_b32 %0, m0\n\ts_mov_b32 m0, %2\n\ts_nop 0\n\tglobal_load_lds_dwordx4 %1, off\n\ts_mov_b32 m0, %0" : "=&s"(keep) : "v"(gsrc), "s"(lds_dst) : "memory");
+}
+#define SD_WLOAD(h, buf) do { if (w >= 4) { const char* wsrc_ = (const char*)(fm.wukvt + (size_t)(h) * NOPE * KVL); int ln_ = lane; asm volatile("" : "+v"(ln_)); \
+        const unsigned ldsb_ = __builtin_amdgcn_readfirstlane((unsigned)(size_t)(lds + SD_WBUF + (buf) * SD_WBUF_SZ)) + (unsigned)(8 * (w - 4)) * 1040u; \
+        _Pragma("unroll") for (int k = 0; k < 8; ++k) { \
         const unsigned voff_ = (unsigned)(((8 * (w - 4) + k) + 32 * (ln_ >> 5)) * KVL + (ln_ & 31) * 8) * 2u; \
-        __builtin_amdgcn_global_load_lds((const unsigned*)(wsrc_ + voff_), (LDSP unsigned*)(lds + SD_WBUF + (buf) * SD_WBUF_SZ + (8 * (w - 4) + k) * 1040), 16, 0, 0); } } } while (0)
-template <int G>
-__device__ __forceinline__ void sd_group(const FastMla& fm, const bf16_t* __restrict__ qs, const int s, LDSP unsigned char* lds, const int w, const int lane, const int l31_, const int h5_, const int kb, const int dh,
-                                         const bf16x8v (&cfr)[16], const bf16x8v (&kpfr)[2], bf16x8v (&qn)[2], bf16x8v (&qp)[2], f32x16_t (&O)[4], f32x16_t& Lacc, const float B2) {
+        sd_glds16(wsrc_ + voff_, ldsb_ + (unsigned)k * 1040u); } } } while (0)
+template <int G, bool DOPV = true>
+__device__ __forceinline__ void sd_group(const FastMla& fm, const bf16_t* __restrict__ qs, const int s, LDSP unsigned char* lds, const int w, const int lane, const int l31_, const int h5_, const int kb, const int dh, const int rot,
+                                         const bf16x8v (&cfr)[16], const bf16x8v (&kpfr)[2], pg8::u32x4 (&wr)[4], f32x16_t (&O)[4], f32x16_t& Lacc, const float B2) {
     using namespace cfg;
         _Pragma("unroll 1") for (int hh = 0; hh < 4; ++hh) {
-            const int h = 4 * G + hh;
+            const int h = (4 * G + hh + rot) & (MH - 1);
             int lane_ = lane; asm volatile("" : "+v"(lane_)); const int l31 = lane_ & 31, h5 = lane_ >> 5;
-            if (h + 1 < MH) SD_WLOAD(h + 1, (h + 1) & 1);
-#if defined(PROBE_DUP) && (PROBE_DUP & (1 << 22))
-            if (h + 1 < MH) SD_WLOAD(h + 1, (h + 1) & 1);
-#endif
-            const bf16x8v qn0 = qn[0], qn1 = qn[1], qp0 = qp[0], qp1 = qp[1];
-            { const int hn = (h + 1) & (MH - 1); const bf16_t* qrow = qs + ((size_t)(s * DS + (l31 & 7)) * MH + hn) * QD;
-#pragma unroll
-              for (int s_ = 0; s_ < 2; ++s_) { const int d0 = 32 * dh + 16 * s_ + 4 * h5; pg8::u32x2 a = *(const pg8::u32x2*)(qrow + d0), b = *(const pg8::u32x2*)(qrow + d0 + 8);
-                  if (l31 >= 8) { a = (pg8::u32x2){0u, 0u}; b = a; }
-                  qn[s_] = __builtin_bit_cast(bf16x8v, (pg8::u32x4){a.x, a.y, b.x, b.y});
-                  pg8::u32x4 e = *(const pg8::u32x4*)(qrow + NOPE + 16 * s_ + 8 * h5); if (l31 >= 8) e = (pg8::u32x4){0u, 0u, 0u, 0u};
-                  qp[s_] = __builtin_bit_cast(bf16x8v, e); } }
+            { LDSP unsigned char* wdst = lds + SD_WBUF + ((h + 1) & 1) * SD_WBUF_SZ + (2 * w + h5) * 1040 + l31 * 16;
+              *(LDSP pg8::u32x4*)(wdst) = wr[0]; *(LDSP pg8::u32x4*)(wdst + 16640) = wr[1]; *(LDSP pg8::u32x4*)(wdst + 512) = wr[2]; *(LDSP pg8::u32x4*)(wdst + 17152) = wr[3]; }
+            const char* qb = (const char*)qs + (size_t)(s * MH + h) * 1536;
+            const unsigned zoff = (unsigned)((DB * MH - (s * MH + h)) * 1536);
+            const unsigned qlo = l31 < 8 ? (unsigned)(h5 * 128 + l31 * 16) : zoff;
+            const bf16x8v qn0 = *(const bf16x8v*)(qb + dh * 512 + qlo), qn1 = *(const bf16x8v*)(qb + dh * 512 + 256 + qlo), qp0 = *(const bf16x8v*)(qb + 1024 + qlo), qp1 = *(const bf16x8v*)(qb + 1280 + qlo);
+            { const char* wsrc = (const char*)(fm.wukvt + (size_t)((h + 2) & (MH - 1)) * NOPE * KVL) + (unsigned)(64 * w + lane_) * 16u;
+#pragma unroll
+              for (int k = 0; k < 4; ++k) wr[k] = *(const pg8::u32x4*)(wsrc + k * 8192); }
             f32x16_t KN;
 #pragma unroll
             for (int r = 0; r < 16; ++r) KN[r] = 0.f;
@@ -1031,6 +1094,12 @@
               for (int s_ = 0; s_ < 16; ++s_) { const bf16x8v a = *(const LDSP bf16x8v*)(wb + 32 * s_); KN = MFMA32(a, cfr[s_], KN); if ((s_ & 3) == 3) __builtin_amdgcn_sched_barrier(0); }
 #pragma unroll
               for (int r = 0; r < 16; ++r) KN[r] *= 0.5f; }
+#endif
+#if defined(PROBE_DUP) && (PROBE_DUP & (1 << 23))
+            _Pragma("unroll 1") for (int rep_ = 0; rep_ < 2; ++rep_) {
+            asm volatile("" : "+v"(KN));
+#else
+            {
 #endif
             float ssq = 0.f;
 #pragma unroll
@@ -1045,8 +1114,9 @@
                 S = MFMA32(s_ == 0 ? qn0 : qn1, kf, S); }
             LDSP float* xch = (LDSP float*)(lds + SD_XCH + (h & 1) * SD_XCH_SZ) + kb * 320;
             if (dh == 1) { xch[lane_] = S[0]; xch[64 + lane_] = S[1]; xch[128 + lane_] = S[2]; xch[192 + lane_] = S[3]; xch[256 + lane_] = ssq; }
-            asm volatile("s_waitcnt vmcnt(0)" ::: "memory");
-            __syncthreads();
+            asm volatile("s_waitcnt lgkmcnt(0)" ::: "memory");
+            __builtin_amdgcn_s_barrier();
+            asm volatile("" ::: "memory");
             if (dh == 0) {
                 const float rstd = __builtin_amdgcn_rsqf((ssq + xch[256 + lane_]) * (1.0f / NOPE) + NORM_EPS);
                 f32x16_t T;
@@ -1059,35 +1129,38 @@
                 for (int q = 0; q < 4; ++q) prow[q * (SD_PROW / 2)] = (bf16_t)(pk2bf(exp2f(T[q] - B2), 0.f) & 0xffffu);
             }
             }
-        }
-        if (G > 0) sd_pv(G > 0 ? G - 1 : 0, O[G > 0 ? G - 1 : 0], Lacc, lds, w, lane, l31_, h5_);
+            }
+        }
+        if (G > 0 && DOPV) sd_pv(G > 0 ? G - 1 : 0, O[G > 0 ? G - 1 : 0], Lacc, lds, w, lane, l31_, h5_);
 }
 
 __device__ __forceinline__ void mla_sample_decode(const Ctx& c, const FastMla& fm, const bf16_t* __restrict__ qs, float* opart, float* lpart, int j, LDSP unsigned char* lds) {
     using namespace cfg;
     const int tid = (int)tid_now(), tid_ = tid, w = __builtin_amdgcn_readfirstlane(tid >> 6), lane = tid & 63, l31 = lane & 31, h5 = lane >> 5, kb = w & 3, dh = w >> 2;
     const float* ckv = c.in[I_CKV] + (size_t)j * NPOOL * PAGE * KVL; const float* kpe = c.in[I_KPE] + (size_t)j * NPOOL * PAGE * ROPE;
-    const float B2 = mla_b2_bound(c, j, lane);
+    const float B2 = __builtin_bit_cast(float, __builtin_amdgcn_readfirstlane(__builtin_bit_cast(int, mla_b2_bound(c, j, lane))));
     for (int it = blockIdx.x; it < DB * 2; it += gridDim.x) {
-        const int s = it >> 1, hf = it & 1;
+        const int s = it >> 1, hf = it & 1, rot = 2 * ((blockIdx.x >> 3) & 7);
         f32x16_t O[4], Lacc;
 #pragma unroll
         for (int r = 0; r < 16; ++r) { O[0][r] = 0.f; O[1][r] = 0.f; O[2][r] = 0.f; O[3][r] = 0.f; Lacc[r] = 0.f; }
-        bf16x8v qn[2], qp[2];
-        { const bf16_t* qrow = qs + ((size_t)(s * DS + (l31 & 7)) * MH + 0) * QD;
-#pragma unroll
-          for (int s_ = 0; s_ < 2; ++s_) { const int d0 = 32 * dh + 16 * s_ + 4 * h5; pg8::u32x2 a = *(const pg8::u32x2*)(qrow + d0), b = *(const pg8::u32x2*)(qrow + d0 + 8);
-              if (l31 >= 8) { a = (pg8::u32x2){0u, 0u}; b = a; }
-              qn[s_] = __builtin_bit_cast(bf16x8v, (pg8::u32x4){a.x, a.y, b.x, b.y});
-              pg8::u32x4 e = *(const pg8::u32x4*)(qrow + NOPE + 16 * s_ + 8 * h5); if (l31 >= 8) e = (pg8::u32x4){0u, 0u, 0u, 0u};
-              qp[s_] = __builtin_bit_cast(bf16x8v, e); } }
+        pg8::u32x4 wr[4];
+        __syncthreads();
+        {
+            int t_ = tid_; asm volatile("" : "+v"(t_));
+            const char* wsrc = (const char*)(fm.wukvt + (size_t)rot * NOPE * KVL); const unsigned vo = (unsigned)t_ * 16u; LDSP unsigned char* wdst = lds + SD_WBUF + (t_ >> 5) * 1040 + (t_ & 31) * 16;
+            pg8::u32x4 t0 = *(const pg8::u32x4*)(wsrc + vo), t1 = *(const pg8::u32x4*)(wsrc + 8192 + vo), t2 = *(const pg8::u32x4*)(wsrc + 16384 + vo), t3 = *(const pg8::u32x4*)(wsrc + 24576 + vo);
+            *(LDSP pg8::u32x4*)(wdst) = t0; *(LDSP pg8::u32x4*)(wdst + 16640) = t1; *(LDSP pg8::u32x4*)(wdst + 512) = t2; *(LDSP pg8::u32x4*)(wdst + 17152) = t3;
+#pragma unroll
+            for (int k = 0; k < 4; ++k) wr[k] = *(const pg8::u32x4*)(wsrc + NOPE * KVL * 2 + k * 8192 + vo);
+        }
         for (int pi = 0; pi < NPAGES / 2; ++pi) {
             const int pg = __builtin_amdgcn_readfirstlane(c.page_table[s * NPAGES + hf * (NPAGES / 2) + pi]);
             __syncthreads();
             { const char* src = (const char*)(ckv + (size_t)pg * PAGE * KVL); int tid = tid_; asm volatile("" : "+v"(tid));
               pg8::f32x4 v[16];
 #pragma unroll
-              for (int k = 0; k < 16; ++k) v[k] = *(const pg8::f32x4*)(src + (size_t)k * 8192 + (unsigned)tid * 16u);
+              for (int k = 0; k < 16; ++k) v[k] = __builtin_nontemporal_load((const pg8::f32x4*)(src + (size_t)k * 8192 + (unsigned)tid * 16u));
 #pragma unroll
               for (int k = 0; k < 16; ++k) { pg8::u32x2 o; o.x = pk2bf(v[k][0], v[k][1]); o.y = pk2bf(v[k][2], v[k][3]);
                   *(LDSP pg8::u32x2*)(lds + SD_CIMG + ((tid >> 6) + 8 * k) * SD_CROW + (tid & 63) * 8) = o; } }
@@ -1100,7 +1173,6 @@
               for (int k = 0; k < 16; ++k) { pg8::u32x2 o; o.x = pk2bf(v[k][0], v[k][1]); o.y = pk2bf(v[k][2], v[k][3]);
                   *(LDSP pg8::u32x2*)(lds + SD_CIMG + ((tid >> 6) + 8 * k) * SD_CROW + (tid & 63) * 8) = o; } }
 #endif
-            SD_WLOAD(0, 0);
             bf16x8v kpfr[2];
             if (dh == 0) {
 #pragma unroll
@@ -1112,10 +1184,17 @@
             bf16x8v cfr[16];
 #pragma unroll
             for (int s_ = 0; s_ < 16; ++s_) cfr[s_] = *(const LDSP bf16x8v*)(lds + SD_CIMG + (32 * kb + l31) * SD_CROW + (16 * s_ + 8 * h5) * 2);
-            sd_group<0>(fm, qs, s, lds, w, lane, l31, h5, kb, dh, cfr, kpfr, qn, qp, O, Lacc, B2);
-            sd_group<1>(fm, qs, s, lds, w, lane, l31, h5, kb, dh, cfr, kpfr, qn, qp, O, Lacc, B2);
-            sd_group<2>(fm, qs, s, lds, w, lane, l31, h5, kb, dh, cfr, kpfr, qn, qp, O, Lacc, B2);
-            sd_group<3>(fm, qs, s, lds, w, lane, l31, h5, kb, dh, cfr, kpfr, qn, qp, O, Lacc, B2);
+            sd_group<0>(fm, qs, s, lds, w, lane, l31, h5, kb, dh, rot, cfr, kpfr, wr, O, Lacc, B2);
+            sd_group<1>(fm, qs, s, lds, w, lane, l31, h5, kb, dh, rot, cfr, kpfr, wr, O, Lacc, B2);
+            sd_group<2>(fm, qs, s, lds, w, lane, l31, h5, kb, dh, rot, cfr, kpfr, wr, O, Lacc, B2);
+            sd_group<3>(fm, qs, s, lds, w, lane, l31, h5, kb, dh, rot, cfr, kpfr, wr, O, Lacc, B2);
+#if defined(PROBE_DUP) && (PROBE_DUP & (1 << 29))
+            __syncthreads();
+            sd_group<0, false>(fm, qs, s, lds, w, lane, l31, h5, kb, dh, rot, cfr, kpfr, wr, O, Lacc, B2);
+            sd_group<1, false>(fm, qs, s, lds, w, lane, l31, h5, kb, dh, rot, cfr, kpfr, wr, O, Lacc, B2);
+            sd_group<2, false>(fm, qs, s, lds, w, lane, l31, h5, kb, dh, rot, cfr, kpfr, wr, O, Lacc, B2);
+            sd_group<3, false>(fm, qs, s, lds, w, lane, l31, h5, kb, dh, rot, cfr, kpfr, wr, O, Lacc, B2);
+#endif
             __syncthreads();
             sd_pv(3, O[3], Lacc, lds, w, lane, l31, h5);
         }
@@ -1123,7 +1202,7 @@
 #pragma unroll
         for (int g = 0; g < 4; ++g)
 #pragma unroll
-            for (int r = 0; r < 16; ++r) op[(size_t)(32 * g + (r & 3) + 8 * (r >> 2) + 4 * h5) * KVL + 32 * w + l31] = O[g][r];
+            for (int r = 0; r < 16; ++r) op[(size_t)((((4 * g + (r >> 2) + rot) & (MH - 1)) << 3) + (r & 3) + 4 * h5) * KVL + 32 * w + l31] = O[g][r];
         __syncthreads();
         LDSP float* ltab = (LDSP float*)(lds + SD_XCH);
         if (l31 < 4) {
@@ -1131,10 +1210,11 @@
             for (int r = 0; r < 16; ++r) ltab[w * 128 + l31 * 32 + (r & 3) + 8 * (r >> 2) + 4 * h5] = Lacc[r];
         }
         __syncthreads();
-        if (tid < 128) { float a = 0.f;
-#pragma unroll
-            for (int ww = 0; ww < 8; ++ww) a += ltab[ww * 128 + tid];
-            lpart[(size_t)it * 128 + tid] = a; }
+        { const int t2 = (int)tid_now();
+        if (t2 < 128) { float a = 0.f;
+#pragma unroll
+            for (int ww = 0; ww < 8; ++ww) a += ltab[ww * 128 + t2];
+            lpart[(size_t)it * 128 + ((((t2 >> 3) + rot) & (MH - 1)) << 3) + (t2 & 7)] = a; } }
         }
     }
 }
@@ -1185,6 +1265,7 @@
         asm volatile("s_waitcnt lgkmcnt(0)" ::: "memory");
     }
 }
+
 struct FastRw {
     bf16_t* xm;
     bf16_t* rkv;
@@ -1363,19 +1444,6 @@
     return (rdl(x, 0) + rdl(x, 16)) + (rdl(x, 32) + rdl(x, 48));
 }
 
-__device__ __forceinline__ void red16x4(float& a, float& b, float& c, float& d) {
-    asm volatile("s_nop 1\n"
-        "v_add_f32_dpp %0, %0, %0 quad_perm:[1,0,3,2] row_mask:0xf bank_mask:0xf\n" "v_add_f32_dpp %1, %1, %1 quad_perm:[1,0,3,2] row_mask:0xf bank_mask:0xf\n"
-        "v_add_f32_dpp %2, %2, %2 quad_perm:[1,0,3,2] row_mask:0xf bank_mask:0xf\n" "v_add_f32_dpp %3, %3, %3 quad_perm:[1,0,3,2] row_mask:0xf bank_mask:0xf\n"
-        "v_add_f32_dpp %0, %0, %0 quad_perm:[2,3,0,1] row_mask:0xf bank_mask:0xf\n" "v_add_f32_dpp %1, %1, %1 quad_perm:[2,3,0,1] row_mask:0xf bank_mask:0xf\n"
-        "v_add_f32_dpp %2, %2, %2 quad_perm:[2,3,0,1] row_mask:0xf bank_mask:0xf\n" "v_add_f32_dpp %3, %3, %3 quad_perm:[2,3,0,1] row_mask:0xf bank_mask:0xf\n"
-        "v_add_f32_dpp %0, %0, %0 row_ror:4 row_mask:0xf bank_mask:0xf\n" "v_add_f32_dpp %1, %1, %1 row_ror:4 row_mask:0xf bank_mask:0xf\n"
-        "v_add_f32_dpp %2, %2, %2 row_ror:4 row_mask:0xf bank_mask:0xf\n" "v_add_f32_dpp %3, %3, %3 row_ror:4 row_mask:0xf bank_mask:0xf\n"
-        "v_add_f32_dpp %0, %0, %0 row_ror:8 row_mask:0xf bank_mask:0xf\n" "v_add_f32_dpp %1, %1, %1 row_ror:8 row_mask:0xf bank_mask:0xf\n"
-        "v_add_f32_dpp %2, %2, %2 row_ror:8 row_mask:0xf bank_mask:0xf\n" "v_add_f32_dpp %3, %3, %3 row_ror:8 row_mask:0xf bank_mask:0xf\n"
-        "s_nop 1"
-        : "+v"(a), "+v"(b), "+v"(c), "+v"(d));
-}
 struct RwOp { pg8::f32x4 A, WR, W, B, K; pg8::f32x2 V2, SC; };
 __device__ __forceinline__ void rw_ldop(RwOp& o, const LDSP unsigned char* rec, int cs, int rp) {
     o.A = *(const LDSP pg8::f32x4*)(rec + cs * 16); o.WR = *(const LDSP pg8::f32x4*)(rec + 256 + cs * 16); o.W = *(const LDSP pg8::f32x4*)(rec + 512 + cs * 16);
@@ -1596,12 +1664,12 @@
         f32x16_t H;
 #pragma unroll
         for (int r = 0; r < 16; ++r) H[r] = 0.f;
-        pg8::u32x4 nx[2], nB[4], nC[4]; float ndt = 0.f;
+        pg8::u32x4 nx[2], nB[4], nC[4]; float ndt0 = 0.f, ndt1 = 0.f;
 #define SS_LOAD(ck_) do { const size_t mm_ = (size_t)b * SEQ + 128 * (ck_); int tq_ = tid; asm volatile("" : "+v"(tq_)); \
             _Pragma("unroll") for (int q = 0; q < 2; ++q) { const int ci = tq_ + 512 * q; nx[q] = *(const pg8::u32x4*)(fb.xbcb + (mm_ + (ci >> 3)) * MB_CD + hd * MB_HEAD + (ci & 7) * 8); } \
             _Pragma("unroll") for (int q = 0; q < 4; ++q) { const int ci = tq_ + 512 * q; const bf16_t* rowp = fb.xbcb + (mm_ + (ci >> 4)) * MB_CD + MB_INNER + g * MB_STATE + (ci & 15) * 8; \
                 nB[q] = *(const pg8::u32x4*)rowp; nC[q] = *(const pg8::u32x4*)(rowp + MB_GN); } \
-            if (tq_ < 128) ndt = fb.dt[(mm_ + tq_) * MB_HEADS + hd]; } while (0)
+            ndt0 = fb.dt[(mm_ + 2 * (tq_ & 63)) * MB_HEADS + hd]; ndt1 = fb.dt[(mm_ + 2 * (tq_ & 63) + 1) * MB_HEADS + hd]; } while (0)
         SS_LOAD(0);
         for (int ck = 0; ck < SEQ / 128; ++ck) {
             const size_t m0 = (size_t)b * SEQ + 128 * ck;
@@ -1614,22 +1682,20 @@
             for (int q = 0; q < 4; ++q) { const int ci = tl + 512 * q;
                 *(LDSP pg8::u32x4*)(lds + SS_BIM + (ci >> 4) * SS_BR + (ci & 15) * 16) = nB[q];
                 *(LDSP pg8::u32x4*)(lds + SS_CIM + (ci >> 4) * SS_BR + (ci & 15) * 16) = nC[q]; }
-            if (tl < 128) { tab[128 + tl] = ndt; tab[384 + tl] = ndt * Ah; }
+            float alast;
+            { const float v0 = ndt0 * Ah, v1 = ndt1 * Ah; float sacc = v0 + v1;
+#pragma unroll
+              for (int o = 1; o < 64; o <<= 1) { const float u = __shfl_up(sacc, o); if (lane >= o) sacc += u; }
+              tab[2 * lane] = sacc - v1; tab[2 * lane + 1] = sacc; tab[128 + 2 * lane] = ndt0; tab[128 + 2 * lane + 1] = ndt1;
+              alast = __int_as_float(__builtin_amdgcn_readlane(__float_as_int(sacc), 63)); }
             if (ck + 1 < SEQ / 128) SS_LOAD(ck + 1);
-            __syncthreads();
-            if (w == 0) {
-                const float v0 = tab[384 + 2 * lane], v1 = tab[384 + 2 * lane + 1]; float s = v0 + v1;
-#pragma unroll
-                for (int o = 1; o < 64; o <<= 1) { const float u = __shfl_up(s, o); if (lane >= o) s += u; }
-                tab[2 * lane] = s - v1; tab[2 * lane + 1] = s;
-            }
-            __syncthreads();
-            const float alast = tab[127];
+            asm volatile("s_waitcnt lgkmcnt(0)" ::: "memory");
 #pragma unroll
             for (int q = 0; q < 2; ++q) { const int ci = tl + 512 * q, row = ci >> 3; const float sc = __expf(alast - tab[row]) * tab[128 + row]; const unsigned xw[4] = {xr[q].x, xr[q].y, xr[q].z, xr[q].w}; unsigned ow[4];
 #pragma unroll
                 for (int e = 0; e < 4; ++e) ow[e] = pk2bf(__uint_as_float(xw[e] << 16) * sc, __uint_as_float(xw[e] & 0xffff0000u) * sc);
                 *(LDSP pg8::u32x2*)(lds + SS_XSM + row * SS_XR + (ci & 7) * 16) = (pg8::u32x2){ow[0], ow[1]}; *(LDSP pg8::u32x2*)(lds + SS_XSM + row * SS_XR + (ci & 7) * 16 + 8) = (pg8::u32x2){ow[2], ow[3]}; }
+            __syncthreads();
             { int ln = lane; asm volatile("" : "+v"(ln)); const int a31 = ln & 31, a5 = ln >> 5;
               for (int tt = w; tt < 10; tt += 8) {
                 int ib = tt < 1 ? 0 : (tt < 3 ? 1 : (tt < 6 ? 2 : 3)); const int jb = tt - (ib * (ib + 1)) / 2;
@@ -2087,6 +2153,7 @@
       pg8::gemm_phase(lds, pg8::Gemm{fm.wukvt + (size_t)1024 * KVL, fm.cb, KVL, KVL, 0}, S, pg8::EpiBf16<0>{fm.vT, MTOT}); });
     GBAR();
     DUP(15, mla_norm2_fast(c, fm, j, GW_NOW(), NGW_NOW(), LANE_NOW()));
+    { const unsigned t_ = (unsigned)GTID_NOW(); if (t_ < 96) *(pg8::u32x4*)(fm.qs + (size_t)MS * 1536 + t_ * 8) = (pg8::u32x4){0u, 0u, 0u, 0u}; }
     GBAR();
     DUP(5, attn_prompt_fast(fm.qf, fm.knb, fm.kpb, fm.vT, fm.aob, lds));
     __syncthreads();
@@ -2169,7 +2236,7 @@
       FastMla& m = a.fm;
       m.mh = b.f((size_t)MTOT * 1024); m.qan = (bf16_t*)b.f((size_t)MTOT * QL / 2); m.cb = (bf16_t*)b.f((size_t)MTOT * KVL / 2); m.kpb = (bf16_t*)b.f((size_t)MTOT * ROPE / 2);
       m.qraw = (bf16_t*)b.f((size_t)MTOT * 1536 / 2); m.kvraw = (bf16_t*)b.f((size_t)MTOT * 2048 / 2); m.qf = (bf16_t*)b.f((size_t)MTOT * 1536 / 2); m.knb = (bf16_t*)b.f((size_t)MTOT * 1024 / 2);
-      m.aob = (bf16_t*)b.f((size_t)MTOT * 1024 / 2); m.vT = (bf16_t*)b.f((size_t)MTOT * 1024 / 2); m.qs = (bf16_t*)b.f((size_t)MS * 1536 / 2);
+      m.aob = (bf16_t*)b.f((size_t)MTOT * 1024 / 2); m.vT = (bf16_t*)b.f((size_t)MTOT * 1024 / 2); m.qs = (bf16_t*)b.f((size_t)MS * 1536 / 2 + 1024);
       m.opart = b.f((size_t)2 * DB * 128 * 256); m.lpart = b.f((size_t)2 * DB * 128);
       m.wint = (bf16_t*)b.f((size_t)1024 * 1024 / 2); m.wuqt = (bf16_t*)b.f((size_t)1536 * 512 / 2); m.wukvt = (bf16_t*)b.f((size_t)2048 * 256 / 2); m.wot = (bf16_t*)b.f((size_t)1024 * 1024 / 2);
       { FastMb& q = a.fb; q.zb = (bf16_t*)b.f((size_t)MTOT * 2048 / 2); q.xbcr = (bf16_t*)b.f((size_t)MTOT * 3072 / 2); q.dtraw = b.f((size_t)MTOT * 32); q.xbcb = (bf16_t*)b.f((size_t)MTOT * 3072 / 2);
```

Result: faster. 8.438 ms (-2.8%).
